# Performance work log

Hardware: AMD Instinct MI355X
Metric: run time of the kernel (lower is better)

The kernel has to match this reference:

```python
"""Hybrid diffusion / flow-matching backbone: one inference step through DEPTH trunk layers.

Even layers: one combined input projection feeding two parallel head groups (A: grouped-query
attention with per-head RMS-normalised q/k and 2-D axial rotary positions; B: differential
attention), outputs concatenated into one output projection. Odd layers: bidirectional RWKV-7
time mixing (one scan per direction, separate decay / in-context-rate parameters, directions
summed). Every layer ends with a squared-ReLU MLP. Every sub-layer uses sandwich RMSNorm and
adaLN (shift, scale, gate from SiLU(cond) through a per-layer linear map); context tokens use the
learned constant c_ctx, latent tokens use the per-request c. Context tokens read only context
tokens and carry no position; latent tokens read all context tokens (cached) plus all latent tokens.

Inputs:
  x_prompt      (BATCH, SEQ, D_MODEL)             context tokens of new requests
  x_sample      (DEC_BATCH, DEC_SEQ, D_MODEL)     noisy latent tokens (grid width GRID_W)
  c             (DEC_BATCH, D_MODEL)              conditioning vectors of the denoising requests
  cache_k_gqa   (DEC_BATCH, N_ATTN_LAYERS, PAST_LEN, GQA_KV_HEADS, HEAD_DIM)
  cache_v_gqa   (DEC_BATCH, N_ATTN_LAYERS, PAST_LEN, GQA_KV_HEADS, HEAD_DIM)
  cache_k_diff  (DEC_BATCH, N_ATTN_LAYERS, PAST_LEN, DIFF_HEADS, 2, HEAD_DIM)
  cache_v_diff  (DEC_BATCH, N_ATTN_LAYERS, PAST_LEN, DIFF_HEADS, 2*HEAD_DIM)
  state_rwkv    (DEC_BATCH, N_RWKV_LAYERS, 2, RWKV_HEADS, HEAD_DIM, HEAD_DIM)  [fwd, bwd] final context states
  c_ctx (D_MODEL,) and the weights.
Outputs (tuple):
  y_prompt        (BATCH, SEQ, D_MODEL)
  y_sample        (DEC_BATCH, DEC_SEQ, D_MODEL)
  new_k_gqa       (BATCH, N_ATTN_LAYERS, SEQ, GQA_KV_HEADS, HEAD_DIM)
  new_v_gqa       (BATCH, N_ATTN_LAYERS, SEQ, GQA_KV_HEADS, HEAD_DIM)
  new_k_diff      (BATCH, N_ATTN_LAYERS, SEQ, DIFF_HEADS, 2, HEAD_DIM)
  new_v_diff      (BATCH, N_ATTN_LAYERS, SEQ, DIFF_HEADS, 2*HEAD_DIM)
  new_state_rwkv  (BATCH, N_RWKV_LAYERS, 2, RWKV_HEADS, HEAD_DIM, HEAD_DIM)
"""
import math
import jax, jax.numpy as jnp
from jax import lax

D_MODEL = 1024
BATCH = 32
SEQ = 256
DEPTH = 4
DEC_BATCH = 4
DEC_SEQ = 2048
PAST_LEN = 512

GRID_W = 64
HEAD_DIM = 64
AXIS_DIM = HEAD_DIM // 2
ROPE_THETA = 10000.0
QBLK = 128
GQA_HEADS = 8
GQA_KV_HEADS = 2
DIFF_HEADS = 4
RWKV_HEADS = D_MODEL // HEAD_DIM
DECAY_LORA = 64
AAA_LORA = 64
GATE_LORA = 128
D_FF = 4 * D_MODEL
N_ATTN_LAYERS = (DEPTH + 1) // 2
N_RWKV_LAYERS = DEPTH // 2
GQA_Q = GQA_HEADS * HEAD_DIM
GQA_KV = GQA_KV_HEADS * HEAD_DIM
DIFF_QK = DIFF_HEADS * 2 * HEAD_DIM
DIFF_V = DIFF_HEADS * 2 * HEAD_DIM
ATTN_IN = GQA_Q + 2 * GQA_KV + 2 * DIFF_QK + DIFF_V
ATTN_SPLITS = (GQA_Q, GQA_Q + GQA_KV, GQA_Q + 2 * GQA_KV, GQA_Q + 2 * GQA_KV + DIFF_QK, GQA_Q + 2 * GQA_KV + 2 * DIFF_QK)
MIX_WIDTH = GQA_Q + DIFF_V
NORM_EPS = 1e-6
LNX_EPS = 64e-5


F32 = jnp.float32


def rms_norm(x, g):
    xf = x.astype(F32)
    y = xf * lax.rsqrt(jnp.mean(xf * xf, axis=-1, keepdims=True) + NORM_EPS)
    return y.astype(x.dtype) * g


def adaln(cond, w, b):
    m = jax.nn.silu(cond) @ w + b
    return jnp.split(m[:, None, :], 6, axis=-1)


def axial_rope(rows):
    row = jnp.repeat(jnp.arange(rows), GRID_W).astype(F32)
    col = jnp.tile(jnp.arange(GRID_W), rows).astype(F32)
    inv = 1.0 / (ROPE_THETA ** (jnp.arange(0, AXIS_DIM, 2, dtype=F32) / AXIS_DIM))
    ar = row[:, None] * inv[None, :]
    ac = col[:, None] * inv[None, :]
    ang = jnp.concatenate([ar, ar, ac, ac], axis=-1)
    return jnp.cos(ang), jnp.sin(ang)


def apply_rope(x, cos, sin):
    bshape = (cos.shape[0],) + (1,) * (x.ndim - 3) + (HEAD_DIM,)
    xh = x.reshape(x.shape[:-1] + (2, 2, AXIS_DIM // 2))
    rot = jnp.stack([-xh[..., 1, :], xh[..., 0, :]], axis=-2).reshape(x.shape)
    return (x.astype(F32) * cos.reshape(bshape) + rot.astype(F32) * sin.reshape(bshape)).astype(x.dtype)


def sweep_query_blocks(fn, q):
    B, T = q.shape[:2]
    nb = T // QBLK
    qb = jnp.moveaxis(q.reshape((B, nb, QBLK) + q.shape[2:]), 1, 0)
    out = lax.map(fn, qb)
    return jnp.moveaxis(out, 0, 1).reshape((B, T) + out.shape[3:])


def gqa_attention(q, k, v):
    B, T = q.shape[:2]
    grp = GQA_HEADS // GQA_KV_HEADS
    qg = q.reshape(B, T, GQA_KV_HEADS, grp, HEAD_DIM)
    scale = HEAD_DIM ** -0.5

    def block(qb):
        s = jnp.einsum('bqhgd,bkhd->bhgqk', qb, k).astype(F32) * scale
        p = jax.nn.softmax(s, axis=-1).astype(v.dtype)
        return jnp.einsum('bhgqk,bkhd->bqhgd', p, v)

    return sweep_query_blocks(block, qg).reshape(B, T, GQA_Q)


def diff_attention(q, k, v, lam):
    scale = HEAD_DIM ** -0.5

    def block(qb):
        s = jnp.einsum('bqhcd,bkhcd->bhcqk', qb, k).astype(F32) * scale
        p = jax.nn.softmax(s, axis=-1)
        pd = (p[:, :, 0] - lam * p[:, :, 1]).astype(v.dtype)
        return jnp.einsum('bhqk,bkhe->bqhe', pd, v)

    return sweep_query_blocks(block, q)


def attn_mixer(h, p, lam_init, rope, ctx):
    w_in, w_out, qk_gain, lam_vec, subln_g = p
    B, T, _ = h.shape
    qa, ka, va, qb, kb, vb = jnp.split(h @ w_in, ATTN_SPLITS, axis=-1)
    qa = rms_norm(qa.reshape(B, T, GQA_HEADS, HEAD_DIM), qk_gain[0])
    ka = rms_norm(ka.reshape(B, T, GQA_KV_HEADS, HEAD_DIM), qk_gain[1])
    va = va.reshape(B, T, GQA_KV_HEADS, HEAD_DIM)
    qb = qb.reshape(B, T, DIFF_HEADS, 2, HEAD_DIM)
    kb = kb.reshape(B, T, DIFF_HEADS, 2, HEAD_DIM)
    vb = vb.reshape(B, T, DIFF_HEADS, 2 * HEAD_DIM)
    side = (ka, va, kb, vb)
    if rope is not None:
        cos, sin = rope
        qa, ka, qb, kb = (apply_rope(t, cos, sin) for t in (qa, ka, qb, kb))
    if ctx is not None:
        ka, va, kb, vb = (jnp.concatenate([cc, t], axis=1) for cc, t in zip(ctx, (ka, va, kb, vb)))
    oa = gqa_attention(qa, ka, va)
    lf = lam_vec.astype(F32)
    lam = jnp.exp(jnp.sum(lf[0] * lf[1])) - jnp.exp(jnp.sum(lf[2] * lf[3])) + lam_init
    ob = rms_norm(diff_attention(qb, kb, vb, lam), subln_g) * (1.0 - lam_init)
    out = jnp.concatenate([oa, ob.reshape(B, T, DIFF_V)], axis=-1) @ w_out
    return out, side


def token_shift_centred(h):
    hp = jnp.pad(h[:, :-1], ((0, 0), (1, 0), (0, 0)))
    hn = jnp.pad(h[:, 1:], ((0, 0), (0, 1), (0, 0)))
    return 0.5 * (hp + hn) - h


def wkv_scan(r, decay, k, v, kk, a, s0, reverse):
    seq = tuple(jnp.moveaxis(t.astype(F32), 1, 0) for t in (r, decay, k, v, kk, kk * a))

    def step(S, inp):
        r_t, w_t, k_t, v_t, kk_t, kka_t = inp
        sk = jnp.einsum('bhvk,bhk->bhv', S, kk_t)
        S = S * w_t[:, :, None, :] - sk[..., None] * kka_t[:, :, None, :] + v_t[..., None] * k_t[:, :, None, :]
        return S, jnp.einsum('bhvk,bhk->bhv', S, r_t)

    sf, ys = lax.scan(step, s0.astype(F32), seq, reverse=reverse)
    return jnp.moveaxis(ys, 0, 1), sf


def rwkv_mixer(h, p, s0):
    mu, w_rkv, w_o, w0, w1, w2, a0, a1, a2, g1, g2, kvec, lnx = p
    B, T, D = h.shape
    hs = (B, T, RWKV_HEADS, HEAD_DIM)
    xx = token_shift_centred(h)
    xr, xw, xk, xv, xa, xg = (h + xx * mu[n] for n in range(6))
    r = (xr @ w_rkv[0]).reshape(hs)
    k = (xk @ w_rkv[1]).reshape(hs)
    v = (xv @ w_rkv[2]).reshape(hs)
    g = jax.nn.sigmoid(xg @ g1) @ g2
    k_k, k_a, r_k = (kvec[n].reshape(RWKV_HEADS, HEAD_DIM) for n in range(3))
    kk = (k * k_k).astype(F32)
    kk = kk * lax.rsqrt(jnp.sum(kk * kk, axis=-1, keepdims=True) + 1e-12)
    ys, bonuses, finals = [], [], []
    for d in range(2):
        wlog = -jax.nn.softplus(-(w0[d] + jnp.tanh(xw @ w1[d]) @ w2[d])) - 0.5
        decay = jnp.exp(-jnp.exp(wlog.astype(F32))).reshape(hs)
        a = jax.nn.sigmoid(a0[d] + (xa @ a1[d]) @ a2[d]).reshape(hs)
        kd = k * (1.0 + (a - 1.0) * k_a)
        y, sf = wkv_scan(r, decay, kd, v, kk, a, s0[:, d], reverse=(d == 1))
        ys.append(y)
        bonuses.append(jnp.sum(r * kd * r_k, axis=-1, keepdims=True) * v)
        finals.append(sf)
    y = ys[0] + ys[1]
    mean = jnp.mean(y, axis=-1, keepdims=True)
    var = jnp.mean(jnp.square(y - mean), axis=-1, keepdims=True)
    y = (y - mean) * lax.rsqrt(var + LNX_EPS)
    y = y.astype(h.dtype) * lnx[0].reshape(RWKV_HEADS, HEAD_DIM) + lnx[1].reshape(RWKV_HEADS, HEAD_DIM)
    y = y + bonuses[0] + bonuses[1]
    out = (y.reshape(B, T, D) * g) @ w_o
    return out, jnp.stack(finals, axis=1).astype(h.dtype)


def trunk_layer(x, cond, w_ada, b_ada, gains, w1, w2, mix_fn):
    sh1, sc1, gt1, sh2, sc2, gt2 = adaln(cond, w_ada, b_ada)
    h = rms_norm(x, gains[0]) * (1.0 + sc1) + sh1
    m, side = mix_fn(h)
    x = x + gt1 * rms_norm(m, gains[1])
    h = rms_norm(x, gains[2]) * (1.0 + sc2) + sh2
    f = jnp.square(jax.nn.relu(h @ w1)) @ w2
    x = x + gt2 * rms_norm(f, gains[3])
    return x, side


def setup_inputs(seed: int = 0) -> dict:
    key = jax.random.key(seed)
    ks = iter(jax.random.split(key, 48))
    D = D_MODEL
    LA, LR = N_ATTN_LAYERS, N_RWKV_LAYERS

    def nrm(shape, scale):
        return scale * jax.random.normal(next(ks), shape, F32)

    def unif(shape, lo, hi):
        return jax.random.uniform(next(ks), shape, F32, lo, hi)

    kv_off = jnp.array([0.85, 1.0, 0.0], F32)[None, :, None]
    kv_sc = jnp.array([0.02, 0.02, 0.1], F32)[None, :, None]
    ln_off = jnp.array([1.0, 0.0], F32)[None, :, None]
    ln_sc = jnp.array([0.02, 0.01], F32)[None, :, None]
    return {
        'x_prompt': nrm((BATCH, SEQ, D), 1.0),
        'x_sample': nrm((DEC_BATCH, DEC_SEQ, D), 1.0),
        'c': nrm((DEC_BATCH, D), 1.0),
        'cache_k_gqa': nrm((DEC_BATCH, LA, PAST_LEN, GQA_KV_HEADS, HEAD_DIM), 1.0),
        'cache_v_gqa': nrm((DEC_BATCH, LA, PAST_LEN, GQA_KV_HEADS, HEAD_DIM), 1.0),
        'cache_k_diff': nrm((DEC_BATCH, LA, PAST_LEN, DIFF_HEADS, 2, HEAD_DIM), 1.0),
        'cache_v_diff': nrm((DEC_BATCH, LA, PAST_LEN, DIFF_HEADS, 2 * HEAD_DIM), 1.0),
        'state_rwkv': nrm((DEC_BATCH, LR, 2, RWKV_HEADS, HEAD_DIM, HEAD_DIM), 0.5),
        'c_ctx': nrm((D,), 1.0),
        'w_ada': nrm((DEPTH, D, 6 * D), 0.5 * D ** -0.5),
        'b_ada': nrm((DEPTH, 6 * D), 0.02),
        'norm_gains': 1.0 + nrm((DEPTH, 4, D), 0.02),
        'attn_w_in': nrm((LA, D, ATTN_IN), D ** -0.5),
        'attn_w_out': nrm((LA, MIX_WIDTH, D), MIX_WIDTH ** -0.5),
        'attn_qk_gain': 1.0 + nrm((LA, 2, HEAD_DIM), 0.02),
        'diff_lambda': nrm((LA, 4, HEAD_DIM), 0.1),
        'diff_subln': 1.0 + nrm((LA, 2 * HEAD_DIM), 0.02),
        'rwkv_mu': unif((LR, 6, D), 0.0, 1.0),
        'rwkv_w_rkv': nrm((LR, 3, D, D), D ** -0.5),
        'rwkv_w_o': nrm((LR, D, D), D ** -0.5),
        'rwkv_w0': unif((LR, 2, D), -5.0, 0.0),
        'rwkv_w1': nrm((LR, 2, D, DECAY_LORA), D ** -0.5),
        'rwkv_w2': nrm((LR, 2, DECAY_LORA, D), 0.1 * DECAY_LORA ** -0.5),
        'rwkv_a0': nrm((LR, 2, D), 0.1),
        'rwkv_a1': nrm((LR, 2, D, AAA_LORA), D ** -0.5),
        'rwkv_a2': nrm((LR, 2, AAA_LORA, D), 0.5 * AAA_LORA ** -0.5),
        'rwkv_g1': nrm((LR, D, GATE_LORA), D ** -0.5),
        'rwkv_g2': nrm((LR, GATE_LORA, D), GATE_LORA ** -0.5),
        'rwkv_kvec': kv_off + kv_sc * jax.random.normal(next(ks), (LR, 3, D), F32),
        'rwkv_lnx': ln_off + ln_sc * jax.random.normal(next(ks), (LR, 2, D), F32),
        'mlp_w1': nrm((DEPTH, D, D_FF), D ** -0.5),
        'mlp_w2': nrm((DEPTH, D_FF, D), D_FF ** -0.5),
    }


def reference(x_prompt, x_sample, c, cache_k_gqa, cache_v_gqa, cache_k_diff, cache_v_diff, state_rwkv,
              c_ctx, w_ada, b_ada, norm_gains, attn_w_in, attn_w_out, attn_qk_gain, diff_lambda, diff_subln,
              rwkv_mu, rwkv_w_rkv, rwkv_w_o, rwkv_w0, rwkv_w1, rwkv_w2, rwkv_a0, rwkv_a1, rwkv_a2,
              rwkv_g1, rwkv_g2, rwkv_kvec, rwkv_lnx, mlp_w1, mlp_w2):
    rows = x_sample.shape[1] // GRID_W
    rope = axial_rope(rows)
    ctx_cond = c_ctx[None, :]
    zero_state = jnp.zeros((x_prompt.shape[0], 2, RWKV_HEADS, HEAD_DIM, HEAD_DIM), x_prompt.dtype)
    xp, xs = x_prompt, x_sample
    kg, vg, kd, vd, st = [], [], [], [], []
    for i in range(DEPTH):
        j = i // 2
        lp = (w_ada[i], b_ada[i], norm_gains[i], mlp_w1[i], mlp_w2[i])
        if i % 2 == 0:
            lam_init = 0.8 - 0.6 * math.exp(-0.3 * i)
            ap = (attn_w_in[j], attn_w_out[j], attn_qk_gain[j], diff_lambda[j], diff_subln[j])
            xp, side = trunk_layer(xp, ctx_cond, *lp, lambda h: attn_mixer(h, ap, lam_init, None, None))
            kg.append(side[0]); vg.append(side[1]); kd.append(side[2]); vd.append(side[3])
            cached = (cache_k_gqa[:, j], cache_v_gqa[:, j], cache_k_diff[:, j], cache_v_diff[:, j])
            xs, _ = trunk_layer(xs, c, *lp, lambda h: attn_mixer(h, ap, lam_init, rope, cached))
        else:
            rp = (rwkv_mu[j], rwkv_w_rkv[j], rwkv_w_o[j], rwkv_w0[j], rwkv_w1[j], rwkv_w2[j],
                  rwkv_a0[j], rwkv_a1[j], rwkv_a2[j], rwkv_g1[j], rwkv_g2[j], rwkv_kvec[j], rwkv_lnx[j])
            xp, sf = trunk_layer(xp, ctx_cond, *lp, lambda h: rwkv_mixer(h, rp, zero_state))
            st.append(sf)
            s0 = state_rwkv[:, j]
            xs, _ = trunk_layer(xs, c, *lp, lambda h: rwkv_mixer(h, rp, s0))
    new_k_gqa = jnp.stack(kg, axis=1)
    new_v_gqa = jnp.stack(vg, axis=1)
    new_k_diff = jnp.stack(kd, axis=1)
    new_v_diff = jnp.stack(vd, axis=1)
    new_state_rwkv = jnp.stack(st, axis=1)
    return (xp, xs, new_k_gqa, new_v_gqa, new_k_diff, new_v_diff, new_state_rwkv)
```

## Files before the change

### kernel.hip

```cpp
#include <hip/hip_runtime.h>
#include <hip/hip_cooperative_groups.h>
#include <cstdio>
#include <cstdint>
namespace cg = cooperative_groups;
namespace pg8 {
#define PG8_LAS __attribute__((address_space(3)))
typedef unsigned short bf16_t;
typedef short bf16x8 __attribute__((ext_vector_type(8)));
typedef float f32x4 __attribute__((ext_vector_type(4)));
typedef unsigned u32x4 __attribute__((ext_vector_type(4)));
constexpr int BM = 256, BK = 64, HALF = 128, HTB = HALF * BK * 2  , STAGE_BYTES = 8 * HTB, NXCD = 8, WGM = 8;

__host__ __device__ __forceinline__ int lds_byte(int r, int c) { const int st = (r >> 4) * 2 + (c >> 5), rr = r & 15, cc = c & 31, ob = rr * 64 + cc * 2; return st * 1024 + (ob ^ (((ob >> 9) & 1) << 5)); }
__host__ __device__ __forceinline__ void stage_rc(int b, int& R, int& C) { const int st = b / 1024, sb = b % 1024, swz = sb ^ (((sb >> 9) & 1) << 5); R = (st >> 1) * 16 + swz / 64; C = (st & 1) * 32 + (swz % 64) / 2; }
__host__ __device__ __forceinline__ int perm32(int rho) { const int n = rho >> 4, i = rho & 15; return 8 * (i >> 2) + 4 * n + (i & 3); }

struct Unit { int pm, pn; };
struct Gemm { const bf16_t* A; const bf16_t* Bt; int M, N, K; };

struct StaticOrder {
    int nM, nN, nwg, G, c;
    __host__ __device__ void init(int M, int N, int G_, int c_) { nM = M / BM; nN = N / BM; nwg = nM * nN; G = G_; c = c_; }
    __host__ __device__ bool next(int i, Unit& u) const {
        const long L = (long)i * G + c; if (L >= nwg) return false;
        int wgid = (int)L; { const int q = nwg / NXCD, r = nwg % NXCD, xcd = wgid % NXCD, off = wgid / NXCD; wgid = (xcd < r ? xcd * (q + 1) : r * (q + 1) + (xcd - r) * q) + off; }
        const int nig = WGM * nN, gid = wgid / nig, fm = gid * WGM, gsz = (nM - fm) < WGM ? (nM - fm) : WGM;
        u.pm = fm + ((wgid % nig) % gsz); u.pn = (wgid % nig) / gsz; return true;
    }
    __device__ __forceinline__ void a_ready(const Unit&) const {}
    __device__ __forceinline__ void done(const Unit&) const {}
};


__device__ __forceinline__ unsigned cvt_pk_bf16(float lo, float hi) { unsigned r; asm volatile("v_cvt_pk_bf16_f32 %0, %1, %2" : "=v"(r) : "v"(lo), "v"(hi)); return r; }

template <int ACT> struct EpiBf16 {
    static constexpr bool PERM = true, AFTER_DRAIN = false;
    bf16_t* O0; int ld0; int nt0; bf16_t* O1; int ld1;
    __device__ __forceinline__ void operator()(const f32x4 (&acc)[2][2][4][2], const Unit& u, int wr, int wc, int fr, int fq) const {
        const int row0 = u.pm * BM + wr * 64 + fr;
        bf16_t* base; int ldc, colt;
        if (u.pn < nt0) { base = O0; ldc = ld0; colt = u.pn * BM; } else { base = O1; ldc = ld1; colt = (u.pn - nt0) * BM; }
        const int col0 = colt + wc * 32 + 8 * fq;
#pragma unroll
        for (int ai = 0; ai < 2; ++ai)
#pragma unroll
            for (int m = 0; m < 4; ++m) { bf16_t* rowp = base + (size_t)(row0 + ai * HALF + m * 16) * ldc + col0;
#pragma unroll
                for (int bj = 0; bj < 2; ++bj) { f32x4 v0 = acc[ai][bj][m][0], v1 = acc[ai][bj][m][1];
                    if (ACT == 2) {
#pragma unroll
                        for (int e = 0; e < 4; ++e) { float a = v0[e] > 0.f ? v0[e] : 0.f; v0[e] = a * a; float b = v1[e] > 0.f ? v1[e] : 0.f; v1[e] = b * b; } }
                    u32x4 w; w.x = cvt_pk_bf16(v0[0], v0[1]); w.y = cvt_pk_bf16(v0[2], v0[3]); w.z = cvt_pk_bf16(v1[0], v1[1]); w.w = cvt_pk_bf16(v1[2], v1[3]);
                    *(u32x4*)(rowp + bj * HALF) = w; } }
    }
    __device__ __forceinline__ void fused(f32x4 (&)[2][2][4][2], const Unit&, int, int, int, int, PG8_LAS unsigned char*, int, int) const {}
};


__device__ __forceinline__ float sig_f(float x) { return 1.0f / (1.0f + __expf(-x)); }
struct RkvOrder {
    int c;
    __device__ __forceinline__ bool next(int i, Unit& u) const {
        int L; if (c < 128) { if (i >= 2) return false; L = c * 2 + i; } else { if (i >= 4) return false; L = 256 + (c - 128) * 4 + i; }
        const int which = L >> 8, r = L & 255; u.pm = which * 64 + (r >> 2); u.pn = which * 4 + (r & 3); return true; }
    __device__ __forceinline__ void a_ready(const Unit&) const {}
    __device__ __forceinline__ void done(const Unit&) const {}
};
struct EpiRkv3 {
    static constexpr bool PERM = true, AFTER_DRAIN = false;
    bf16_t* RKV;
    __device__ __forceinline__ void operator()(const f32x4 (&acc)[2][2][4][2], const Unit& u, int wr, int wc, int fr, int fq) const {
        const int row0 = (u.pm & 63) * BM + wr * 64 + fr, col0 = u.pn * BM + wc * 32 + 8 * fq;
#pragma unroll
        for (int ai = 0; ai < 2; ++ai)
#pragma unroll
            for (int m = 0; m < 4; ++m) { bf16_t* rowp = RKV + (size_t)(row0 + ai * HALF + m * 16) * 3072 + col0;
#pragma unroll
                for (int bj = 0; bj < 2; ++bj) { const f32x4 v0 = acc[ai][bj][m][0], v1 = acc[ai][bj][m][1];
                    u32x4 w; w.x = cvt_pk_bf16(v0[0], v0[1]); w.y = cvt_pk_bf16(v0[2], v0[3]); w.z = cvt_pk_bf16(v1[0], v1[1]); w.w = cvt_pk_bf16(v1[2], v1[3]);
                    *(u32x4*)(rowp + bj * HALF) = w; } }
    }
};
struct EpiL1 {
    static constexpr bool PERM = true, AFTER_DRAIN = false;
    bf16_t* L1;
    __device__ __forceinline__ void operator()(const f32x4 (&acc)[2][2][4][2], const Unit& u, int wr, int wc, int fr, int fq) const {
        const int row0 = u.pm * BM + wr * 64 + fr, colt = u.pn * BM, col0 = colt + wc * 32 + 8 * fq;
#pragma unroll
        for (int ai = 0; ai < 2; ++ai)
#pragma unroll
            for (int m = 0; m < 4; ++m) { bf16_t* rowp = L1 + (size_t)(row0 + ai * HALF + m * 16) * 384 + col0;
#pragma unroll
                for (int bj = 0; bj < 2; ++bj) { f32x4 v0 = acc[ai][bj][m][0], v1 = acc[ai][bj][m][1];
                    const int cb = colt + bj * HALF;
                    if (cb >= 384) continue;
                    if (cb == 0) {
#pragma unroll
                        for (int e = 0; e < 4; ++e) { v0[e] = 1.0f - 2.0f / (1.0f + __expf(2.0f * v0[e])); v1[e] = 1.0f - 2.0f / (1.0f + __expf(2.0f * v1[e])); } }
                    else if (cb == 256) {
#pragma unroll
                        for (int e = 0; e < 4; ++e) { v0[e] = sig_f(v0[e]); v1[e] = sig_f(v1[e]); } }
                    u32x4 w; w.x = cvt_pk_bf16(v0[0], v0[1]); w.y = cvt_pk_bf16(v0[2], v0[3]); w.z = cvt_pk_bf16(v1[0], v1[1]); w.w = cvt_pk_bf16(v1[2], v1[3]);
                    *(u32x4*)(rowp + bj * HALF) = w; } }
    }
};
struct EpiLora2 {
    static constexpr bool PERM = true, AFTER_DRAIN = false;
    bf16_t* o4; size_t ostride; bf16_t* og; const float* a0; const float* w0;
    __device__ __forceinline__ void operator()(const f32x4 (&acc)[2][2][4][2], const Unit& u, int wr, int wc, int fr, int fq) const {
        const int row0 = u.pm * BM + wr * 64 + fr; const int blk = u.pn >> 2, colt = (u.pn & 3) * BM;
        bf16_t* base = (blk < 4) ? o4 + (size_t)blk * ostride : og;
        const float* bs = ((blk < 2) ? a0 : w0) + (blk & 1) * 1024;
        const int col0 = colt + wc * 32 + 8 * fq;
        const float sc = (blk >= 2) ? 0.8750387749719753f : 1.0f;
#pragma unroll
        for (int bj = 0; bj < 2; ++bj) {
            f32x4 b0 = (f32x4){0.f, 0.f, 0.f, 0.f}, b1 = b0;
            if (blk < 4) { b0 = *(const f32x4*)(bs + col0 + bj * HALF); b1 = *(const f32x4*)(bs + col0 + bj * HALF + 4); }
#pragma unroll
            for (int ai = 0; ai < 2; ++ai)
#pragma unroll
                for (int m = 0; m < 4; ++m) { bf16_t* rowp = base + (size_t)(row0 + ai * HALF + m * 16) * 1024 + col0;
                    f32x4 v0 = acc[ai][bj][m][0] + b0, v1 = acc[ai][bj][m][1] + b1;
                    if (blk < 4) {
#pragma unroll
                        for (int e = 0; e < 4; ++e) { v0[e] = sc * sig_f(v0[e]); v1[e] = sc * sig_f(v1[e]); } }
                    u32x4 w; w.x = cvt_pk_bf16(v0[0], v0[1]); w.y = cvt_pk_bf16(v0[2], v0[3]); w.z = cvt_pk_bf16(v1[0], v1[1]); w.w = cvt_pk_bf16(v1[2], v1[3]);
                    *(u32x4*)(rowp + bj * HALF) = w; } }
    }
};


template <class MP> struct EpiQkv {
    static constexpr bool PERM = true, AFTER_DRAIN = false;
    unsigned char* ws; float* out; const float* gain; const float* RC; const float* RS; int j;
    static constexpr size_t oQA = MP::oQA, oQB = MP::oQB, oKAP = MP::oKAP, oVAP = MP::oVAP, oKBP = MP::oKBP, oVBP = MP::oVBP, oKAS = MP::oKAS, oVAS = MP::oVAS, oKBS = MP::oKBS, oVBS = MP::oVBS;
    static constexpr size_t oKG = MP::oKG, oVG = MP::oVG, oKD = MP::oKD, oVD = MP::oVD;
    __device__ __forceinline__ void operator()(const f32x4 (&acc)[2][2][4][2], const Unit& u, int wr, int wc, int fr, int fq) const {
        const int ch = 4 * u.pn + wc; const bool smp = u.pm >= 32;
        const bool isq = (ch < 8) || (ch >= 12 && ch < 20), isk = (ch == 8 || ch == 9) || (ch >= 20 && ch < 28);
        const int dl = 8 * fq;
        const bool hi2 = (fq & 2) != 0;
        f32x4 g[2][2];
#pragma unroll
        for (int bj = 0; bj < 2; ++bj)
#pragma unroll
            for (int n = 0; n < 2; ++n) g[bj][n] = (ch < 10) ? *(const f32x4*)(gain + (ch < 8 ? 0 : 64) + bj * 32 + dl + 4 * n) : (f32x4){1.f, 1.f, 1.f, 1.f};
        constexpr float QS = 0.18033688011112042f;
#pragma unroll
        for (int ai = 0; ai < 2; ++ai)
#pragma unroll
            for (int m = 0; m < 4; ++m) {
                const int mrow = u.pm * BM + ai * HALF + wr * 64 + m * 16 + fr;
                const int b = smp ? ((mrow - 8192) >> 11) : (mrow >> 8), t = smp ? ((mrow - 8192) & 2047) : (mrow & 255);
                f32x4 v[2][2];
#pragma unroll
                for (int bj = 0; bj < 2; ++bj)
#pragma unroll
                    for (int n = 0; n < 2; ++n) v[bj][n] = acc[ai][bj][m][n];
                if (ch < 10) { float ss = 0.f;
#pragma unroll
                    for (int bj = 0; bj < 2; ++bj)
#pragma unroll
                        for (int n = 0; n < 2; ++n) ss += (v[bj][n][0] * v[bj][n][0] + v[bj][n][1] * v[bj][n][1]) + (v[bj][n][2] * v[bj][n][2] + v[bj][n][3] * v[bj][n][3]);
                    ss += __shfl_xor(ss, 16); ss += __shfl_xor(ss, 32);
                    const float ri = 1.0f / sqrtf(ss * (1.0f / 64.0f) + 1e-6f);
#pragma unroll
                    for (int bj = 0; bj < 2; ++bj)
#pragma unroll
                        for (int n = 0; n < 2; ++n) v[bj][n] = v[bj][n] * ri * g[bj][n]; }
                f32x4 vr[2][2];
#pragma unroll
                for (int bj = 0; bj < 2; ++bj)
#pragma unroll
                    for (int n = 0; n < 2; ++n) { vr[bj][n] = v[bj][n];
                        if (smp && (isq || isk)) { f32x4 p; p[0] = __shfl_xor(v[bj][n][0], 32); p[1] = __shfl_xor(v[bj][n][1], 32); p[2] = __shfl_xor(v[bj][n][2], 32); p[3] = __shfl_xor(v[bj][n][3], 32);
                            const f32x4 cs = *(const f32x4*)(RC + t * 64 + bj * 32 + dl + 4 * n), sn = *(const f32x4*)(RS + t * 64 + bj * 32 + dl + 4 * n);
                            const f32x4 rot = hi2 ? p : -p; vr[bj][n] = v[bj][n] * cs + rot * sn; } }
#define EQ_PK8(x0, x1) ((u32x4){cvt_pk_bf16((x0)[0], (x0)[1]), cvt_pk_bf16((x0)[2], (x0)[3]), cvt_pk_bf16((x1)[0], (x1)[1]), cvt_pk_bf16((x1)[2], (x1)[3])})
                const size_t srow = (size_t)(b * 2560 + 512 + t), prow = (size_t)((b * 2 + j) * 256 + t);
#pragma unroll
                for (int bj = 0; bj < 2; ++bj) {
                    const int f0 = bj * 32 + dl;
                    if (isq) { const f32x4 s0 = vr[bj][0] * QS, s1 = vr[bj][1] * QS; const size_t o = (ch < 8) ? oQA + ((size_t)mrow * 512 + ch * 64 + f0) * 2 : oQB + ((size_t)mrow * 512 + (ch - 12) * 64 + f0) * 2;
                        *(u32x4*)(ws + o) = EQ_PK8(s0, s1); }
                    else {
                        const bool gq = ch < 12, kk = isk;
                        const int e = gq ? ((ch & 1) * 64 + f0) : ((ch - (kk ? 20 : 28)) * 64 + f0); const int wdt = gq ? 128 : 512;
                        if (!smp) { const size_t of = (gq ? (kk ? oKG : oVG) : (kk ? oKD : oVD)) + prow * wdt + e; *(f32x4*)(out + of) = v[bj][0]; *(f32x4*)(out + of + 4) = v[bj][1];
                            const size_t o = (gq ? (kk ? oKAP : oVAP) : (kk ? oKBP : oVBP)) + ((size_t)mrow * wdt + e) * 2; *(u32x4*)(ws + o) = EQ_PK8(v[bj][0], v[bj][1]); }
                        else { const size_t o = (gq ? (kk ? oKAS : oVAS) : (kk ? oKBS : oVBS)) + (srow * wdt + e) * 2; *(u32x4*)(ws + o) = EQ_PK8(vr[bj][0], vr[bj][1]); } }
                }
#undef EQ_PK8
            }
    }
};

template <class Epi, class Sched, bool ALIGN_EPI = false, bool SP2 = false>
__device__ __forceinline__ void gemm_phase(PG8_LAS unsigned char* lds, const Gemm g, const Sched& S, const Epi& E, const int wave_index) {
    int lane_o; asm volatile("v_mbcnt_lo_u32_b32 %0, -1, 0\n\tv_mbcnt_hi_u32_b32 %0, -1, %0" : "=v"(lane_o));
    const int wid = wave_index, lane = lane_o, tid = wid * 64 + lane, wr = wid >> 2, wc = wid & 3, fr = lane & 15, fq = lane >> 4;
    const int K = g.K, nt = K / BK;
    unsigned voffA[2], voffB[2];
#pragma unroll
    for (int i = 0; i < 2; ++i) { int R, C; stage_rc(tid * 16 + i * 8192, R, C); const int Rb = Epi::PERM ? ((R & ~31) + perm32(R & 31)) : R;
        voffA[i] = (unsigned)(R * K + C) * 2u; voffB[i] = (unsigned)(Rb * K + C) * 2u; }
    const size_t kstep = (size_t)(BK * 2);
    const size_t hstep = (size_t)HALF * K * 2;
    const size_t tstep = 2 * hstep;
    const unsigned ldsw = (unsigned)wid * 1024u;
    const int aoff = lds_byte(wr * 64 + fr, fq * 8), boff = lds_byte(wc * 32 + fr, fq * 8);
#define PG8_SA(b, h) (((b) * 2 + (h)) * HTB)
#define PG8_SB(b, h) ((4 + (b) * 2 + (h)) * HTB)
#define PG8_STAGE(bufoff, gbase, voff) do { _Pragma("unroll") for (int _i = 0; _i < 2; ++_i) \
        __builtin_amdgcn_global_load_lds((const unsigned*)((const char*)(gbase) + (voff)[_i]), (PG8_LAS unsigned*)(lds + (bufoff) + ldsw + _i * 8192), 16, 0, 0); } while (0)
#define PG8_LDA(dst, b, h) do { _Pragma("unroll") for (int m = 0; m < 4; ++m) _Pragma("unroll") for (int k = 0; k < 2; ++k) dst[m][k] = *(const PG8_LAS bf16x8*)(lds + PG8_SA(b, h) + aoff + m * 2048 + k * 1024); } while (0)
#define PG8_LDB(dst, b, h) do { _Pragma("unroll") for (int n = 0; n < 2; ++n) _Pragma("unroll") for (int k = 0; k < 2; ++k) dst[n][k] = *(const PG8_LAS bf16x8*)(lds + PG8_SB(b, h) + boff + n * 2048 + k * 1024); } while (0)
#define PG8_MMA(ai, bj, At, Bt) do { __builtin_amdgcn_s_setprio(1); _Pragma("unroll") for (int m = 0; m < 4; ++m) _Pragma("unroll") for (int n = 0; n < 2; ++n) _Pragma("unroll") for (int k = 0; k < 2; ++k) \
        acc[ai][bj][m][n] = __builtin_amdgcn_mfma_f32_16x16x32_bf16(Bt[n][k], At[m][k], acc[ai][bj][m][n], 0, 0, 0); __builtin_amdgcn_s_setprio(0); } while (0)
#define PG8_WAIT_V(n) asm volatile("s_waitcnt vmcnt(" #n ")" ::: "memory")
#define PG8_WAIT_L(n) asm volatile("s_waitcnt lgkmcnt(" #n ")" ::: "memory")
#define PG8_BAR __builtin_amdgcn_s_barrier()
#define PG8_SCHED __builtin_amdgcn_sched_barrier(0)
    Unit cur, nxt; int ui = 0;
    if (!S.next(0, cur)) return;
    f32x4 acc[2][2][4][2];
#pragma unroll
    for (int a = 0; a < 2; ++a)
#pragma unroll
        for (int b = 0; b < 2; ++b)
#pragma unroll
            for (int m = 0; m < 4; ++m)
#pragma unroll
                for (int n = 0; n < 2; ++n) acc[a][b][m][n] = (f32x4){0.f, 0.f, 0.f, 0.f};
    bf16x8 At[4][2], B0[2][2], B1[2][2];
    const char* cA = (const char*)g.A + (size_t)cur.pm * tstep; const char* cB = (const char*)g.Bt + (size_t)cur.pn * tstep;
    S.a_ready(cur);
    if constexpr (SP2) {
        PG8_STAGE(PG8_SB(0, 0), cB, voffB); PG8_STAGE(PG8_SB(0, 1), cB + hstep, voffB); PG8_STAGE(PG8_SA(0, 0), cA, voffA); PG8_STAGE(PG8_SA(0, 1), cA + hstep, voffA);
        if (wr == 1) PG8_BAR;
        PG8_WAIT_V(2); PG8_BAR;
        PG8_STAGE(PG8_SB(1, 0), cB + kstep, voffB); PG8_STAGE(PG8_SA(1, 0), cA + kstep, voffA); PG8_STAGE(PG8_SB(1, 1), cB + hstep + kstep, voffB);
        PG8_WAIT_V(6); PG8_BAR;
    } else {
        PG8_STAGE(PG8_SB(0, 0), cB, voffB); PG8_STAGE(PG8_SA(0, 0), cA, voffA); PG8_STAGE(PG8_SB(0, 1), cB + hstep, voffB); PG8_STAGE(PG8_SA(0, 1), cA + hstep, voffA);
        if (wr == 1) PG8_BAR;
        PG8_WAIT_V(4); PG8_BAR;
        PG8_STAGE(PG8_SB(1, 0), cB + kstep, voffB); PG8_STAGE(PG8_SA(1, 0), cA + kstep, voffA); PG8_STAGE(PG8_SB(1, 1), cB + hstep + kstep, voffB);
        PG8_WAIT_V(6); PG8_BAR;
    }
    for (;;) {
        const bool has_next = S.next(ui + 1, nxt);
        const char* nA = has_next ? (const char*)g.A + (size_t)nxt.pm * tstep : cA; const char* nB = has_next ? (const char*)g.Bt + (size_t)nxt.pn * tstep : cB;
#pragma unroll 1
        for (int t = 0; t < nt; t += 2) {
            const bool last = (t == nt - 2);
            const char* a1 = cA + (size_t)(t + 1) * kstep;
            const char* a2 = last ? nA : cA + (size_t)(t + 2) * kstep; const char* b2 = last ? nB : cB + (size_t)(t + 2) * kstep;
            const char* a3 = a2 + kstep; const char* b3 = b2 + kstep;
            if (last && has_next) S.a_ready(nxt);
            if constexpr (SP2) {
            PG8_LDB(B0, 0, 0); PG8_LDB(B1, 0, 1); PG8_SCHED; PG8_LDA(At, 0, 0); PG8_STAGE(PG8_SA(1, 1), a1 + hstep, voffA);
            PG8_WAIT_V(8); PG8_WAIT_L(0); PG8_BAR; PG8_MMA(0, 0, At, B0); PG8_MMA(0, 1, At, B1); PG8_BAR; PG8_SCHED;
            PG8_LDA(At, 0, 1); PG8_STAGE(PG8_SB(0, 0), b2, voffB); PG8_STAGE(PG8_SB(0, 1), b2 + hstep, voffB); PG8_STAGE(PG8_SA(0, 0), a2, voffA);
            PG8_WAIT_V(8); PG8_WAIT_L(0); PG8_BAR; PG8_MMA(1, 0, At, B0); PG8_MMA(1, 1, At, B1); PG8_BAR; PG8_SCHED;
            PG8_LDB(B0, 1, 0); PG8_LDB(B1, 1, 1); PG8_SCHED; PG8_LDA(At, 1, 0); PG8_STAGE(PG8_SA(0, 1), a2 + hstep, voffA);
            PG8_WAIT_V(8); PG8_WAIT_L(0); PG8_BAR; PG8_MMA(0, 0, At, B0); PG8_MMA(0, 1, At, B1); PG8_BAR; PG8_SCHED;
            PG8_LDA(At, 1, 1); PG8_STAGE(PG8_SB(1, 0), b3, voffB); PG8_STAGE(PG8_SB(1, 1), b3 + hstep, voffB); PG8_STAGE(PG8_SA(1, 0), a3, voffA);
            PG8_WAIT_V(8); PG8_WAIT_L(0); PG8_BAR; PG8_MMA(1, 0, At, B0); PG8_MMA(1, 1, At, B1); PG8_BAR; PG8_SCHED;
            } else {
            PG8_LDB(B0, 0, 0); PG8_SCHED; PG8_LDA(At, 0, 0); PG8_STAGE(PG8_SA(1, 1), a1 + hstep, voffA);
            PG8_WAIT_L(8); PG8_BAR; PG8_WAIT_L(0); PG8_MMA(0, 0, At, B0); PG8_BAR; PG8_SCHED;
            PG8_LDB(B1, 0, 1); PG8_STAGE(PG8_SB(0, 0), b2, voffB);
            PG8_BAR; PG8_WAIT_L(0); PG8_MMA(0, 1, At, B1); PG8_BAR;
            PG8_LDA(At, 0, 1); PG8_STAGE(PG8_SA(0, 0), a2, voffA);
            PG8_BAR; PG8_WAIT_L(0); PG8_MMA(1, 0, At, B0); PG8_BAR; PG8_SCHED;
            PG8_STAGE(PG8_SB(0, 1), b2 + hstep, voffB);
            PG8_WAIT_V(6); PG8_BAR; PG8_MMA(1, 1, At, B1); PG8_BAR;
            PG8_LDB(B0, 1, 0); PG8_SCHED; PG8_LDA(At, 1, 0); PG8_STAGE(PG8_SA(0, 1), a2 + hstep, voffA);
            PG8_WAIT_L(8); PG8_BAR; PG8_WAIT_L(0); PG8_MMA(0, 0, At, B0); PG8_BAR; PG8_SCHED;
            PG8_LDB(B1, 1, 1); PG8_STAGE(PG8_SB(1, 0), b3, voffB);
            PG8_BAR; PG8_WAIT_L(0); PG8_MMA(0, 1, At, B1); PG8_BAR;
            PG8_LDA(At, 1, 1); PG8_STAGE(PG8_SA(1, 0), a3, voffA);
            PG8_BAR; PG8_WAIT_L(0); PG8_MMA(1, 0, At, B0); PG8_BAR; PG8_SCHED;
            PG8_STAGE(PG8_SB(1, 1), b3 + hstep, voffB);
            PG8_WAIT_V(6); PG8_BAR; PG8_MMA(1, 1, At, B1); PG8_BAR;
            }
        }
        if constexpr (ALIGN_EPI) { if (wr == 0) PG8_BAR; }
        if constexpr (!Epi::AFTER_DRAIN) { E(acc, cur, wr, wc, fr, fq); S.done(cur); }
        if (!has_next) break;
#pragma unroll
        for (int a = 0; a < 2; ++a)
#pragma unroll
            for (int b = 0; b < 2; ++b)
#pragma unroll
                for (int m = 0; m < 4; ++m)
#pragma unroll
                    for (int n = 0; n < 2; ++n) acc[a][b][m][n] = (f32x4){0.f, 0.f, 0.f, 0.f};
        cur = nxt; cA = nA; cB = nB; ++ui;
        if constexpr (ALIGN_EPI) { if (wr == 1) PG8_BAR; }
    }
    PG8_WAIT_V(0);
    if constexpr (!ALIGN_EPI) { if (wr == 0) PG8_BAR; }
    PG8_BAR;
    if constexpr (Epi::AFTER_DRAIN) { E.fused(acc, cur, wr, wc, fr, fq, lds, wid, lane); S.done(cur); }
#undef PG8_SA
#undef PG8_SB
#undef PG8_STAGE
#undef PG8_LDA
#undef PG8_LDB
#undef PG8_MMA
#undef PG8_WAIT_V
#undef PG8_WAIT_L
#undef PG8_BAR
#undef PG8_SCHED
}
}

#define GAS __attribute__((address_space(1)))
#define LAS __attribute__((address_space(3)))
typedef unsigned short bf16;
typedef unsigned v4u __attribute__((ext_vector_type(4)));
typedef unsigned v2u __attribute__((ext_vector_type(2)));
typedef float f32x4 __attribute__((ext_vector_type(4)));
#define LDS_WAIT() asm volatile("s_waitcnt lgkmcnt(0)" ::: "memory")

#ifndef MK_N_LAUNCHES
#define MK_N_LAUNCHES 1
#endif
#ifndef MK_CG_BARRIER
#define MK_CG_BARRIER 0
#endif

constexpr int D = 1024, NTOK = 16384, NPR = 8192, TP = 256, TS = 2048, PAST = 512, SKV = 2560, FF = 4096, DEPTH = 4;
constexpr int NQKV = 2304, NRKV = 3584, KRKV = 2048;
constexpr int NWAVES = 8;
constexpr size_t O_X = 0, O_KG = 16777216, O_VG = 18874368, O_KD = 20971520, O_VD = 29360128, O_ST = 37748736, OUT_TOTAL = 46137344;
constexpr size_t MiB = 1u << 20;
constexpr size_t WS_CTL = 0, CTL_ZERO_BYTES = 1 * MiB;
constexpr size_t WS_MOD = 65536;
constexpr size_t WS_ROPE = 1 * MiB;
constexpr size_t WS_INV = 2 * MiB;
constexpr size_t WS_W = 4 * MiB;
constexpr size_t W_W1T = WS_W, W_W2T = WS_W + 8 * MiB, W_MIX = WS_W + 16 * MiB;
constexpr size_t W_WINT = W_MIX, W_WOUTT = W_MIX + 6 * MiB;
constexpr size_t W_BTR = W_MIX, W_BTL = W_MIX + 6 * MiB, W_WOT = W_MIX + 14 * MiB, W_BT2 = W_MIX + 16 * MiB;
constexpr size_t AR = 40 * MiB;
constexpr size_t A_H = AR;
constexpr size_t A_QKVRAW = AR + 32 * MiB;
constexpr size_t A_DT = AR + 32 * MiB;
constexpr size_t A_M = AR + 96 * MiB;
constexpr size_t A_QA = AR + 176 * MiB, A_QB = AR + 192 * MiB, A_KAP = AR + 208 * MiB, A_VAP = AR + 210 * MiB, A_KBP = AR + 212 * MiB, A_VBP = AR + 220 * MiB;
constexpr size_t A_KAS = AR + 228 * MiB, A_VAS = AR + 231 * MiB, A_KBS = AR + 234 * MiB, A_VBS = AR + 244 * MiB;
constexpr size_t A_HID = AR + 32 * MiB;
constexpr size_t A_F = AR + 160 * MiB;
constexpr size_t A_A2 = AR + 32 * MiB;
constexpr size_t A_XS = AR + 208 * MiB;
constexpr size_t A_Y = AR + 32 * MiB;
constexpr size_t A_RKV = AR + 96 * MiB;
constexpr size_t A_L1 = AR + 192 * MiB;
constexpr size_t A_G = A_H;
constexpr size_t A_A0 = AR + 208 * MiB, A_A1 = AR + 240 * MiB, A_EW0 = AR + 272 * MiB, A_EW1 = AR + 304 * MiB;
constexpr size_t WS_END = AR + 336 * MiB;
struct QkvMap { static constexpr size_t oQA = A_QA, oQB = A_QB, oKAP = A_KAP, oVAP = A_VAP, oKBP = A_KBP, oVBP = A_VBP, oKAS = A_KAS, oVAS = A_VAS, oKBS = A_KBS, oVBS = A_VBS, oKG = O_KG, oVG = O_VG, oKD = O_KD, oVD = O_VD; };
constexpr int CW_BAR = 4096;

constexpr int RING_OFF = 0, RING_BYTES = 131072;
constexpr int LDSCTL_OFF = RING_BYTES, MISC_OFF = LDSCTL_OFF + 320;
constexpr int LDS_BYTES = 147456;

typedef float f32x2_t __attribute__((ext_vector_type(2))); typedef __bf16 bf16x2_t __attribute__((ext_vector_type(2)));
__device__ __forceinline__ unsigned pk2(float lo, float hi) { const f32x2_t v = {lo, hi}; return __builtin_bit_cast(unsigned, __builtin_convertvector(v, bf16x2_t)); }
__device__ __forceinline__ unsigned f2bf(float f) { return pk2(f, 0.f) & 0xffffu; }
__device__ __forceinline__ float bf2f(unsigned short h) { return __builtin_bit_cast(float, (unsigned)h << 16); }
__device__ __forceinline__ float bflo(unsigned w) { return __builtin_bit_cast(float, w << 16); }
__device__ __forceinline__ float bfhi(unsigned w) { return __builtin_bit_cast(float, w & 0xffff0000u); }
__device__ __forceinline__ float wave_sum(float v) {
#pragma unroll
    for (int o = 1; o < 64; o <<= 1) v += __shfl_xor(v, o);
    return v;
}
__device__ __forceinline__ float sigmoidf_(float x) { return 1.0f / (1.0f + __expf(-x)); }
__device__ __forceinline__ float rdl(float x, int l) { return __builtin_bit_cast(float, __builtin_amdgcn_readlane(__builtin_bit_cast(int, x), l)); }

#define XB_TMO      128
#define XB_XCNT(j)  (256  + 64 * (j))
#define XB_XSUB(j)  (1280 + 64 * (j))
#define XB_XGEN(j)  (2304 + 64 * (j))
#define XB_TOP      3328
#define XB_TOPGEN   3392
#define XCD_BAR_WORDS 3456
#define XB_SPIN_CAP (1u << 18)

__device__ __forceinline__ unsigned xb_ld(unsigned* p)              { return __hip_atomic_load(p, __ATOMIC_RELAXED, __HIP_MEMORY_SCOPE_AGENT); }
__device__ __forceinline__ unsigned xb_add(unsigned* p, unsigned v) { return __hip_atomic_fetch_add(p, v, __ATOMIC_RELAXED, __HIP_MEMORY_SCOPE_AGENT); }
__device__ __forceinline__ unsigned xb_xcc_id() { return (unsigned)__builtin_amdgcn_s_getreg((3 << 11) | 20) & 0xFu; }
#define XB_SPIN(cond, bar) do { unsigned _sp = 0; while (cond) { __builtin_amdgcn_s_sleep(1); \
    if ((++_sp & 255u) == 0u) { if (xb_ld(&(bar)[XB_TMO])) break; if (_sp > XB_SPIN_CAP) { atomicAdd(&(bar)[XB_TMO], 1u); break; } } } } while (0)

struct XcdBarrier {
    unsigned* bar; unsigned x;
    volatile LAS unsigned* st;
};

__device__ __forceinline__ XcdBarrier xcd_barrier_post(unsigned* bar, volatile LAS unsigned* st, bool leader) {
    XcdBarrier b; b.bar = bar; b.x = xb_xcc_id(); b.st = st;
    if (leader) (void)xb_add(&bar[XB_XCNT(b.x)], 1u);
    return b;
}
__device__ __forceinline__ void xcd_barrier_complete(unsigned* bar, unsigned x, unsigned& nloc, unsigned& nx) {
    const unsigned G = gridDim.x * gridDim.y * gridDim.z;
    unsigned sum, cnt, mine, sp = 0u;
    for (;;) {
        sum = 0u; cnt = 0u; mine = 0u;
#pragma unroll
        for (unsigned j = 0; j < 16; ++j) { const unsigned c = xb_ld(&bar[XB_XCNT(j)]); sum += c; cnt += (c > 0u) ? 1u : 0u; mine = (j == x) ? c : mine; }
        if (sum == G) break;
        __builtin_amdgcn_s_sleep(1);
        if ((++sp & 255u) == 0u) { if (xb_ld(&bar[XB_TMO])) break; if (sp > XB_SPIN_CAP) { atomicAdd(&bar[XB_TMO], 1u); break; } }
    }
    nloc = mine > 0u ? mine : 1u; nx = cnt > 0u ? cnt : 1u;
}

__device__ __forceinline__ void xcd_barrier(const XcdBarrier& b, bool leader) {
    asm volatile("s_waitcnt vmcnt(0)" ::: "memory");
    __syncthreads();
    if (leader) {
        unsigned* bar = b.bar;
        __builtin_amdgcn_s_waitcnt(0);
        unsigned nloc = b.st[0], nx = b.st[1];
        if (nloc == 0u) { xcd_barrier_complete(bar, b.x, nloc, nx); b.st[0] = nloc; b.st[1] = nx; }
        const unsigned old = xb_add(&bar[XB_XSUB(b.x)], 1u);
        const unsigned gen = old / nloc;
        if (old + 1u == (gen + 1u) * nloc) {
            __builtin_amdgcn_fence(__ATOMIC_RELEASE, "agent");
            asm volatile("s_waitcnt vmcnt(0)" ::: "memory");
            const unsigned og = xb_add(&bar[XB_TOP], 1u);
            const unsigned tg = og / nx;
            if (og + 1u == (tg + 1u) * nx) xb_add(&bar[XB_TOPGEN], 1u);
            else XB_SPIN(xb_ld(&bar[XB_TOPGEN]) == tg, bar);
            __builtin_amdgcn_fence(__ATOMIC_ACQUIRE, "agent");
            xb_add(&bar[XB_XGEN(b.x)], 1u);
            asm volatile("s_waitcnt vmcnt(0)" ::: "memory");
        } else {
            XB_SPIN(xb_ld(&bar[XB_XGEN(b.x)]) == gen, bar);
            __builtin_amdgcn_fence(__ATOMIC_ACQUIRE, "agent");
            asm volatile("s_waitcnt vmcnt(0)" ::: "memory");
        }
    }
    __syncthreads();
}

struct Args { const float* in[32]; float* out; unsigned char* ws; int ph_lo, ph_hi; };
struct Ids { int tid, lane, wave, gw, ngw, z; };

__device__ __forceinline__ int cond_of(int m) { return m < NPR ? 4 : ((m - NPR) >> 11); }
__device__ __forceinline__ const float* mod_ptr_(const Args& a, const Ids& id, int cond, int layer) { return (const float*)(a.ws + id.z + WS_MOD) + (size_t)(cond * 4 + layer) * 6144; }

__device__ __forceinline__ void tr_item(const float* W, int ldw, int col0, const float* scale, bf16* WT, int ldt, int drow0, int dcol0, LAS float* scr, int kb, int nb, int lane, int dnb = -1) {
    const int k0 = 64 * kb, n0 = 32 * nb, dn0 = 32 * (dnb < 0 ? nb : dnb);
#pragma unroll 8
    for (int i = 0; i < 32; ++i) { const int kk = 2 * i + (lane >> 5); float v = W[(size_t)(k0 + kk) * ldw + col0 + n0 + (lane & 31)]; if (scale) v *= scale[k0 + kk]; scr[kk * 33 + (lane & 31)] = v; }
    LDS_WAIT(); asm volatile("" ::: "memory");
    const int c = lane & 7;
#pragma unroll
    for (int j = 0; j < 4; ++j) { const int n = (lane >> 3) + 8 * j; const LAS float* s = scr + (8 * c) * 33 + n;
        v4u o; o.x = pk2(s[0 * 33], s[1 * 33]); o.y = pk2(s[2 * 33], s[3 * 33]); o.z = pk2(s[4 * 33], s[5 * 33]); o.w = pk2(s[6 * 33], s[7 * 33]);
        *(v4u*)(WT + (size_t)(drow0 + dn0 + n) * ldt + dcol0 + k0 + 8 * c) = o; }
    LDS_WAIT(); asm volatile("" ::: "memory");
}
__device__ __forceinline__ bool tr_matrix(int& r, const float* W, int K, int N, bf16* WT, LAS float* scr, int lane) {
    const int nblk = N / 32, items = (K / 64) * nblk;
    if (r < items) { tr_item(W, N, 0, nullptr, WT, K, 0, 0, scr, r / nblk, r % nblk, lane); return true; }
    r -= items; return false;
}
__device__ __forceinline__ bool tr_rwproj(int& r, const float* W, int ncols, const float* mu, bf16* BT1, int drow0, LAS float* scr, int lane) {
    const int nblk = ncols / 32, items = 16 * nblk * 2;
    if (r < items) { const int half = r / (16 * nblk), q = r % (16 * nblk); tr_item(W, ncols, 0, half ? mu : nullptr, BT1, KRKV, drow0, half * 1024, scr, q / nblk, q % nblk, lane); return true; }
    r -= items; return false;
}
__device__ __forceinline__ void conv_weights(const Args& a, const Ids& id, LAS unsigned char* lds, int layer, int parts = 3) {
    LAS float* scr = (LAS float*)(lds + id.wave * 16384);
    const int j = layer >> 1;
    bf16* W1T = (bf16*)(a.ws + id.z + W_W1T); bf16* W2T = (bf16*)(a.ws + id.z + W_W2T);
    const float* mw1 = a.in[30 + id.z] + (size_t)layer * D * FF; const float* mw2 = a.in[31 + id.z] + (size_t)layer * D * FF;
    if ((layer & 1) == 0) {
        bf16* WINT = (bf16*)(a.ws + id.z + W_WINT); bf16* WOUTT = (bf16*)(a.ws + id.z + W_WOUTT);
        const float* win = a.in[12 + id.z] + (size_t)j * D * NQKV; const float* wout = a.in[13 + id.z] + (size_t)j * D * D;
        const int lo = (parts & 2) ? 0 : 4096, hi = (parts & 1) ? 2048 + 2048 + 1152 + 512 : 4096;
        for (int it = lo + id.gw; it < hi; it += id.ngw) {
            int r = it;
            if (tr_matrix(r, mw1, D, FF, W1T, scr, id.lane)) continue;
            if (tr_matrix(r, mw2, FF, D, W2T, scr, id.lane)) continue;
            if (r < 1152) {
                const int kb = r / 72, nb = r % 72; tr_item(win, NQKV, 0, nullptr, WINT, D, 0, 0, scr, kb, nb, id.lane, (nb & ~7) + 4 * (nb & 1) + ((nb >> 1) & 3)); continue; }
            r -= 1152;
            tr_matrix(r, wout, D, D, WOUTT, scr, id.lane);
        }
    } else {
        bf16* BTR = (bf16*)(a.ws + id.z + W_BTR); bf16* BT1 = (bf16*)(a.ws + id.z + W_BTL); bf16* WOT = (bf16*)(a.ws + id.z + W_WOT);
        const float* mu = a.in[17 + id.z] + (size_t)j * 6 * D;
        const float* wrkv = a.in[18 + id.z] + (size_t)j * 3 * D * D;
        const float* w1 = a.in[21 + id.z] + (size_t)j * 2 * D * 64; const float* a1 = a.in[24 + id.z] + (size_t)j * 2 * D * 64; const float* g1 = a.in[26 + id.z] + (size_t)j * D * 128;
        const float* wo = a.in[19 + id.z] + (size_t)j * D * D;
        bf16* BT2 = (bf16*)(a.ws + id.z + W_BT2); const float* w2 = a.in[22 + id.z] + (size_t)j * 2 * 64 * D; const float* a2 = a.in[25 + id.z] + (size_t)j * 2 * 64 * D; const float* g2 = a.in[27 + id.z] + (size_t)j * 128 * D;
        const int total = 2048 + 2048 + 1536 + 256 + 128 + 512 + 128 + 4 * 32 + 64 + 5120;
        for (int it = id.gw; it < total; it += id.ngw) {
            int r = it;
            if (tr_matrix(r, mw1, D, FF, W1T, scr, id.lane)) continue;
            if (tr_matrix(r, mw2, FF, D, W2T, scr, id.lane)) continue;
            if (tr_matrix(r, wrkv, D, D, BTR, scr, id.lane)) continue;
            if (tr_matrix(r, wrkv + (size_t)D * D, D, D, BTR + (size_t)D * D, scr, id.lane)) continue;
            if (tr_matrix(r, wrkv + (size_t)2 * D * D, D, D, BTR + (size_t)2 * D * D, scr, id.lane)) continue;
            if (tr_rwproj(r, w1, 64, mu + 1 * D, BT1, 0, scr, id.lane)) continue;
            if (tr_rwproj(r, w1 + (size_t)D * 64, 64, mu + 1 * D, BT1, 64, scr, id.lane)) continue;
            if (tr_rwproj(r, a1, 64, mu + 4 * D, BT1, 128, scr, id.lane)) continue;
            if (tr_rwproj(r, a1 + (size_t)D * 64, 64, mu + 4 * D, BT1, 192, scr, id.lane)) continue;
            if (tr_rwproj(r, g1, 128, mu + 5 * D, BT1, 256, scr, id.lane)) continue;
            if (tr_matrix(r, wo, D, D, WOT, scr, id.lane)) continue;
            if (r < 128) {
                v4u z = (v4u){0u, 0u, 0u, 0u}; v4u* p = (v4u*)(BT1 + (size_t)(384 + r) * KRKV);
#pragma unroll
                for (int q = 0; q < 4; ++q) p[id.lane + 64 * q] = z;
                continue; }
            r -= 128;
            if (r < 128) { const int i = r >> 5, q = r & 31; const float* W = (i < 2 ? a2 : w2) + (size_t)(i & 1) * 64 * D; tr_item(W, D, 0, nullptr, BT2, 384, 1024 * i, 64 * (i ^ 2), scr, 0, q, id.lane); continue; }
            r -= 128;
            if (r < 64) { tr_item(g2, D, 0, nullptr, BT2, 384, 4096, 256, scr, r >> 5, r & 31, id.lane); continue; }
            r -= 64;
            { const int blk = r >> 10; const int c0 = (blk < 4) ? 8 * (blk ^ 2) : 32, c1 = (blk < 4) ? 8 * (blk ^ 2) + 8 : 48;
              if (id.lane < 48 && (id.lane < c0 || id.lane >= c1)) *(v4u*)(BT2 + (size_t)r * 384 + 8 * id.lane) = (v4u){0u, 0u, 0u, 0u}; }
        }
    }
}

struct RowV { f32x4 v[4]; };
__device__ __forceinline__ void ld_row(RowV& r, const float* p, int lane) {
#pragma unroll
    for (int j = 0; j < 4; ++j) r.v[j] = ((const f32x4*)p)[lane + 64 * j];
}
__device__ __forceinline__ void ld_row_bf16(RowV& r, const bf16* p, int lane) {
#pragma unroll
    for (int j = 0; j < 4; ++j) { const v2u w = ((const v2u*)p)[lane + 64 * j]; r.v[j] = (f32x4){bflo(w.x), bfhi(w.x), bflo(w.y), bfhi(w.y)}; }
}
__device__ __forceinline__ void st_row(const RowV& r, float* p, int lane) {
#pragma unroll
    for (int j = 0; j < 4; ++j) ((f32x4*)p)[lane + 64 * j] = r.v[j];
}
__device__ __forceinline__ void st_row_bf16(const RowV& r, bf16* p, int lane) {
#pragma unroll
    for (int j = 0; j < 4; ++j) { v2u w; w.x = pk2(r.v[j][0], r.v[j][1]); w.y = pk2(r.v[j][2], r.v[j][3]); ((v2u*)p)[lane + 64 * j] = w; }
}
__device__ __forceinline__ float row_rinv(const RowV& r) {
    float s = 0.f;
#pragma unroll
    for (int j = 0; j < 4; ++j) s += (r.v[j][0] * r.v[j][0] + r.v[j][1] * r.v[j][1]) + (r.v[j][2] * r.v[j][2] + r.v[j][3] * r.v[j][3]);
    s = wave_sum(s);
    return 1.0f / sqrtf(s * (1.0f / 1024.0f) + 1e-6f);
}
__device__ __forceinline__ void norm_mod(RowV& h, const RowV& x, const float* g, const float* sc, const float* sh, int lane) {
    const float ri = row_rinv(x);
#pragma unroll
    for (int j = 0; j < 4; ++j) { const f32x4 gv = ((const f32x4*)g)[lane + 64 * j], scv = ((const f32x4*)sc)[lane + 64 * j], shv = ((const f32x4*)sh)[lane + 64 * j];
        h.v[j] = (x.v[j] * ri) * gv * (scv + 1.0f) + shv; }
}
__device__ __forceinline__ void resid_add(RowV& x, const RowV& m, const float* g, const float* gt, int lane) {
    const float ri = row_rinv(m);
#pragma unroll
    for (int j = 0; j < 4; ++j) { const f32x4 gv = ((const f32x4*)g)[lane + 64 * j], gtv = ((const f32x4*)gt)[lane + 64 * j];
        x.v[j] = x.v[j] + gtv * ((m.v[j] * ri) * gv); }
}

__device__ __forceinline__ float rope_inv(int jj) {
    const float t[16] = {1.0f, 0.5623413324356079f, 0.3162277638912201f, 0.17782793939113617f, 0.10000000149011612f, 0.05623412877321243f, 0.03162277862429619f, 0.017782794311642647f,
                         0.009999999776482582f, 0.005623413249850273f, 0.003162277862429619f, 0.0017782794311642647f, 0.0010000000474974513f, 0.000562341301701963f, 0.0003162277862429619f, 0.00017782794020604342f};
    float r = t[0];
#pragma unroll
    for (int i = 1; i < 16; ++i) r = (jj == i) ? t[i] : r;
    return r;
}
__device__ __forceinline__ void ph_prologue(const Args& a, const Ids& id, LAS unsigned char* lds) {
    float* MOD = (float*)(a.ws + id.z + WS_MOD);
    { LAS float* red = (LAS float*)lds;
      for (int it = blockIdx.x; it < 4 * 96; it += gridDim.x) {
        const int i = it / 96, n = (it % 96) * 64 + id.lane;
        float acc[5];
#pragma unroll
        for (int c = 0; c < 5; ++c) acc[c] = 0.f;
        const float* W = a.in[9 + id.z] + (size_t)i * 1024 * 6144 + n;
#pragma unroll 1
        for (int k0 = 128 * id.wave; k0 < 128 * id.wave + 128; k0 += 64) {
            float sv[5];
#pragma unroll
            for (int c = 0; c < 5; ++c) { const float x = (c < 4) ? a.in[2 + id.z][c * 1024 + k0 + id.lane] : a.in[8 + id.z][k0 + id.lane]; sv[c] = x / (1.0f + __expf(-x)); }
#pragma unroll 16
            for (int kk = 0; kk < 64; ++kk) { const float w = W[(size_t)(k0 + kk) * 6144];
#pragma unroll
                for (int c = 0; c < 5; ++c) acc[c] += w * __shfl(sv[c], kk); }
        }
#pragma unroll
        for (int c = 0; c < 5; ++c) red[(id.wave * 5 + c) * 64 + id.lane] = acc[c];
        __syncthreads();
        if (id.wave < 5) { float s = a.in[10 + id.z][i * 6144 + n];
#pragma unroll
            for (int w8 = 0; w8 < 8; ++w8) s += red[(w8 * 5 + id.wave) * 64 + id.lane];
            MOD[(size_t)(id.wave * 4 + i) * 6144 + n] = s; }
        __syncthreads();
      } }
    { float* RC = (float*)(a.ws + id.z + WS_ROPE); float* RS = RC + 2048 * 64;
      for (int e = id.gw * 64 + id.lane; e < 2048 * 64; e += id.ngw * 64) { const int t = e >> 6, d = e & 63; const int pos = (d < 32) ? (t >> 6) : (t & 63);
          const float ang = (float)pos * rope_inv(d & 15); RC[e] = __cosf(ang); RS[e] = __sinf(ang); } }
    conv_weights(a, id, lds, 0, 1);
}

struct RawBf { v2u v[4]; };
__device__ __forceinline__ void ld_raw_bf(RawBf& r, const bf16* p, int lane) {
#pragma unroll
    for (int j = 0; j < 4; ++j) r.v[j] = ((const v2u*)p)[lane + 64 * j];
}
__device__ __forceinline__ void cvt_raw_bf(RowV& o, const RawBf& r) {
#pragma unroll
    for (int j = 0; j < 4; ++j) o.v[j] = (f32x4){bflo(r.v[j].x), bfhi(r.v[j].x), bflo(r.v[j].y), bfhi(r.v[j].y)};
}
__device__ __forceinline__ const float* x_row_ptr(const Args& a, const Ids& id, int layer, int m) {
    return (layer == 0) ? ((m < NPR) ? a.in[0 + id.z] + (size_t)m * D : a.in[1 + id.z] + (size_t)(m - NPR) * D) : a.out + id.z + O_X + (size_t)m * D;
}
__device__ __forceinline__ void ph_norm0(const Args& a, const Ids& id) {
    bf16* H = (bf16*)(a.ws + id.z + A_H); const float* g0 = a.in[11 + id.z] + (size_t)(0 * 4 + 0) * D;
    int m = id.gw; RowV xn; if (m < NTOK) ld_row(xn, x_row_ptr(a, id, 0, m), id.lane);
    for (; m < NTOK; m += id.ngw) { RowV x = xn, h; if (m + id.ngw < NTOK) ld_row(xn, x_row_ptr(a, id, 0, m + id.ngw), id.lane);
        const float* md = mod_ptr_(a, id, cond_of(m), 0);
        norm_mod(h, x, g0, md + 1024, md + 0, id.lane); st_row_bf16(h, H + (size_t)m * D, id.lane); }
}
__device__ __forceinline__ void ph_resid_norm(const Args& a, const Ids& id, int layer, bool dummy = false) {
    bf16* H = (bf16*)(a.ws + id.z + (dummy ? AR + 224 * MiB : A_H)); float* xout = dummy ? (float*)(a.ws + id.z + A_F) : a.out + id.z + O_X; const bf16* M = (const bf16*)(a.ws + id.z + A_M); const float* g1 = a.in[11 + id.z] + (size_t)(layer * 4 + 1) * D; const float* g2 = a.in[11 + id.z] + (size_t)(layer * 4 + 2) * D;
    int m = id.gw; RowV xn; RawBf mn; if (m < NTOK) { ld_row(xn, x_row_ptr(a, id, layer, m), id.lane); ld_raw_bf(mn, M + (size_t)m * D, id.lane); }
    for (; m < NTOK; m += id.ngw) { RowV x = xn, mm, h; cvt_raw_bf(mm, mn);
        if (m + id.ngw < NTOK) { ld_row(xn, x_row_ptr(a, id, layer, m + id.ngw), id.lane); ld_raw_bf(mn, M + (size_t)(m + id.ngw) * D, id.lane); }
        const float* md = mod_ptr_(a, id, cond_of(m), layer);
        resid_add(x, mm, g1, md + 2048, id.lane); st_row(x, xout + (size_t)m * D, id.lane);
        norm_mod(h, x, g2, md + 4096, md + 3072, id.lane); st_row_bf16(h, H + (size_t)m * D, id.lane); }
}
__device__ __forceinline__ void ph_resid_end(const Args& a, const Ids& id, LAS unsigned char* lds, int layer, bool dummy = false) {
    bf16* H = (bf16*)(a.ws + id.z + (dummy ? AR + 96 * MiB : A_H)); float* xout = dummy ? (float*)(a.ws + id.z + AR + 32 * MiB) : a.out + id.z + O_X; const bf16* F = (const bf16*)(a.ws + id.z + A_F); const float* g3 = a.in[11 + id.z] + (size_t)(layer * 4 + 3) * D;
    const bool next_attn = (layer + 1 < DEPTH) && (((layer + 1) & 1) == 0);
    const float* g0n = a.in[11 + id.z] + (size_t)((layer + 1) * 4 + 0) * D;
    int m = id.gw; RowV xn; RawBf fn; if (m < NTOK) { ld_row(xn, a.out + id.z + O_X + (size_t)m * D, id.lane); ld_raw_bf(fn, F + (size_t)m * D, id.lane); }
    for (; m < NTOK; m += id.ngw) { RowV x = xn, ff; cvt_raw_bf(ff, fn);
        if (m + id.ngw < NTOK) { ld_row(xn, a.out + id.z + O_X + (size_t)(m + id.ngw) * D, id.lane); ld_raw_bf(fn, F + (size_t)(m + id.ngw) * D, id.lane); }
        const float* md = mod_ptr_(a, id, cond_of(m), layer);
        resid_add(x, ff, g3, md + 5120, id.lane); st_row(x, xout + (size_t)m * D, id.lane);
        if (next_attn) { RowV h; const float* mdn = mod_ptr_(a, id, cond_of(m), layer + 1); norm_mod(h, x, g0n, mdn + 1024, mdn + 0, id.lane); st_row_bf16(h, H + (size_t)m * D, id.lane); } }
    if (layer + 1 < DEPTH) conv_weights(a, id, lds, layer + 1, next_attn ? 1 : 3);
}
__device__ __forceinline__ void ph_rw_mix(const Args& a, const Ids& id, int layer) {
    bf16* A2 = (bf16*)(a.ws + id.z + A_A2); bf16* XS = (bf16*)(a.ws + id.z + A_XS); const float* g0 = a.in[11 + id.z] + (size_t)(layer * 4 + 0) * D; const float* mu6 = a.in[17 + id.z] + (size_t)(layer >> 1) * 6 * D;
    for (int g8 = id.gw; g8 < NTOK / 8; g8 += id.ngw) {
        const int m0 = g8 * 8; const int t0 = (m0 < NPR) ? (m0 & (TP - 1)) : ((m0 - NPR) & (TS - 1)); const int T = (m0 < NPR) ? TP : TS;
        const float* md = mod_ptr_(a, id, cond_of(m0), layer); const float* xp = a.out + id.z + O_X + (size_t)m0 * D;
        RowV hp, hc, hn, xr;
#pragma unroll
        for (int q = 0; q < 4; ++q) hp.v[q] = (f32x4){0.f, 0.f, 0.f, 0.f};
        if (t0 > 0) { ld_row(xr, xp - D, id.lane); norm_mod(hp, xr, g0, md + 1024, md + 0, id.lane); }
        ld_row(xr, xp, id.lane); norm_mod(hc, xr, g0, md + 1024, md + 0, id.lane);
#pragma unroll 1
        for (int i = 0; i < 8; ++i) {
#pragma unroll
            for (int q = 0; q < 4; ++q) hn.v[q] = (f32x4){0.f, 0.f, 0.f, 0.f};
            if (t0 + i + 1 < T) { ld_row(xr, xp + (size_t)(i + 1) * D, id.lane); norm_mod(hn, xr, g0, md + 1024, md + 0, id.lane); }
            RowV xx;
#pragma unroll
            for (int q = 0; q < 4; ++q) xx.v[q] = (hp.v[q] + hn.v[q]) * 0.5f - hc.v[q];
            st_row_bf16(hc, A2 + (size_t)(m0 + i) * KRKV, id.lane); st_row_bf16(xx, A2 + (size_t)(m0 + i) * KRKV + D, id.lane);
#pragma unroll
            for (int p = 0; p < 3; ++p) { const float* mu = mu6 + (size_t)(p == 0 ? 0 : p + 1) * D; RowV xm;
#pragma unroll
                for (int q = 0; q < 4; ++q) xm.v[q] = hc.v[q] + xx.v[q] * ((const f32x4*)mu)[id.lane + 64 * q];
                st_row_bf16(xm, XS + ((size_t)p * NTOK + m0 + i) * D, id.lane); }
            hp = hc; hc = hn;
        }
    }
}

__device__ __forceinline__ void row16_sum4(float& a, float& b, float& c, float& d) {
    asm("s_nop 1\n\t"
        "v_add_f32_dpp %0, %0, %0 row_ror:8 row_mask:0xf bank_mask:0xf\n\tv_add_f32_dpp %1, %1, %1 row_ror:8 row_mask:0xf bank_mask:0xf\n\tv_add_f32_dpp %2, %2, %2 row_ror:8 row_mask:0xf bank_mask:0xf\n\tv_add_f32_dpp %3, %3, %3 row_ror:8 row_mask:0xf bank_mask:0xf\n\t"
        "v_add_f32_dpp %0, %0, %0 row_ror:4 row_mask:0xf bank_mask:0xf\n\tv_add_f32_dpp %1, %1, %1 row_ror:4 row_mask:0xf bank_mask:0xf\n\tv_add_f32_dpp %2, %2, %2 row_ror:4 row_mask:0xf bank_mask:0xf\n\tv_add_f32_dpp %3, %3, %3 row_ror:4 row_mask:0xf bank_mask:0xf\n\t"
        "v_add_f32_dpp %0, %0, %0 row_ror:2 row_mask:0xf bank_mask:0xf\n\tv_add_f32_dpp %1, %1, %1 row_ror:2 row_mask:0xf bank_mask:0xf\n\tv_add_f32_dpp %2, %2, %2 row_ror:2 row_mask:0xf bank_mask:0xf\n\tv_add_f32_dpp %3, %3, %3 row_ror:2 row_mask:0xf bank_mask:0xf\n\t"
        "v_add_f32_dpp %0, %0, %0 row_ror:1 row_mask:0xf bank_mask:0xf\n\tv_add_f32_dpp %1, %1, %1 row_ror:1 row_mask:0xf bank_mask:0xf\n\tv_add_f32_dpp %2, %2, %2 row_ror:1 row_mask:0xf bank_mask:0xf\n\tv_add_f32_dpp %3, %3, %3 row_ror:1 row_mask:0xf bank_mask:0xf"
        : "+v"(a), "+v"(b), "+v"(c), "+v"(d));
}
__device__ __forceinline__ f32x4 ld_bf4(const bf16* p) { const v2u w = *(const v2u*)p; return (f32x4){bflo(w.x), bfhi(w.x), bflo(w.y), bfhi(w.y)}; }
__device__ __forceinline__ void ph_att_cache(const Args& a, const Ids& id, int layer) {
    const int j = layer >> 1, lane = id.lane;
    bf16 *KAS = (bf16*)(a.ws + id.z + A_KAS), *VAS = (bf16*)(a.ws + id.z + A_VAS), *KBS = (bf16*)(a.ws + id.z + A_KBS), *VBS = (bf16*)(a.ws + id.z + A_VBS);
    for (int r = id.gw; r < 4 * PAST; r += id.ngw) {
        const int b = r >> 9, pos = r & (PAST - 1);
        const size_t src = (size_t)((b * 2 + j) * PAST + pos), dst = (size_t)(b * SKV + pos);
#pragma unroll
        for (int q = 0; q < 2; ++q) { const int e = lane + 64 * q; KAS[dst * 128 + e] = (bf16)f2bf(a.in[3 + id.z][src * 128 + e]); VAS[dst * 128 + e] = (bf16)f2bf(a.in[4 + id.z][src * 128 + e]); }
#pragma unroll
        for (int q = 0; q < 8; ++q) { const int e = lane + 64 * q; KBS[dst * 512 + e] = (bf16)f2bf(a.in[5 + id.z][src * 512 + e]); VBS[dst * 512 + e] = (bf16)f2bf(a.in[6 + id.z][src * 512 + e]); }
    }
}

typedef short bf16x8_t __attribute__((ext_vector_type(8)));
typedef float f32x16 __attribute__((ext_vector_type(16)));
typedef short v4i16_t __attribute__((ext_vector_type(4)));
constexpr float AT_THR = 8.0f;
constexpr int AT_KP = 144, AT_KBUF = 64 * AT_KP, AT_VOFF = 2 * AT_KBUF, AT_VBUFMAX = 64 * 288, AT_WSF = AT_VOFF + 2 * AT_VBUFMAX;
static_assert(AT_WSF + 8 * 128 <= RING_BYTES, "attention LDS");
template <int NDT>
__device__ __forceinline__ void attn_unit(const bf16* Qrow0, int ldq, const bf16* Kb, int ldk, const bf16* Vb, int ldv, int S, bf16* Obf, bf16* Od, int ldo, LAS unsigned char* lds, const Ids& id) {
    constexpr int VP = (NDT == 2) ? 144 : 288, NVL = NDT / 2;
    const int lane = id.lane, w = id.wave, r32 = lane & 31, hi = lane >> 5, tid = id.tid;
    bf16x8_t qf[4];
    { const bf16* qrow = Qrow0 + (size_t)(32 * w + r32) * ldq;
#pragma unroll
      for (int s = 0; s < 4; ++s) qf[s] = *(const bf16x8_t*)(qrow + 16 * s + 8 * hi); }
    f32x16 o[NDT];
#pragma unroll
    for (int dt = 0; dt < NDT; ++dt)
#pragma unroll
        for (int r = 0; r < 16; ++r) o[dt][r] = 0.f;
    float m_run = 0.f, l_run = 0.f;
    const int NT = S >> 6;
    LAS float* wsf = (LAS float*)(lds + AT_WSF + w * 128);
    const int krow = tid >> 3, kch = tid & 7;
    v4u kreg, vreg[NVL];
#define AT_GLOAD(t) do { kreg = *(const v4u*)(Kb + (size_t)((t) * 64 + krow) * ldk + 8 * kch); \
        if (NDT == 2) vreg[0] = *(const v4u*)(Vb + (size_t)((t) * 64 + krow) * ldv + 8 * kch); \
        else { _Pragma("unroll") for (int i_ = 0; i_ < NVL; ++i_) { const int ix_ = tid + 512 * i_; vreg[i_] = *(const v4u*)(Vb + (size_t)((t) * 64 + (ix_ >> 4)) * ldv + 8 * (ix_ & 15)); } } } while (0)
#define AT_LSTORE(b) do { *(LAS v4u*)(lds + (b) * AT_KBUF + krow * AT_KP + 16 * kch) = kreg; \
        if (NDT == 2) *(LAS v4u*)(lds + AT_VOFF + (b) * AT_VBUFMAX + krow * VP + 16 * kch) = vreg[0]; \
        else { _Pragma("unroll") for (int i_ = 0; i_ < NVL; ++i_) { const int ix_ = tid + 512 * i_; *(LAS v4u*)(lds + AT_VOFF + (b) * AT_VBUFMAX + (ix_ >> 4) * VP + 16 * (ix_ & 15)) = vreg[i_]; } } } while (0)
    AT_GLOAD(0); AT_LSTORE(0);
    __syncthreads();
    const int vbase = (4 * hi + ((lane & 15) >> 2)) * VP + 32 * ((lane >> 4) & 1) + 8 * (lane & 3);
#pragma unroll 1
    for (int t = 0; t < NT; ++t) {
        const int b = t & 1;
        if (t + 1 < NT) AT_GLOAD(t + 1);
        const LAS unsigned char* Kt = lds + b * AT_KBUF + r32 * AT_KP + 16 * hi;
        const LAS unsigned char* Vt = lds + AT_VOFF + b * AT_VBUFMAX + vbase;
        f32x16 p0, p1;
        { const float nm = -m_run;
#pragma unroll
          for (int r = 0; r < 16; ++r) { p0[r] = nm; p1[r] = nm; } }
#pragma unroll
        for (int s = 0; s < 4; ++s) { const bf16x8_t k0 = *(const LAS bf16x8_t*)(Kt + 32 * s), k1 = *(const LAS bf16x8_t*)(Kt + 32 * AT_KP + 32 * s);
            p0 = __builtin_amdgcn_mfma_f32_32x32x16_bf16(k0, qf[s], p0, 0, 0, 0); p1 = __builtin_amdgcn_mfma_f32_32x32x16_bf16(k1, qf[s], p1, 0, 0, 0); }
        float mx = __builtin_fmaxf(p0[0], p1[0]);
#pragma unroll
        for (int r = 1; r < 16; ++r) mx = __builtin_fmaxf(__builtin_fmaxf(mx, p0[r]), p1[r]);
        mx = fmaxf(mx, __shfl_xor(mx, 32));
        if (t == 0 || __any(mx > AT_THR)) {
            const float dl = (t == 0) ? mx : fmaxf(mx, 0.f), al = __builtin_amdgcn_exp2f(-dl); m_run += dl; l_run *= al;
#pragma unroll
            for (int r = 0; r < 16; ++r) { p0[r] -= dl; p1[r] -= dl; }
            if (hi == 0) wsf[r32] = al;
            LDS_WAIT(); asm volatile("" ::: "memory");
            { f32x4 a4[4];
#pragma unroll
              for (int g4 = 0; g4 < 4; ++g4) a4[g4] = *(const LAS f32x4*)(wsf + 8 * g4 + 4 * hi);
#pragma unroll
              for (int dt = 0; dt < NDT; ++dt)
#pragma unroll
                  for (int r = 0; r < 16; ++r) o[dt][r] *= a4[r >> 2][r & 3]; }
            LDS_WAIT(); asm volatile("" ::: "memory");
        }
        float rs = 0.f;
#pragma unroll
        for (int r = 0; r < 16; ++r) { p0[r] = __builtin_amdgcn_exp2f(p0[r]); p1[r] = __builtin_amdgcn_exp2f(p1[r]); rs += p0[r] + p1[r]; }
        l_run += rs;
        bf16x8_t pf[4];
#pragma unroll
        for (int ks = 0; ks < 4; ++ks) { v4u pw;
#pragma unroll
            for (int dd = 0; dd < 4; ++dd) { const int r = 8 * (ks & 1) + 2 * dd; pw[dd] = (ks < 2) ? pk2(p0[r], p0[r + 1]) : pk2(p1[r], p1[r + 1]); }
            pf[ks] = __builtin_bit_cast(bf16x8_t, pw); }
#pragma unroll
        for (int ks = 0; ks < 4; ++ks)
#pragma unroll
            for (int dt = 0; dt < NDT; ++dt) {
                const v4i16_t lo = __builtin_amdgcn_ds_read_tr16_b64_v4i16((LAS v4i16_t*)(Vt + (16 * ks) * VP + 64 * dt));
                const v4i16_t hh = __builtin_amdgcn_ds_read_tr16_b64_v4i16((LAS v4i16_t*)(Vt + (16 * ks + 8) * VP + 64 * dt));
                const bf16x8_t vf = (bf16x8_t){lo[0], lo[1], lo[2], lo[3], hh[0], hh[1], hh[2], hh[3]};
                o[dt] = __builtin_amdgcn_mfma_f32_32x32x16_bf16(pf[ks], vf, o[dt], 0, 0, 0); }
        if (t + 1 < NT) AT_LSTORE(b ^ 1);
        __syncthreads();
    }
#undef AT_GLOAD
#undef AT_LSTORE
    const float lt = l_run + __shfl_xor(l_run, 32);
    int lane_e = lane; asm volatile("" : "+v"(lane_e));
    const int r32e = lane_e & 31, hie = lane_e >> 5;
    if (hi == 0) wsf[r32] = 1.0f / lt;
    LDS_WAIT(); asm volatile("" ::: "memory");
    f32x4 a4[4];
#pragma unroll
    for (int g4 = 0; g4 < 4; ++g4) a4[g4] = *(const LAS f32x4*)(wsf + 8 * g4 + 4 * hi);
    LDS_WAIT(); asm volatile("" ::: "memory");
#pragma unroll
    for (int dt = 0; dt < NDT; ++dt)
#pragma unroll
        for (int r = 0; r < 16; ++r) { const float val = o[dt][r] * a4[r >> 2][r & 3]; const int off = (32 * w + (r & 3) + 8 * (r >> 2) + 4 * hie) * ldo + 32 * dt + r32e;
            (NDT == 2 ? Obf : Od)[off] = (bf16)f2bf(val); }
}
__device__ __forceinline__ void ph_attn(const Args& a, const Ids& id, LAS unsigned char* lds, int G, int vcu) {
    const bf16 *QA = (const bf16*)(a.ws + id.z + A_QA), *QB = (const bf16*)(a.ws + id.z + A_QB), *KAP = (const bf16*)(a.ws + id.z + A_KAP), *VAP = (const bf16*)(a.ws + id.z + A_VAP), *KBP = (const bf16*)(a.ws + id.z + A_KBP), *VBP = (const bf16*)(a.ws + id.z + A_VBP);
    const bf16 *KAS = (const bf16*)(a.ws + id.z + A_KAS), *VAS = (const bf16*)(a.ws + id.z + A_VAS), *KBS = (const bf16*)(a.ws + id.z + A_KBS), *VBS = (const bf16*)(a.ws + id.z + A_VBS);
    bf16* H = (bf16*)(a.ws + id.z + A_H); bf16* DT = (bf16*)(a.ws + id.z + A_DT);
    for (int s = vcu; s < 256; s += G) {
        const int h8 = s & 7;
#pragma unroll 1
        for (int pass = 0; pass < 2; ++pass) {
            size_t m0, kvrow; int S;
            if (pass == 0) { const int b = s >> 6, qb = (s >> 3) & 7; m0 = (size_t)NPR + b * TS + qb * 256; kvrow = (size_t)b * SKV; S = SKV; }
            else { const int b = s >> 3; m0 = (size_t)b * TP; kvrow = m0; S = TP; }
            const bf16* Ka = (pass == 0 ? KAS : KAP) + kvrow * 128 + (h8 >> 2) * 64; const bf16* Va = (pass == 0 ? VAS : VAP) + kvrow * 128 + (h8 >> 2) * 64;
            const bf16* Kd = (pass == 0 ? KBS : KBP) + kvrow * 512 + h8 * 64; const bf16* Vd = (pass == 0 ? VBS : VBP) + kvrow * 512 + (h8 >> 1) * 128;
            attn_unit<2>(QA + m0 * 512 + h8 * 64, 512, Ka, 128, Va, 128, S, H + m0 * D + h8 * 64, nullptr, D, lds, id);
            attn_unit<4>(QB + m0 * 512 + h8 * 64, 512, Kd, 512, Vd, 512, S, nullptr, DT + m0 * D + h8 * 128, D, lds, id);
        }
    }
}
__device__ __forceinline__ void ph_att_comb(const Args& a, const Ids& id, int layer) {
    const int j = layer >> 1, lane = id.lane; const float lam_init = (layer == 0) ? 0.2f : 0.4707130183435842f;
    const float* lf = a.in[15 + id.z] + j * 256; const float* sg = a.in[16 + id.z] + j * 128;
    const float s01 = wave_sum(lf[lane] * lf[64 + lane]), s23 = wave_sum(lf[128 + lane] * lf[192 + lane]);
    const float lam = expf(s01) - expf(s23) + lam_init;
    const bf16* DT = (const bf16*)(a.ws + id.z + A_DT); bf16* H = (bf16*)(a.ws + id.z + A_H);
    const f32x4 gg = *(const f32x4*)(sg + 4 * (lane & 31)) * (1.0f - lam_init);
    for (int m = id.gw; m < NTOK; m += id.ngw) {
        f32x4 v[4];
#pragma unroll
        for (int hd = 0; hd < 4; ++hd) v[hd] = ld_bf4(DT + (size_t)m * D + 256 * hd + 4 * lane);
        float ss[4];
#pragma unroll
        for (int hd = 0; hd < 4; ++hd) { f32x4 o; o[0] = __shfl_xor(v[hd][0], 32); o[1] = __shfl_xor(v[hd][1], 32); o[2] = __shfl_xor(v[hd][2], 32); o[3] = __shfl_xor(v[hd][3], 32);
            v[hd] = v[hd] - o * lam;
            ss[hd] = (lane < 32) ? (v[hd][0] * v[hd][0] + v[hd][1] * v[hd][1]) + (v[hd][2] * v[hd][2] + v[hd][3] * v[hd][3]) : 0.f; }
        row16_sum4(ss[0], ss[1], ss[2], ss[3]);
#pragma unroll
        for (int hd = 0; hd < 4; ++hd) { const float tot = ss[hd] + __shfl_xor(ss[hd], 16); const float ri = 1.0f / sqrtf(tot * (1.0f / 128.0f) + 1e-6f); const f32x4 o = v[hd] * ri * gg;
            if (lane < 32) *(v2u*)(H + (size_t)m * D + 512 + hd * 128 + 4 * lane) = (v2u){pk2(o[0], o[1]), pk2(o[2], o[3])}; }
    }
}

__device__ __forceinline__ void ph_rw_prep(const Args& a, const Ids& id, int layer) {
    const int j = layer >> 1, lane = id.lane;
    const bf16* RKV = (const bf16*)(a.ws + id.z + A_RKV); float* INV = (float*)(a.ws + id.z + WS_INV);
    const float* kk_c = a.in[28 + id.z] + (size_t)(j * 3 + 0) * D;
    for (int m = id.gw; m < NTOK; m += id.ngw) {
#pragma unroll 4
        for (int h = 0; h < 16; ++h) { const float kv = bf2f(RKV[(size_t)m * 3072 + 1024 + h * 64 + lane]) * kk_c[h * 64 + lane]; const float ss = wave_sum(kv * kv); if (lane == 0) INV[m * 16 + h] = 1.0f / sqrtf(ss + 1e-12f); }
    }
}

constexpr int SC_TC = 16;
constexpr int CK_SLOT = 12288, CK_AH = 0, CK_RH = 2304, CK_KCT = 4608, CK_BCT = 6656, CK_VT = 8704, CK_TM = 9728, CK_LAK = 10240, CK_MRB = 10752, CK_MRK = 11264, CK_GC = 11776;
constexpr int CK_TMP = 8 * CK_SLOT, CK_TMPW = 4608;
constexpr int SC_YOFF = (CK_TMP + 4 * CK_TMPW) / 4;
static_assert((SC_YOFF + 4 * SC_TC * 32) * 4 <= RING_BYTES, "scan LDS");
struct ScDesc { int mbase, T, h, dir, half, b; };
__device__ __forceinline__ void sc_desc(ScDesc& d, int slot, int grp, int c) {
    if (grp == 0) { const int cs = slot >> 1; d.b = cs >> 5; d.h = (cs >> 1) & 15; d.dir = cs & 1; d.half = slot & 1; d.T = TS; d.mbase = NPR + d.b * TS; }
    else { const int pu = slot * 8 + (c >> 4), cp = pu >> 1; d.b = cp >> 5; d.h = (cp >> 1) & 15; d.dir = cp & 1; d.half = pu & 1; d.T = TP; d.mbase = d.b * TP; }
}
__device__ __forceinline__ int sc_tok(const ScDesc& d, int grp, int c, int i) { const int s = (grp == 0 ? c : (c & 15)) * SC_TC + i; return d.mbase + (d.dir ? d.T - 1 - s : s); }
typedef float f32x2 __attribute__((ext_vector_type(2)));
typedef short bf16x4_t __attribute__((ext_vector_type(4)));
#define MF16(a_, b_, c_) __builtin_amdgcn_mfma_f32_16x16x16bf16_1k(a_, b_, c_, 0, 0, 0)
#define MF32(a_, b_, c_) __builtin_amdgcn_mfma_f32_16x16x32_bf16(a_, b_, c_, 0, 0, 0)
__device__ __forceinline__ v2u pk4u(const f32x4 v) { return (v2u){pk2(v[0], v[1]), pk2(v[2], v[3])}; }
__device__ __forceinline__ bf16x4_t pk4(const f32x4 v) { return __builtin_bit_cast(bf16x4_t, pk4u(v)); }
__device__ __forceinline__ f32x2 exp2v(const f32x2 x) { return (f32x2){__builtin_amdgcn_exp2f(x[0]), __builtin_amdgcn_exp2f(x[1])}; }
struct CkRaw { unsigned r[8], k[8], a[8], e[8]; float iv[8]; unsigned v[4]; };
__device__ __forceinline__ void ck_load(CkRaw& R, const Args& a, const Ids& id, int grp, int slot, int c) {
    const int lane = id.lane, kp = lane & 31, th = lane >> 5; ScDesc d; sc_desc(d, slot, grp, c);
    const int sc = (grp == 0 ? c : (c & 15)) * SC_TC, s0 = sc + 8 * th; const int m0 = d.mbase + (d.dir ? d.T - 1 - s0 : s0); const int ms = d.dir ? -1 : 1;
    const unsigned char* bR = a.ws + id.z + A_RKV; const unsigned char* bA = a.ws + id.z + (d.dir ? A_A1 : A_A0); const unsigned char* bE = a.ws + id.z + (d.dir ? A_EW1 : A_EW0); const unsigned char* bI = a.ws + id.z + WS_INV;
    const unsigned oR = (unsigned)m0 * 6144u + (unsigned)(d.h * 128 + 4 * kp), oA = (unsigned)m0 * 2048u + (unsigned)(d.h * 128 + 4 * kp), oI = (unsigned)m0 * 64u + (unsigned)(d.h * 4);
    const unsigned sR = (unsigned)(ms * 6144), sA = (unsigned)(ms * 2048), sI = (unsigned)(ms * 64);
#pragma unroll
    for (int it = 0; it < 8; ++it) {
        R.r[it] = *(const unsigned*)(bR + (oR + it * sR)); R.k[it] = *(const unsigned*)(bR + (oR + it * sR + 2048u)); R.a[it] = *(const unsigned*)(bA + (oA + it * sA)); R.e[it] = *(const unsigned*)(bE + (oA + it * sA));
        R.iv[it] = *(const float*)(bI + (oI + it * sI)); }
    const int ip = lane & 15, tq = lane >> 4, sv = sc + 4 * tq; const int mv = d.mbase + (d.dir ? d.T - 1 - sv : sv);
    const unsigned oV = (unsigned)mv * 6144u + (unsigned)(4096 + d.h * 128 + d.half * 64 + 4 * ip);
#pragma unroll
    for (int x = 0; x < 4; ++x) R.v[x] = *(const unsigned*)(bR + (oV + x * sR));
}
__device__ __forceinline__ void ck_derive(const CkRaw& Rin, const Args& a, const Ids& id, LAS unsigned char* sb, LAS unsigned char* tb, int layer, int grp, int slot, int c) {
    CkRaw R = Rin;
#pragma unroll
    for (int it = 0; it < 8; ++it) asm volatile("" : "+v"(R.r[it]), "+v"(R.k[it]), "+v"(R.a[it]), "+v"(R.e[it]), "+v"(R.iv[it]));
#pragma unroll
    for (int x = 0; x < 4; ++x) asm volatile("" : "+v"(R.v[x]));
    const int lane = id.lane, kp = lane & 31, th = lane >> 5, j = layer >> 1; ScDesc d; sc_desc(d, slot, grp, c);
    const f32x2 kkc = *(const f32x2*)(a.in[28 + id.z] + (size_t)(j * 3 + 0) * D + d.h * 64 + 2 * kp), kac = *(const f32x2*)(a.in[28 + id.z] + (size_t)(j * 3 + 1) * D + d.h * 64 + 2 * kp);
    f32x2 cs = (f32x2){0.f, 0.f};
#pragma unroll
    for (int it = 0; it < 8; ++it) cs = cs + (f32x2){bflo(R.e[it]), bfhi(R.e[it])};
    const f32x2 oth = (f32x2){__shfl_xor(cs[0], 32), __shfl_xor(cs[1], 32)};
    const f32x2 carry = th ? oth : (f32x2){0.f, 0.f}, cumC = cs + oth;
    const f32x2 gC = exp2v(-cumC);
    f32x2 gprev = exp2v(-carry), cum = carry;
    unsigned kct0[4], kct1[4], bct0[4], bct1[4]; f32x2 kcp = (f32x2){0.f, 0.f}, bcp = (f32x2){0.f, 0.f};
#pragma unroll
    for (int it = 0; it < 8; ++it) {
        cum = cum + (f32x2){bflo(R.e[it]), bfhi(R.e[it])}; const f32x2 g = exp2v(-cum), ig = exp2v(cum);
        const f32x2 k2 = (f32x2){bflo(R.k[it]), bfhi(R.k[it])}, a2 = (f32x2){bflo(R.a[it]), bfhi(R.a[it])}, r2 = (f32x2){bflo(R.r[it]), bfhi(R.r[it])};
        const f32x2 kk = k2 * kkc * R.iv[it], Ah = kk * gprev, Bh = kk * a2 * ig, Kh = k2 * ((a2 - 1.0f) * kac + 1.0f) * ig, Rh = r2 * g, Kc = Kh * gC, Bc = Bh * gC;
        gprev = g;
        const int ro = (8 * th + it) * 144 + 4 * kp;
        *(LAS unsigned*)(sb + CK_AH + ro) = pk2(Ah[0], Ah[1]); *(LAS unsigned*)(sb + CK_RH + ro) = pk2(Rh[0], Rh[1]);
        *(LAS unsigned*)(tb + ro) = pk2(Bh[0], Bh[1]); *(LAS unsigned*)(tb + 2304 + ro) = pk2(Kh[0], Kh[1]);
        if (it & 1) { kct0[it >> 1] = pk2(kcp[0], Kc[0]); kct1[it >> 1] = pk2(kcp[1], Kc[1]); bct0[it >> 1] = pk2(bcp[0], Bc[0]); bct1[it >> 1] = pk2(bcp[1], Bc[1]); }
        else { kcp = Kc; bcp = Bc; }
    }
    *(LAS v4u*)(sb + CK_KCT + (2 * kp) * 32 + 16 * th) = (v4u){kct0[0], kct0[1], kct0[2], kct0[3]}; *(LAS v4u*)(sb + CK_KCT + (2 * kp + 1) * 32 + 16 * th) = (v4u){kct1[0], kct1[1], kct1[2], kct1[3]};
    *(LAS v4u*)(sb + CK_BCT + (2 * kp) * 32 + 16 * th) = (v4u){bct0[0], bct0[1], bct0[2], bct0[3]}; *(LAS v4u*)(sb + CK_BCT + (2 * kp + 1) * 32 + 16 * th) = (v4u){bct1[0], bct1[1], bct1[2], bct1[3]};
    if (th == 0) *(LAS f32x2*)(sb + CK_GC + 8 * kp) = gC;
    const int ip = lane & 15, tq = lane >> 4;
    *(LAS v2u*)(sb + CK_VT + (2 * ip) * 32 + 8 * tq) = (v2u){(R.v[0] & 0xffffu) | (R.v[1] << 16), (R.v[2] & 0xffffu) | (R.v[3] << 16)};
    *(LAS v2u*)(sb + CK_VT + (2 * ip + 1) * 32 + 8 * tq) = (v2u){(R.v[0] >> 16) | (R.v[1] & 0xffff0000u), (R.v[2] >> 16) | (R.v[3] & 0xffff0000u)};
}
__device__ __forceinline__ void ck_products(const Ids& id, LAS unsigned char* sb, const LAS unsigned char* tb) {
    const int ln = id.lane & 15, q = id.lane >> 4;
    const f32x4 zero = (f32x4){0.f, 0.f, 0.f, 0.f};
    f32x4 P0 = zero, P1 = zero, P2 = zero, P3 = zero, P4 = zero;
#pragma unroll
    for (int ks = 0; ks < 2; ++ks) { const int fo = ln * 144 + 64 * ks + 16 * q;
        const bf16x8_t ah = *(const LAS bf16x8_t*)(sb + CK_AH + fo), rh = *(const LAS bf16x8_t*)(sb + CK_RH + fo), bh = *(const LAS bf16x8_t*)(tb + fo), kh = *(const LAS bf16x8_t*)(tb + 2304 + fo);
        P0 = MF32(ah, bh, P0);
        P1 = MF32(bh, ah, P1);
        P2 = MF32(kh, ah, P2);
        P3 = MF32(bh, rh, P3);
        P4 = MF32(kh, rh, P4); }
    f32x4 b1, a1, z0, lak, mrb, mrk;
#pragma unroll
    for (int jj = 0; jj < 4; ++jj) { const int row = 4 * q + jj;
        b1[jj] = (ln < row) ? -P0[jj] : 0.f;
        a1[jj] = (row < ln) ? -P1[jj] : 0.f;
        z0[jj] = a1[jj] + ((row == ln) ? 1.f : 0.f);
        lak[jj] = (row < ln) ? P2[jj] : 0.f; mrb[jj] = (row <= ln) ? P3[jj] : 0.f; mrk[jj] = (row <= ln) ? P4[jj] : 0.f; }
    *(LAS v2u*)(sb + CK_LAK + ln * 32 + 8 * q) = pk4u(lak); *(LAS v2u*)(sb + CK_MRB + ln * 32 + 8 * q) = pk4u(mrb); *(LAS v2u*)(sb + CK_MRK + ln * 32 + 8 * q) = pk4u(mrk);
    const bf16x4_t a1b = pk4(a1), b1b = pk4(b1);
    const f32x4 b2 = MF16(a1b, b1b, zero), a2 = MF16(b1b, a1b, zero);
    const bf16x4_t b2b = pk4(b2), a2b = pk4(a2);
    const f32x4 z1 = MF16(b2b, pk4(z0), z0);
    const f32x4 b4 = MF16(a2b, b2b, zero), a4 = MF16(b2b, a2b, zero);
    const bf16x4_t b4b = pk4(b4), a4b = pk4(a4);
    const f32x4 z2 = MF16(b4b, pk4(z1), z1);
    const f32x4 b8 = MF16(a4b, b4b, zero);
    const f32x4 z3 = MF16(pk4(b8), pk4(z2), z2);
    *(LAS v2u*)(sb + CK_TM + ln * 32 + 8 * q) = pk4u(z3);
}
__device__ __forceinline__ void sc_flush(const Args& a, const Ids& id, const LAS float* L, int hw, int slot, int c) {
    bf16* Y = (bf16*)(a.ws + id.z + A_Y);
#pragma unroll
    for (int q = 0; q < 2; ++q) { const int idx = hw * 64 + id.lane + 256 * q, fg = idx >> 8, s = (idx >> 4) & 15, rp = idx & 15; ScDesc d; sc_desc(d, slot, fg, c);
        const f32x2 yv = *(const LAS f32x2*)(L + SC_YOFF + ((c & 1) * 2 + fg) * SC_TC * 32 + s * 32 + 2 * rp);
        *(unsigned*)(Y + ((size_t)d.dir * NTOK + sc_tok(d, fg, c, s)) * D + d.h * 64 + d.half * 32 + 2 * rp) = pk2(yv[0], yv[1]); }
}
__device__ __forceinline__ void ph_rw_scan(const Args& a, const Ids& id, LAS unsigned char* lds, int layer, int G, int vcu) {
    const int j = layer >> 1, lane = id.lane, w = id.wave;
    LAS float* L = (LAS float*)lds;
    constexpr int NC = TS / SC_TC;
    for (int slot = vcu; slot < 256; slot += G) {
        if (w >= 4) {
            const int hw = w - 4, hg = hw >> 1, hp = hw & 1; CkRaw R;
            LAS unsigned char* tb = lds + CK_TMP + hw * CK_TMPW;
            ck_load(R, a, id, hg, slot, hp);
            ck_derive(R, a, id, lds + (hg * 4 + hp) * CK_SLOT, tb, layer, hg, slot, hp);
            if (hp == 0) { ck_products(id, lds + (hg * 4) * CK_SLOT, tb); ck_load(R, a, id, hg, slot, 2); }
            __syncthreads();
#pragma unroll 1
            for (int n = 0; n < NC; ++n) {
                if ((n & 1) == hp) { if (n + 2 < NC) ck_derive(R, a, id, lds + (hg * 4 + ((n + 2) & 3)) * CK_SLOT, tb, layer, hg, slot, n + 2); }
                else { if (n + 3 < NC) ck_load(R, a, id, hg, slot, n + 3); if (n + 1 < NC) ck_products(id, lds + (hg * 4 + ((n + 1) & 3)) * CK_SLOT, tb); }
                if (n > 0) sc_flush(a, id, L, hw, slot, n - 1);
                __syncthreads();
            }
            sc_flush(a, id, L, hw, slot, NC - 1);
        } else {
            const int grp = w >> 1, ln = lane & 15, q = lane >> 4, i0l = 16 * (w & 1);
            const f32x4 zero = (f32x4){0.f, 0.f, 0.f, 0.f};
            f32x4 S0 = zero, S1 = zero, S2 = zero, S3 = zero;
            if (grp == 0) { ScDesc d; sc_desc(d, slot, 0, 0);
                const float* sp = a.in[7 + id.z] + ((((size_t)(d.b * 2 + j) * 2 + d.dir) * 16 + d.h) * 64 + d.half * 32 + i0l + ln) * 64 + 4 * q;
                S0 = *(const f32x4*)sp; S1 = *(const f32x4*)(sp + 16); S2 = *(const f32x4*)(sp + 32); S3 = *(const f32x4*)(sp + 48); }
            __syncthreads();
#pragma unroll 1
            for (int c = 0; c < NC; ++c) {
                if (grp == 1 && (c & 15) == 0) { S0 = zero; S1 = zero; S2 = zero; S3 = zero; }
                const LAS unsigned char* sb = lds + (grp * 4 + (c & 3)) * CK_SLOT;
                const bf16x8_t sf0 = __builtin_bit_cast(bf16x8_t, (v4u){pk2(S0[0], S0[1]), pk2(S0[2], S0[3]), pk2(S1[0], S1[1]), pk2(S1[2], S1[3])});
                const bf16x8_t sf1 = __builtin_bit_cast(bf16x8_t, (v4u){pk2(S2[0], S2[1]), pk2(S2[2], S2[3]), pk2(S3[0], S3[1]), pk2(S3[2], S3[3])});
                const int po = ln * 144 + 8 * q;
                const v2u ah0 = *(const LAS v2u*)(sb + CK_AH + po), ah1 = *(const LAS v2u*)(sb + CK_AH + po + 32), ah2 = *(const LAS v2u*)(sb + CK_AH + po + 64), ah3 = *(const LAS v2u*)(sb + CK_AH + po + 96);
                const v2u rh0 = *(const LAS v2u*)(sb + CK_RH + po), rh1 = *(const LAS v2u*)(sb + CK_RH + po + 32), rh2 = *(const LAS v2u*)(sb + CK_RH + po + 64), rh3 = *(const LAS v2u*)(sb + CK_RH + po + 96);
                const int so = ln * 32 + 8 * q;
                const bf16x4_t vt = *(const LAS bf16x4_t*)(sb + CK_VT + i0l * 32 + so), lak = *(const LAS bf16x4_t*)(sb + CK_LAK + so), mrk = *(const LAS bf16x4_t*)(sb + CK_MRK + so),
                               mrb = *(const LAS bf16x4_t*)(sb + CK_MRB + so), tm = *(const LAS bf16x4_t*)(sb + CK_TM + so);
                f32x4 u0 = MF16(lak, vt, zero), y = MF16(mrk, vt, zero);
                u0 = MF32(__builtin_bit_cast(bf16x8_t, (v4u){ah0.x, ah0.y, ah1.x, ah1.y}), sf0, u0); u0 = MF32(__builtin_bit_cast(bf16x8_t, (v4u){ah2.x, ah2.y, ah3.x, ah3.y}), sf1, u0);
                y = MF32(__builtin_bit_cast(bf16x8_t, (v4u){rh0.x, rh0.y, rh1.x, rh1.y}), sf0, y); y = MF32(__builtin_bit_cast(bf16x8_t, (v4u){rh2.x, rh2.y, rh3.x, rh3.y}), sf1, y);
                const f32x4 gc0 = *(const LAS f32x4*)(sb + CK_GC + 16 * q), gc1 = *(const LAS f32x4*)(sb + CK_GC + 64 + 16 * q), gc2 = *(const LAS f32x4*)(sb + CK_GC + 128 + 16 * q), gc3 = *(const LAS f32x4*)(sb + CK_GC + 192 + 16 * q);
                S0 = MF16(*(const LAS bf16x4_t*)(sb + CK_KCT + so), vt, S0 * gc0); S1 = MF16(*(const LAS bf16x4_t*)(sb + CK_KCT + 512 + so), vt, S1 * gc1);
                S2 = MF16(*(const LAS bf16x4_t*)(sb + CK_KCT + 1024 + so), vt, S2 * gc2); S3 = MF16(*(const LAS bf16x4_t*)(sb + CK_KCT + 1536 + so), vt, S3 * gc3);
                const f32x4 u = MF16(tm, pk4(u0), zero);
                const bf16x4_t nub = pk4(-u);
                y = MF16(mrb, nub, y);
                S0 = MF16(*(const LAS bf16x4_t*)(sb + CK_BCT + so), nub, S0); S1 = MF16(*(const LAS bf16x4_t*)(sb + CK_BCT + 512 + so), nub, S1);
                S2 = MF16(*(const LAS bf16x4_t*)(sb + CK_BCT + 1024 + so), nub, S2); S3 = MF16(*(const LAS bf16x4_t*)(sb + CK_BCT + 1536 + so), nub, S3);
                LAS float* yb = L + SC_YOFF + ((c & 1) * 2 + grp) * SC_TC * 32 + i0l + ln;
#pragma unroll
                for (int jj = 0; jj < 4; ++jj) yb[(4 * q + jj) * 32] = y[jj];
                if (grp == 1 && (c & 15) == 15) { ScDesc d; sc_desc(d, slot, 1, c);
                    float* dp = a.out + id.z + O_ST + ((((size_t)(d.b * 2 + j) * 2 + d.dir) * 16 + d.h) * 64 + d.half * 32 + i0l + ln) * 64 + 4 * q;
                    *(f32x4*)dp = S0; *(f32x4*)(dp + 16) = S1; *(f32x4*)(dp + 32) = S2; *(f32x4*)(dp + 48) = S3; }
                __syncthreads();
            }
        }
        __syncthreads();
    }
}
__device__ __forceinline__ void ph_rw_post(const Args& a, const Ids& id, int layer) {
    const int j = layer >> 1, lane = id.lane;
    const bf16* RKV = (const bf16*)(a.ws + id.z + A_RKV); const bf16* Y = (const bf16*)(a.ws + id.z + A_Y);
    const bf16 *A0 = (const bf16*)(a.ws + id.z + A_A0), *A1 = (const bf16*)(a.ws + id.z + A_A1); bf16* H = (bf16*)(a.ws + id.z + A_H);
    const float* kvec = a.in[28 + id.z] + (size_t)j * 3 * D; const float* lnx = a.in[29 + id.z] + (size_t)j * 2 * D;
    f32x4 ka[4], rk[4], l0[4], l1[4];
#pragma unroll
    for (int q = 0; q < 4; ++q) { const int c = 4 * lane + 256 * q; ka[q] = *(const f32x4*)(kvec + D + c); rk[q] = *(const f32x4*)(kvec + 2 * D + c); l0[q] = *(const f32x4*)(lnx + c); l1[q] = *(const f32x4*)(lnx + D + c); }
    for (int m = id.gw; m < NTOK; m += id.ngw) {
        f32x4 y[4], r[4], k[4], v[4], a0[4], a1[4], g[4];
#pragma unroll
        for (int q = 0; q < 4; ++q) { const int c = 4 * lane + 256 * q; y[q] = ld_bf4(Y + (size_t)m * D + c) + ld_bf4(Y + ((size_t)NTOK + m) * D + c);
            r[q] = ld_bf4(RKV + (size_t)m * 3072 + c); k[q] = ld_bf4(RKV + (size_t)m * 3072 + 1024 + c); v[q] = ld_bf4(RKV + (size_t)m * 3072 + 2048 + c);
            a0[q] = ld_bf4(A0 + (size_t)m * D + c); a1[q] = ld_bf4(A1 + (size_t)m * D + c); g[q] = ld_bf4(H + (size_t)m * D + c); }
        float s[4], qv[4], bs[4];
#pragma unroll
        for (int q = 0; q < 4; ++q) s[q] = (y[q][0] + y[q][1]) + (y[q][2] + y[q][3]);
        row16_sum4(s[0], s[1], s[2], s[3]);
#pragma unroll
        for (int q = 0; q < 4; ++q) { const float mean = s[q] * (1.0f / 64.0f); y[q] = y[q] - mean; qv[q] = (y[q][0] * y[q][0] + y[q][1] * y[q][1]) + (y[q][2] * y[q][2] + y[q][3] * y[q][3]);
            const f32x4 kds = k[q] * ((a0[q] - 1.0f) * ka[q] + 1.0f) + k[q] * ((a1[q] - 1.0f) * ka[q] + 1.0f); const f32x4 t = r[q] * kds * rk[q]; bs[q] = (t[0] + t[1]) + (t[2] + t[3]); }
        row16_sum4(qv[0], qv[1], qv[2], qv[3]);
        row16_sum4(bs[0], bs[1], bs[2], bs[3]);
#pragma unroll
        for (int q = 0; q < 4; ++q) { const float ri = 1.0f / sqrtf(qv[q] * (1.0f / 64.0f) + 64e-5f); const f32x4 o = ((y[q] * ri) * l0[q] + l1[q] + v[q] * bs[q]) * g[q];
            *(v2u*)(H + (size_t)m * D + 4 * lane + 256 * q) = (v2u){pk2(o[0], o[1]), pk2(o[2], o[3])}; }
    }
}

enum Kind { K_PRO = 0, K_NORM0 = 1, K_QKV = 2, K_APOST = 3, K_ATTN = 4, K_ACOMB = 5, K_MIXOUT = 6, K_RNORM = 7, K_MLP1 = 8, K_MLP2 = 9, K_REND = 10,
            K_RMIX = 11, K_RKV = 12, K_RPREP = 13, K_RSCAN = 14, K_RPOST = 15 };
constexpr int NPH = 38;
#ifndef PROBE_MASK
#define PROBE_MASK 0
#endif
#ifndef PROBE_REPS
#define PROBE_REPS 1
#endif
template <int KIND, int LAYER>
__device__ __forceinline__ void run_phase(const Args& a, LAS unsigned char* lds, int G, int bx, int vcu, int wave_s, int rep) {
    Ids id; { int lv; asm volatile("v_mbcnt_lo_u32_b32 %0, -1, 0\n\tv_mbcnt_hi_u32_b32 %0, -1, %0" : "=v"(lv)); int zz; asm volatile("s_mov_b32 %0, 0" : "=s"(zz)); id.lane = lv; id.z = zz; }
    id.wave = wave_s; id.tid = wave_s * 64 + id.lane; id.gw = vcu * NWAVES + id.wave; id.ngw = G * NWAVES;
    constexpr int layer = LAYER;
    if constexpr (KIND == K_PRO) ph_prologue(a, id, lds);
    else if constexpr (KIND == K_NORM0) ph_norm0(a, id);
    else if constexpr (KIND == K_QKV) {
        constexpr int j = layer >> 1;
        pg8::Gemm g{(const bf16*)(a.ws + id.z + A_H), (const bf16*)(a.ws + id.z + W_WINT), NTOK, NQKV, D}; pg8::StaticOrder S; S.init(NTOK, NQKV, G, bx);
        const float* RC = (const float*)(a.ws + id.z + WS_ROPE);
        pg8::EpiQkv<QkvMap> E{a.ws + id.z, a.out + id.z, a.in[14 + id.z] + j * 128, RC, RC + 2048 * 64, j};
        pg8::gemm_phase<pg8::EpiQkv<QkvMap>, pg8::StaticOrder, true, true>(lds + RING_OFF, g, S, E, id.wave);
        { Ids id2 = id; int lv; asm volatile("v_mbcnt_lo_u32_b32 %0, -1, 0\n\tv_mbcnt_hi_u32_b32 %0, -1, %0" : "=v"(lv)); int zz; asm volatile("s_mov_b32 %0, 0" : "=s"(zz));
          id2.lane = lv; id2.z = zz; id2.tid = id.wave * 64 + lv;
          if (G == 256) { if (bx >= 64) { id2.gw = (bx - 64) * NWAVES + id.wave; id2.ngw = 192 * NWAVES; ph_att_cache(a, id2, layer); conv_weights(a, id2, lds, layer, 2); } }
          else { ph_att_cache(a, id2, layer); conv_weights(a, id2, lds, layer, 2); } }
    }
    else if constexpr (KIND == K_MIXOUT) {
        pg8::Gemm g{(const bf16*)(a.ws + id.z + A_H), (const bf16*)(a.ws + id.z + ((layer & 1) ? W_WOT : W_WOUTT)), NTOK, D, D}; pg8::StaticOrder S; S.init(NTOK, D, G, bx);
        pg8::EpiBf16<0> E{(bf16*)(a.ws + id.z + A_M), D, 1 << 20, nullptr, 0};
        pg8::gemm_phase<pg8::EpiBf16<0>, pg8::StaticOrder, true, true>(lds + RING_OFF, g, S, E, id.wave);
    }
    else if constexpr (KIND == K_MLP2) {
        pg8::Gemm g{(const bf16*)(a.ws + id.z + A_HID), (const bf16*)(a.ws + id.z + W_W2T), NTOK, D, FF}; pg8::StaticOrder S; S.init(NTOK, D, G, bx);
        pg8::EpiBf16<0> E{(bf16*)(a.ws + id.z + A_F), D, 1 << 20, nullptr, 0};
        pg8::gemm_phase<pg8::EpiBf16<0>, pg8::StaticOrder, true, true>(lds + RING_OFF, g, S, E, id.wave);
    }
    else if constexpr (KIND == K_MLP1) {
        pg8::Gemm g{(const bf16*)(a.ws + id.z + A_H), (const bf16*)(a.ws + id.z + W_W1T), NTOK, FF, D}; pg8::StaticOrder S; S.init(NTOK, FF, G, bx);
        pg8::EpiBf16<2> E{(bf16*)(a.ws + id.z + A_HID), FF, 1 << 20, nullptr, 0};
        pg8::gemm_phase<pg8::EpiBf16<2>, pg8::StaticOrder, true, true>(lds + RING_OFF, g, S, E, id.wave);
    }
    else if constexpr (KIND == K_RKV) {
        {
            pg8::Gemm g{(const bf16*)(a.ws + id.z + A_A2), (const bf16*)(a.ws + id.z + W_BTL), NTOK, 512, KRKV}; pg8::StaticOrder S; S.init(NTOK, 512, G, bx);
            pg8::EpiL1 E{(bf16*)(a.ws + id.z + A_L1)};
            pg8::gemm_phase<pg8::EpiL1, pg8::StaticOrder, true, true>(lds + RING_OFF, g, S, E, id.wave); }
        {
            pg8::Gemm g{(const bf16*)(a.ws + id.z + A_XS), (const bf16*)(a.ws + id.z + W_BTR), 3 * NTOK, 3072, D}; pg8::RkvOrder S{bx};
            pg8::EpiRkv3 E{(bf16*)(a.ws + id.z + A_RKV)};
            pg8::gemm_phase<pg8::EpiRkv3, pg8::RkvOrder, true, true>(lds + RING_OFF, g, S, E, id.wave); }
    }
    else if constexpr (KIND == K_RPREP) {
        constexpr int j = layer >> 1;
        pg8::Gemm g{(const bf16*)(a.ws + id.z + A_L1), (const bf16*)(a.ws + id.z + W_BT2), NTOK, 5120, 384}; pg8::StaticOrder S; S.init(NTOK, 5120, G, bx);
        static_assert(A_A1 - A_A0 == 32 * MiB && A_EW0 - A_A0 == 64 * MiB && A_EW1 - A_A0 == 96 * MiB, "EpiLora2 output stride");
        pg8::EpiLora2 E{(bf16*)(a.ws + id.z + A_A0), (size_t)16 * MiB, (bf16*)(a.ws + id.z + A_G), a.in[23 + id.z] + (size_t)j * 2 * D, a.in[20 + id.z] + (size_t)j * 2 * D};
        pg8::gemm_phase<pg8::EpiLora2, pg8::StaticOrder, true, true>(lds + RING_OFF, g, S, E, id.wave);
        { Ids id2 = id; int lv; asm volatile("v_mbcnt_lo_u32_b32 %0, -1, 0\n\tv_mbcnt_hi_u32_b32 %0, -1, %0" : "=v"(lv)); int zz; asm volatile("s_mov_b32 %0, 0" : "=s"(zz));
          id2.lane = lv; id2.z = zz; id2.tid = id.wave * 64 + lv; ph_rw_prep(a, id2, layer); }
    }
    else if constexpr (KIND == K_ATTN) ph_attn(a, id, lds, G, vcu);
    else if constexpr (KIND == K_ACOMB) ph_att_comb(a, id, layer);
    else if constexpr (KIND == K_RNORM) ph_resid_norm(a, id, layer, rep + 1 < (((PROBE_MASK >> K_RNORM) & 1) ? PROBE_REPS : 1));
    else if constexpr (KIND == K_REND) ph_resid_end(a, id, lds, layer, rep + 1 < (((PROBE_MASK >> K_REND) & 1) ? PROBE_REPS : 1));
    else if constexpr (KIND == K_RMIX) ph_rw_mix(a, id, layer);
    else if constexpr (KIND == K_RSCAN) { if (rep > 0) { ph_rw_prep(a, id, layer); __syncthreads(); cg::this_grid().sync(); } ph_rw_scan(a, id, lds, layer, G, vcu); }
    else if constexpr (KIND == K_RPOST) ph_rw_post(a, id, layer);
}

__global__ void __launch_bounds__(NWAVES * 64, 2) mega_fwd(Args a) {
    extern __shared__ __attribute__((aligned(16))) unsigned char lds_raw[];
    LAS unsigned char* lds = (LAS unsigned char*)lds_raw;
    const int G = gridDim.x, bx = blockIdx.x; const int vcu = (G % 8 == 0) ? (bx % 8) * (G / 8) + bx / 8 : bx;
    volatile LAS unsigned* MISC = (volatile LAS unsigned*)(lds + MISC_OFF);
    for (int u = threadIdx.x; u < (LDS_BYTES - LDSCTL_OFF) / 4; u += NWAVES * 64) ((LAS unsigned*)(lds + LDSCTL_OFF))[u] = 0u;
    __syncthreads();
#if MK_N_LAUNCHES == 1 && !MK_CG_BARRIER
    XcdBarrier bar = xcd_barrier_post((unsigned*)(a.ws + WS_CTL) + CW_BAR, MISC + 8, threadIdx.x == 0);
#endif
    (void)MISC;
    const int lo = a.ph_lo, hi = a.ph_hi;
    const int wave_s = __builtin_amdgcn_readfirstlane(threadIdx.x >> 6);
#if MK_N_LAUNCHES == 1
#if MK_CG_BARRIER
#define GRID_BAR(ph) cg::this_grid().sync()
#else
#define GRID_BAR(ph) do { if ((ph) == 0) cg::this_grid().sync(); else { int l_; asm volatile("v_mbcnt_lo_u32_b32 %0, -1, 0\n\tv_mbcnt_hi_u32_b32 %0, -1, %0" : "=v"(l_)); xcd_barrier(bar, wave_s == 0 && l_ == 0); } } while (0)
#endif
#else
#define GRID_BAR(ph) do { } while (0)
#endif
#define PHASE(ph, KIND, LAYER) do { if (lo <= (ph) && (ph) < hi) { constexpr int nrep_ = ((PROBE_MASK >> (KIND)) & 1) ? PROBE_REPS : 1; \
        _Pragma("unroll 1") for (int rep_ = 0; rep_ < nrep_; ++rep_) { run_phase<KIND, LAYER>(a, lds, G, bx, vcu, wave_s, rep_); if (rep_ + 1 < nrep_) { __syncthreads(); cg::this_grid().sync(); } } \
        if ((ph) + 1 < hi) GRID_BAR(ph); } } while (0)
#define ATTN_LAYER(p0, L) PHASE((p0) + 0, K_QKV, L); PHASE((p0) + 1, K_ATTN, L); PHASE((p0) + 2, K_ACOMB, L); PHASE((p0) + 3, K_MIXOUT, L); \
        PHASE((p0) + 4, K_RNORM, L); PHASE((p0) + 5, K_MLP1, L); PHASE((p0) + 6, K_MLP2, L); PHASE((p0) + 7, K_REND, L)
#define RWKV_LAYER(p0, L) PHASE((p0) + 0, K_RMIX, L); PHASE((p0) + 1, K_RKV, L); PHASE((p0) + 2, K_RPREP, L); PHASE((p0) + 3, K_RSCAN, L); PHASE((p0) + 4, K_RPOST, L); PHASE((p0) + 5, K_MIXOUT, L); \
        PHASE((p0) + 6, K_RNORM, L); PHASE((p0) + 7, K_MLP1, L); PHASE((p0) + 8, K_MLP2, L); PHASE((p0) + 9, K_REND, L)
    PHASE(0, K_PRO, 0); PHASE(1, K_NORM0, 0);
    ATTN_LAYER(2, 0); RWKV_LAYER(10, 1); ATTN_LAYER(20, 2); RWKV_LAYER(28, 3);
#undef PHASE
#undef ATTN_LAYER
#undef RWKV_LAYER
#undef GRID_BAR
}

extern "C" void kernel_launch(void* const* d_in, const int* in_sizes, int n_in, void* d_out, int out_size, void* d_ws, size_t ws_size, hipStream_t stream) {
    static int grid = 0;
    if (grid == 0) {
        if (n_in != 32 || (size_t)out_size != OUT_TOTAL || ws_size < WS_END) { fprintf(stderr, "kernel_launch: unexpected problem (n_in %d, out %d, ws %zu; need ws >= %zu); nothing launched\n", n_in, out_size, ws_size, (size_t)WS_END); grid = -1; return; }
        int dev = 0, cus = 0, per_cu = 0;
        if (hipGetDevice(&dev) != hipSuccess || hipDeviceGetAttribute(&cus, hipDeviceAttributeMultiprocessorCount, dev) != hipSuccess) { grid = -1; return; }
        if (hipFuncSetAttribute((const void*)mega_fwd, hipFuncAttributeMaxDynamicSharedMemorySize, LDS_BYTES) != hipSuccess) { fprintf(stderr, "kernel_launch: hipFuncSetAttribute failed\n"); grid = -1; return; }
        if (hipOccupancyMaxActiveBlocksPerMultiprocessor(&per_cu, (const void*)mega_fwd, NWAVES * 64, LDS_BYTES) != hipSuccess || per_cu < 1) { fprintf(stderr, "kernel_launch: occupancy query failed (%d)\n", per_cu); (void)hipGetLastError(); per_cu = 1; }
        grid = cus * (per_cu < 1 ? 1 : 1);
        fprintf(stderr, "kernel_launch: %d CUs, occupancy %d/CU, grid %d\n", cus, per_cu, grid);
    }
    if (grid < 0) return;
    (void)in_sizes;
    if (hipMemsetAsync((char*)d_ws + WS_CTL, 0, CTL_ZERO_BYTES, stream) != hipSuccess) { fprintf(stderr, "kernel_launch: memset failed\n"); return; }
    Args a{};
    for (int i = 0; i < 32; ++i) a.in[i] = (const float*)d_in[i];
    a.out = (float*)d_out; a.ws = (unsigned char*)d_ws;
#if MK_N_LAUNCHES == 1
    a.ph_lo = 0; a.ph_hi = NPH;
    void* args[] = {&a};
    hipError_t e = hipLaunchCooperativeKernel((const void*)mega_fwd, dim3(grid), dim3(NWAVES * 64), args, LDS_BYTES, stream);
    if (e != hipSuccess) fprintf(stderr, "kernel_launch: cooperative launch failed: %s (grid %d)\n", hipGetErrorString(e), grid);
#else
    for (int ph = 0; ph < NPH; ++ph) {
        a.ph_lo = ph; a.ph_hi = ph + 1;
        hipLaunchKernelGGL(mega_fwd, dim3(grid), dim3(NWAVES * 64), LDS_BYTES, stream, a);
    }
#endif
}
```

Before: 3.598 ms.

## Fuse residual-end with RWKV token mix, store residual in bf16, restructure scan

Adds a fused phase that does the post-attention residual end and the next RWKV layer's token-shift mixing together, dropping two grid barriers per RWKV pair. The residual stream is now kept in bf16 between layers (fp32 only at the final layer), which halves residual traffic at some cost in precision. The change also swaps the LoRA GEMM for a dedicated tile routine, replaces shuffle reductions with DPP adds, precomputes the bonus term during the scan, and re-lays out the scan LDS into full-head slots. The many coupled edits carry risks of correctness and precision drift.

After: 3.053 ms. 15.1% less time.

```diff
diff --git a/kernel.hip b/kernel.hip
--- a/kernel.hip
+++ b/kernel.hip
@@ -377,13 +377,13 @@
 __device__ __forceinline__ float bf2f(unsigned short h) { return __builtin_bit_cast(float, (unsigned)h << 16); }
 __device__ __forceinline__ float bflo(unsigned w) { return __builtin_bit_cast(float, w << 16); }
 __device__ __forceinline__ float bfhi(unsigned w) { return __builtin_bit_cast(float, w & 0xffff0000u); }
-__device__ __forceinline__ float wave_sum(float v) {
-#pragma unroll
-    for (int o = 1; o < 64; o <<= 1) v += __shfl_xor(v, o);
-    return v;
-}
 __device__ __forceinline__ float sigmoidf_(float x) { return 1.0f / (1.0f + __expf(-x)); }
 __device__ __forceinline__ float rdl(float x, int l) { return __builtin_bit_cast(float, __builtin_amdgcn_readlane(__builtin_bit_cast(int, x), l)); }
+__device__ __forceinline__ float wave_sum(float v) {
+    asm("s_nop 1\n\tv_add_f32_dpp %0, %0, %0 row_ror:8 row_mask:0xf bank_mask:0xf\n\ts_nop 1\n\tv_add_f32_dpp %0, %0, %0 row_ror:4 row_mask:0xf bank_mask:0xf\n\ts_nop 1\n\t"
+        "v_add_f32_dpp %0, %0, %0 row_ror:2 row_mask:0xf bank_mask:0xf\n\ts_nop 1\n\tv_add_f32_dpp %0, %0, %0 row_ror:1 row_mask:0xf bank_mask:0xf\n\ts_nop 1" : "+v"(v));
+    return (rdl(v, 0) + rdl(v, 16)) + (rdl(v, 32) + rdl(v, 48));
+}
 
 #define XB_TMO      128
 #define XB_XCNT(j)  (256  + 64 * (j))
@@ -636,22 +636,25 @@
 }
 __device__ __forceinline__ void ph_resid_norm(const Args& a, const Ids& id, int layer, bool dummy = false) {
     bf16* H = (bf16*)(a.ws + id.z + (dummy ? AR + 224 * MiB : A_H)); float* xout = dummy ? (float*)(a.ws + id.z + A_F) : a.out + id.z + O_X; const bf16* M = (const bf16*)(a.ws + id.z + A_M); const float* g1 = a.in[11 + id.z] + (size_t)(layer * 4 + 1) * D; const float* g2 = a.in[11 + id.z] + (size_t)(layer * 4 + 2) * D;
-    int m = id.gw; RowV xn; RawBf mn; if (m < NTOK) { ld_row(xn, x_row_ptr(a, id, layer, m), id.lane); ld_raw_bf(mn, M + (size_t)m * D, id.lane); }
-    for (; m < NTOK; m += id.ngw) { RowV x = xn, mm, h; cvt_raw_bf(mm, mn);
-        if (m + id.ngw < NTOK) { ld_row(xn, x_row_ptr(a, id, layer, m + id.ngw), id.lane); ld_raw_bf(mn, M + (size_t)(m + id.ngw) * D, id.lane); }
+    int m = id.gw; RowV xn; RawBf xbn, mn;
+    if (m < NTOK) { if (layer == 0) ld_row(xn, x_row_ptr(a, id, 0, m), id.lane); else ld_raw_bf(xbn, (const bf16*)(a.out + id.z + O_X + (size_t)m * D) + ((layer & 1) ? 1024 : 0), id.lane); ld_raw_bf(mn, M + (size_t)m * D, id.lane); }
+    for (; m < NTOK; m += id.ngw) { RowV x, mm, h; if (layer == 0) x = xn; else cvt_raw_bf(x, xbn); cvt_raw_bf(mm, mn);
+        if (m + id.ngw < NTOK) { if (layer == 0) ld_row(xn, x_row_ptr(a, id, 0, m + id.ngw), id.lane); else ld_raw_bf(xbn, (const bf16*)(a.out + id.z + O_X + (size_t)(m + id.ngw) * D) + ((layer & 1) ? 1024 : 0), id.lane);
+                                 ld_raw_bf(mn, M + (size_t)(m + id.ngw) * D, id.lane); }
         const float* md = mod_ptr_(a, id, cond_of(m), layer);
-        resid_add(x, mm, g1, md + 2048, id.lane); st_row(x, xout + (size_t)m * D, id.lane);
+        resid_add(x, mm, g1, md + 2048, id.lane); st_row_bf16(x, (bf16*)(xout + (size_t)m * D), id.lane);
         norm_mod(h, x, g2, md + 4096, md + 3072, id.lane); st_row_bf16(h, H + (size_t)m * D, id.lane); }
 }
 __device__ __forceinline__ void ph_resid_end(const Args& a, const Ids& id, LAS unsigned char* lds, int layer, bool dummy = false) {
     bf16* H = (bf16*)(a.ws + id.z + (dummy ? AR + 96 * MiB : A_H)); float* xout = dummy ? (float*)(a.ws + id.z + AR + 32 * MiB) : a.out + id.z + O_X; const bf16* F = (const bf16*)(a.ws + id.z + A_F); const float* g3 = a.in[11 + id.z] + (size_t)(layer * 4 + 3) * D;
     const bool next_attn = (layer + 1 < DEPTH) && (((layer + 1) & 1) == 0);
     const float* g0n = a.in[11 + id.z] + (size_t)((layer + 1) * 4 + 0) * D;
-    int m = id.gw; RowV xn; RawBf fn; if (m < NTOK) { ld_row(xn, a.out + id.z + O_X + (size_t)m * D, id.lane); ld_raw_bf(fn, F + (size_t)m * D, id.lane); }
-    for (; m < NTOK; m += id.ngw) { RowV x = xn, ff; cvt_raw_bf(ff, fn);
-        if (m + id.ngw < NTOK) { ld_row(xn, a.out + id.z + O_X + (size_t)(m + id.ngw) * D, id.lane); ld_raw_bf(fn, F + (size_t)(m + id.ngw) * D, id.lane); }
+    int m = id.gw; RawBf xbn, fn; if (m < NTOK) { ld_raw_bf(xbn, (const bf16*)(a.out + id.z + O_X + (size_t)m * D), id.lane); ld_raw_bf(fn, F + (size_t)m * D, id.lane); }
+    for (; m < NTOK; m += id.ngw) { RowV x, ff; cvt_raw_bf(x, xbn); cvt_raw_bf(ff, fn);
+        if (m + id.ngw < NTOK) { ld_raw_bf(xbn, (const bf16*)(a.out + id.z + O_X + (size_t)(m + id.ngw) * D), id.lane); ld_raw_bf(fn, F + (size_t)(m + id.ngw) * D, id.lane); }
         const float* md = mod_ptr_(a, id, cond_of(m), layer);
-        resid_add(x, ff, g3, md + 5120, id.lane); st_row(x, xout + (size_t)m * D, id.lane);
+        resid_add(x, ff, g3, md + 5120, id.lane);
+        if (layer + 1 == DEPTH) st_row(x, xout + (size_t)m * D, id.lane); else st_row_bf16(x, (bf16*)(xout + (size_t)m * D), id.lane);
         if (next_attn) { RowV h; const float* mdn = mod_ptr_(a, id, cond_of(m), layer + 1); norm_mod(h, x, g0n, mdn + 1024, mdn + 0, id.lane); st_row_bf16(h, H + (size_t)m * D, id.lane); } }
     if (layer + 1 < DEPTH) conv_weights(a, id, lds, layer + 1, next_attn ? 1 : 3);
 }
@@ -663,13 +666,15 @@
         RowV hp, hc, hn, xr;
 #pragma unroll
         for (int q = 0; q < 4; ++q) hp.v[q] = (f32x4){0.f, 0.f, 0.f, 0.f};
-        if (t0 > 0) { ld_row(xr, xp - D, id.lane); norm_mod(hp, xr, g0, md + 1024, md + 0, id.lane); }
-        ld_row(xr, xp, id.lane); norm_mod(hc, xr, g0, md + 1024, md + 0, id.lane);
+        if (t0 > 0) { ld_row_bf16(xr, (const bf16*)(xp - D), id.lane); norm_mod(hp, xr, g0, md + 1024, md + 0, id.lane); }
+        ld_row_bf16(xr, (const bf16*)xp, id.lane); norm_mod(hc, xr, g0, md + 1024, md + 0, id.lane);
+        RawBf nx; if (t0 + 1 < T) ld_raw_bf(nx, (const bf16*)(xp + D), id.lane);
 #pragma unroll 1
         for (int i = 0; i < 8; ++i) {
 #pragma unroll
             for (int q = 0; q < 4; ++q) hn.v[q] = (f32x4){0.f, 0.f, 0.f, 0.f};
-            if (t0 + i + 1 < T) { ld_row(xr, xp + (size_t)(i + 1) * D, id.lane); norm_mod(hn, xr, g0, md + 1024, md + 0, id.lane); }
+            const RawBf cu = nx; if (i + 2 <= 8 && t0 + i + 2 < T) ld_raw_bf(nx, (const bf16*)(xp + (size_t)(i + 2) * D), id.lane);
+            if (t0 + i + 1 < T) { cvt_raw_bf(xr, cu); norm_mod(hn, xr, g0, md + 1024, md + 0, id.lane); }
             RowV xx;
 #pragma unroll
             for (int q = 0; q < 4; ++q) xx.v[q] = (hp.v[q] + hn.v[q]) * 0.5f - hc.v[q];
@@ -682,6 +687,44 @@
             hp = hc; hc = hn;
         }
     }
+}
+
+__device__ __forceinline__ void ph_rend_mix(const Args& a, const Ids& id, LAS unsigned char* lds, int layer) {
+    const int nl = layer + 1;
+    bf16* A2 = (bf16*)(a.ws + id.z + A_A2); bf16* XS = (bf16*)(a.ws + id.z + A_XS); const bf16* F = (const bf16*)(a.ws + id.z + A_F);
+    const float* g3 = a.in[11 + id.z] + (size_t)(layer * 4 + 3) * D; const float* g0 = a.in[11 + id.z] + (size_t)(nl * 4 + 0) * D; const float* mu6 = a.in[17 + id.z] + (size_t)(nl >> 1) * 6 * D;
+    for (int g8 = id.gw; g8 < NTOK / 8; g8 += id.ngw) {
+        const int m0 = g8 * 8; const int t0 = (m0 < NPR) ? (m0 & (TP - 1)) : ((m0 - NPR) & (TS - 1)); const int T = (m0 < NPR) ? TP : TS;
+        const float* mdp = mod_ptr_(a, id, cond_of(m0), layer); const float* md = mod_ptr_(a, id, cond_of(m0), nl);
+        float* xp = a.out + id.z + O_X + (size_t)m0 * D; const bf16* fp = F + (size_t)m0 * D;
+        RowV hp, hc, hn, xr, fr; RawBf nx, nf;
+#pragma unroll
+        for (int q = 0; q < 4; ++q) hp.v[q] = (f32x4){0.f, 0.f, 0.f, 0.f};
+        if (t0 > 0) { ld_row_bf16(xr, (const bf16*)(xp - D), id.lane); ld_row_bf16(fr, fp - D, id.lane); resid_add(xr, fr, g3, mdp + 5120, id.lane); norm_mod(hp, xr, g0, md + 1024, md + 0, id.lane); }
+        ld_row_bf16(xr, (const bf16*)xp, id.lane); ld_row_bf16(fr, fp, id.lane); resid_add(xr, fr, g3, mdp + 5120, id.lane); st_row_bf16(xr, (bf16*)xp + 1024, id.lane);
+        norm_mod(hc, xr, g0, md + 1024, md + 0, id.lane);
+        if (t0 + 1 < T) { ld_raw_bf(nx, (const bf16*)(xp + D), id.lane); ld_raw_bf(nf, fp + D, id.lane); }
+#pragma unroll 1
+        for (int i = 0; i < 8; ++i) {
+#pragma unroll
+            for (int q = 0; q < 4; ++q) hn.v[q] = (f32x4){0.f, 0.f, 0.f, 0.f};
+            const RawBf cu = nx, cf = nf; if (i + 2 <= 8 && t0 + i + 2 < T) { ld_raw_bf(nx, (const bf16*)(xp + (size_t)(i + 2) * D), id.lane); ld_raw_bf(nf, fp + (size_t)(i + 2) * D, id.lane); }
+            if (t0 + i + 1 < T) { cvt_raw_bf(xr, cu); cvt_raw_bf(fr, cf); resid_add(xr, fr, g3, mdp + 5120, id.lane);
+                if (i + 1 < 8) st_row_bf16(xr, (bf16*)(xp + (size_t)(i + 1) * D) + 1024, id.lane);
+                norm_mod(hn, xr, g0, md + 1024, md + 0, id.lane); }
+            RowV xx;
+#pragma unroll
+            for (int q = 0; q < 4; ++q) xx.v[q] = (hp.v[q] + hn.v[q]) * 0.5f - hc.v[q];
+            st_row_bf16(hc, A2 + (size_t)(m0 + i) * KRKV, id.lane); st_row_bf16(xx, A2 + (size_t)(m0 + i) * KRKV + D, id.lane);
+#pragma unroll
+            for (int p = 0; p < 3; ++p) { const float* mu = mu6 + (size_t)(p == 0 ? 0 : p + 1) * D; RowV xm;
+#pragma unroll
+                for (int q = 0; q < 4; ++q) xm.v[q] = hc.v[q] + xx.v[q] * ((const f32x4*)mu)[id.lane + 64 * q];
+                st_row_bf16(xm, XS + ((size_t)p * NTOK + m0 + i) * D, id.lane); }
+            hp = hc; hc = hn;
+        }
+    }
+    conv_weights(a, id, lds, nl, 3);
 }
 
 __device__ __forceinline__ void row16_sum4(float& a, float& b, float& c, float& d) {
@@ -850,122 +893,256 @@
     }
 }
 
+__device__ __forceinline__ void lora2_phase(LAS unsigned char* lds, const bf16* A, const bf16* Bt, const pg8::EpiLora2& E, int G, int bx, const Ids& id) {
+    const int wid = id.wave, lane = id.lane, tid = id.tid, wr = wid >> 2, wc = wid & 3, fr = lane & 15, fq = lane >> 4;
+    constexpr int PT = 144;
+    LAS unsigned char* As = lds; LAS unsigned char* Bs = lds + 256 * PT;
+    const int colr = 32 * wc + 8 * (fr >> 2) + (fr & 3);
+#pragma unroll 1
+    for (int u = bx; u < 256; u += G) {
+        const int pm = u >> 2, pn = 16 + (u & 3); const int kofs = 256, nch = 2;
+        f32x4 acc[2][2][4][2];
+#pragma unroll
+        for (int ai = 0; ai < 2; ++ai)
+#pragma unroll
+            for (int bj = 0; bj < 2; ++bj)
+#pragma unroll
+                for (int m = 0; m < 4; ++m) { acc[ai][bj][m][0] = (f32x4){0.f, 0.f, 0.f, 0.f}; acc[ai][bj][m][1] = (f32x4){0.f, 0.f, 0.f, 0.f}; }
+#pragma unroll 1
+        for (int ch = 0; ch < nch; ++ch) {
+            const bf16* Ag = A + (size_t)(pm * 256) * 384 + kofs + 64 * ch; const bf16* Bg = Bt + (size_t)(pn * 256) * 384 + kofs + 64 * ch;
+#pragma unroll
+            for (int i = 0; i < 4; ++i) { const int idx = tid + 512 * i, r = idx >> 3, c8 = idx & 7;
+                *(LAS v4u*)(As + r * PT + 16 * c8) = *(const v4u*)(Ag + (size_t)r * 384 + 8 * c8); *(LAS v4u*)(Bs + r * PT + 16 * c8) = *(const v4u*)(Bg + (size_t)r * 384 + 8 * c8); }
+            __syncthreads();
+#pragma unroll
+            for (int ks = 0; ks < 2; ++ks) {
+                bf16x8_t bo[2][4], ao[2][2];
+#pragma unroll
+                for (int ai = 0; ai < 2; ++ai)
+#pragma unroll
+                    for (int m = 0; m < 4; ++m) bo[ai][m] = *(const LAS bf16x8_t*)(As + (128 * ai + 64 * wr + 16 * m + fr) * PT + 64 * ks + 16 * fq);
+#pragma unroll
+                for (int bj = 0; bj < 2; ++bj)
+#pragma unroll
+                    for (int n = 0; n < 2; ++n) ao[bj][n] = *(const LAS bf16x8_t*)(Bs + (128 * bj + colr + 4 * n) * PT + 64 * ks + 16 * fq);
+#pragma unroll
+                for (int ai = 0; ai < 2; ++ai)
+#pragma unroll
+                    for (int bj = 0; bj < 2; ++bj)
+#pragma unroll
+                        for (int m = 0; m < 4; ++m)
+#pragma unroll
+                            for (int n = 0; n < 2; ++n) acc[ai][bj][m][n] = __builtin_amdgcn_mfma_f32_16x16x32_bf16(ao[bj][n], bo[ai][m], acc[ai][bj][m][n], 0, 0, 0);
+            }
+            __syncthreads();
+        }
+        E(acc, pg8::Unit{pm, pn}, wr, wc, fr, fq);
+    }
+}
 __device__ __forceinline__ void ph_rw_prep(const Args& a, const Ids& id, int layer) {
-    const int j = layer >> 1, lane = id.lane;
-    const bf16* RKV = (const bf16*)(a.ws + id.z + A_RKV); float* INV = (float*)(a.ws + id.z + WS_INV);
-    const float* kk_c = a.in[28 + id.z] + (size_t)(j * 3 + 0) * D;
-    for (int m = id.gw; m < NTOK; m += id.ngw) {
-#pragma unroll 4
-        for (int h = 0; h < 16; ++h) { const float kv = bf2f(RKV[(size_t)m * 3072 + 1024 + h * 64 + lane]) * kk_c[h * 64 + lane]; const float ss = wave_sum(kv * kv); if (lane == 0) INV[m * 16 + h] = 1.0f / sqrtf(ss + 1e-12f); }
+    const int j = layer >> 1, lane = id.lane, h = lane >> 2, qd = lane & 3;
+    const bf16* RKV = (const bf16*)(a.ws + id.z + A_RKV) + 1024 + h * 64 + 16 * qd; float* INV = (float*)(a.ws + id.z + WS_INV);
+    const f32x4* kc = (const f32x4*)(a.in[28 + id.z] + (size_t)(j * 3 + 0) * D + h * 64 + 16 * qd);
+    const f32x4 c0 = kc[0], c1 = kc[1], c2 = kc[2], c3 = kc[3];
+    int m = id.gw; v4u wa, wb; if (m < NTOK) { wa = *(const v4u*)(RKV + (size_t)m * 3072); wb = *(const v4u*)(RKV + (size_t)m * 3072 + 8); }
+    for (; m < NTOK; m += id.ngw) {
+        const v4u w0 = wa, w1 = wb;
+        if (m + id.ngw < NTOK) { wa = *(const v4u*)(RKV + (size_t)(m + id.ngw) * 3072); wb = *(const v4u*)(RKV + (size_t)(m + id.ngw) * 3072 + 8); }
+        const f32x4 t0 = (f32x4){bflo(w0.x), bfhi(w0.x), bflo(w0.y), bfhi(w0.y)} * c0, t1 = (f32x4){bflo(w0.z), bfhi(w0.z), bflo(w0.w), bfhi(w0.w)} * c1,
+                    t2 = (f32x4){bflo(w1.x), bfhi(w1.x), bflo(w1.y), bfhi(w1.y)} * c2, t3 = (f32x4){bflo(w1.z), bfhi(w1.z), bflo(w1.w), bfhi(w1.w)} * c3;
+        const f32x4 q4 = t0 * t0 + t1 * t1 + t2 * t2 + t3 * t3;
+        float s = (q4[0] + q4[1]) + (q4[2] + q4[3]);
+        asm("s_nop 1\n\tv_add_f32_dpp %0, %0, %0 quad_perm:[1,0,3,2] row_mask:0xf bank_mask:0xf\n\ts_nop 1\n\tv_add_f32_dpp %0, %0, %0 quad_perm:[2,3,0,1] row_mask:0xf bank_mask:0xf\n\ts_nop 1" : "+v"(s));
+        if (qd == 0) INV[m * 16 + h] = 1.0f / sqrtf(s + 1e-12f);
     }
 }
 
 constexpr int SC_TC = 16;
-constexpr int CK_SLOT = 12288, CK_AH = 0, CK_RH = 2304, CK_KCT = 4608, CK_BCT = 6656, CK_VT = 8704, CK_TM = 9728, CK_LAK = 10240, CK_MRB = 10752, CK_MRK = 11264, CK_GC = 11776;
-constexpr int CK_TMP = 8 * CK_SLOT, CK_TMPW = 4608;
-constexpr int SC_YOFF = (CK_TMP + 4 * CK_TMPW) / 4;
-static_assert((SC_YOFF + 4 * SC_TC * 32) * 4 <= RING_BYTES, "scan LDS");
-struct ScDesc { int mbase, T, h, dir, half, b; };
-__device__ __forceinline__ void sc_desc(ScDesc& d, int slot, int grp, int c) {
-    if (grp == 0) { const int cs = slot >> 1; d.b = cs >> 5; d.h = (cs >> 1) & 15; d.dir = cs & 1; d.half = slot & 1; d.T = TS; d.mbase = NPR + d.b * TS; }
-    else { const int pu = slot * 8 + (c >> 4), cp = pu >> 1; d.b = cp >> 5; d.h = (cp >> 1) & 15; d.dir = cp & 1; d.half = pu & 1; d.T = TP; d.mbase = d.b * TP; }
-}
-__device__ __forceinline__ int sc_tok(const ScDesc& d, int grp, int c, int i) { const int s = (grp == 0 ? c : (c & 15)) * SC_TC + i; return d.mbase + (d.dir ? d.T - 1 - s : s); }
+constexpr int CK_AH = 0, CK_RH = 2560, CK_VT = 5120, CK_KCT = 7680, CK_BCT = 10240, CK_TM = 12288, CK_LAK = 12800, CK_MRB = 13312, CK_MRK = 13824, CK_GC = 14336, CK_SLOT = 16384;
+constexpr int CK_TMP = 4 * CK_SLOT, CK_TMPW = 4608;
+constexpr int SC_YOFF = (CK_TMP + 2 * CK_TMPW) / 4;
+constexpr int CK_BSL = (SC_YOFF + 2 * SC_TC * 64) * 4;
+static_assert(CK_BSL + 1024 <= RING_BYTES, "scan LDS");
+constexpr size_t A_BS = AR + 208 * MiB;
+constexpr int CK_AEW = CK_BSL + 1024;
+constexpr int CK_L1F = CK_AEW + 2 * 4608;
+static_assert(CK_L1F + 2 * 4096 <= RING_BYTES, "scan LDS");
+constexpr int SC_NC = TS / SC_TC;
+struct ScDesc { int mbase, T, h, dir, b; };
+__device__ __forceinline__ void sc_desc(ScDesc& d, int slot, int c) {
+    if (slot < 128) { d.b = slot >> 5; d.h = (slot >> 1) & 15; d.dir = slot & 1; d.T = TS; d.mbase = NPR + d.b * TS; }
+    else { const int cp = (slot - 128) * 8 + (c >> 4); d.b = cp >> 5; d.h = (cp >> 1) & 15; d.dir = cp & 1; d.T = TP; d.mbase = d.b * TP; }
+}
+__device__ __forceinline__ int sc_cbase(int slot, int c) { return (slot < 128 ? c : (c & 15)) * SC_TC; }
+__device__ __forceinline__ int sc_tok(const ScDesc& d, int s) { return d.mbase + (d.dir ? d.T - 1 - s : s); }
 typedef float f32x2 __attribute__((ext_vector_type(2)));
 typedef short bf16x4_t __attribute__((ext_vector_type(4)));
-#define MF16(a_, b_, c_) __builtin_amdgcn_mfma_f32_16x16x16bf16_1k(a_, b_, c_, 0, 0, 0)
 #define MF32(a_, b_, c_) __builtin_amdgcn_mfma_f32_16x16x32_bf16(a_, b_, c_, 0, 0, 0)
+__device__ __forceinline__ f32x4 mf16_pad(const bf16x4_t a, const bf16x4_t b, const f32x4 c) {
+    const bf16x8_t a8 = (bf16x8_t){a[0], a[1], a[2], a[3], 0, 0, 0, 0}, b8 = (bf16x8_t){b[0], b[1], b[2], b[3], 0, 0, 0, 0};
+    return __builtin_amdgcn_mfma_f32_16x16x32_bf16(a8, b8, c, 0, 0, 0);
+}
+#define MF16(a_, b_, c_) mf16_pad(a_, b_, c_)
 __device__ __forceinline__ v2u pk4u(const f32x4 v) { return (v2u){pk2(v[0], v[1]), pk2(v[2], v[3])}; }
 __device__ __forceinline__ bf16x4_t pk4(const f32x4 v) { return __builtin_bit_cast(bf16x4_t, pk4u(v)); }
 __device__ __forceinline__ f32x2 exp2v(const f32x2 x) { return (f32x2){__builtin_amdgcn_exp2f(x[0]), __builtin_amdgcn_exp2f(x[1])}; }
-struct CkRaw { unsigned r[8], k[8], a[8], e[8]; float iv[8]; unsigned v[4]; };
-__device__ __forceinline__ void ck_load(CkRaw& R, const Args& a, const Ids& id, int grp, int slot, int c) {
-    const int lane = id.lane, kp = lane & 31, th = lane >> 5; ScDesc d; sc_desc(d, slot, grp, c);
-    const int sc = (grp == 0 ? c : (c & 15)) * SC_TC, s0 = sc + 8 * th; const int m0 = d.mbase + (d.dir ? d.T - 1 - s0 : s0); const int ms = d.dir ? -1 : 1;
-    const unsigned char* bR = a.ws + id.z + A_RKV; const unsigned char* bA = a.ws + id.z + (d.dir ? A_A1 : A_A0); const unsigned char* bE = a.ws + id.z + (d.dir ? A_EW1 : A_EW0); const unsigned char* bI = a.ws + id.z + WS_INV;
-    const unsigned oR = (unsigned)m0 * 6144u + (unsigned)(d.h * 128 + 4 * kp), oA = (unsigned)m0 * 2048u + (unsigned)(d.h * 128 + 4 * kp), oI = (unsigned)m0 * 64u + (unsigned)(d.h * 4);
-    const unsigned sR = (unsigned)(ms * 6144), sA = (unsigned)(ms * 2048), sI = (unsigned)(ms * 64);
-#pragma unroll
-    for (int it = 0; it < 8; ++it) {
-        R.r[it] = *(const unsigned*)(bR + (oR + it * sR)); R.k[it] = *(const unsigned*)(bR + (oR + it * sR + 2048u)); R.a[it] = *(const unsigned*)(bA + (oA + it * sA)); R.e[it] = *(const unsigned*)(bE + (oA + it * sA));
+template <int CTRL> __device__ __forceinline__ float dpp_f(float v) { return __builtin_bit_cast(float, __builtin_amdgcn_update_dpp(0, __builtin_bit_cast(int, v), CTRL, 0xf, 0xf, true)); }
+__device__ __forceinline__ float bperm_f(int srclane, float v) { return __builtin_bit_cast(float, __builtin_amdgcn_ds_bpermute(srclane << 2, __builtin_bit_cast(int, v))); }
+struct CkKv { f32x2 kkc, kac, rkc; };
+struct CkRaw { unsigned r[2], k[2]; float iv[2]; unsigned v[2]; bf16x8_t lf[4]; };
+__device__ __forceinline__ void ck_load(CkRaw& R, const Args& a, const Ids& id, int slot, int c, int hq) {
+    const int lane = id.lane, kp = 8 * hq + (lane & 7), tq = lane >> 3; ScDesc d; sc_desc(d, slot, c);
+    const int s0 = sc_cbase(slot, c) + 2 * tq; const int m0 = sc_tok(d, s0); const int ms = d.dir ? -1 : 1;
+    const unsigned char* bR = a.ws + id.z + A_RKV; const unsigned char* bI = a.ws + id.z + WS_INV;
+    const unsigned oR = (unsigned)m0 * 6144u + (unsigned)(d.h * 128 + 4 * kp), oI = (unsigned)m0 * 64u + (unsigned)(d.h * 4);
+    const unsigned sR = (unsigned)(ms * 6144), sI = (unsigned)(ms * 64);
+#pragma unroll
+    for (int it = 0; it < 2; ++it) {
+        R.r[it] = *(const unsigned*)(bR + (oR + it * sR)); R.k[it] = *(const unsigned*)(bR + (oR + it * sR + 2048u)); R.v[it] = *(const unsigned*)(bR + (oR + it * sR + 4096u));
         R.iv[it] = *(const float*)(bI + (oI + it * sI)); }
-    const int ip = lane & 15, tq = lane >> 4, sv = sc + 4 * tq; const int mv = d.mbase + (d.dir ? d.T - 1 - sv : sv);
-    const unsigned oV = (unsigned)mv * 6144u + (unsigned)(4096 + d.h * 128 + d.half * 64 + 4 * ip);
-#pragma unroll
-    for (int x = 0; x < 4; ++x) R.v[x] = *(const unsigned*)(bR + (oV + x * sR));
-}
-__device__ __forceinline__ void ck_derive(const CkRaw& Rin, const Args& a, const Ids& id, LAS unsigned char* sb, LAS unsigned char* tb, int layer, int grp, int slot, int c) {
+    if (hq == 3) { const int c2 = c + 2 < SC_NC ? c + 2 : SC_NC - 1; ScDesc d2; sc_desc(d2, slot, c2);
+        const bf16* L1 = (const bf16*)(a.ws + id.z + A_L1) + (size_t)sc_tok(d2, sc_cbase(slot, c2) + (lane & 15)) * 384 + 8 * (lane >> 4) + 64 * d2.dir;
+        R.lf[0] = *(const bf16x8_t*)(L1 + 128); R.lf[1] = *(const bf16x8_t*)(L1 + 160); R.lf[2] = *(const bf16x8_t*)L1; R.lf[3] = *(const bf16x8_t*)(L1 + 32); }
+}
+__device__ __forceinline__ void ck_derive(const CkRaw& Rin, const Args& a, const Ids& id, LAS unsigned char* sb, LAS unsigned char* tb, LAS unsigned char* bsl, const LAS unsigned char* aew, LAS unsigned char* l1f, CkKv& kv, int layer, int slot, int c, int hq, bool tail = false) {
+    if (tail) asm volatile("s_waitcnt vmcnt(0)" ::: "memory");
+    else if (hq == 3) asm volatile("s_waitcnt vmcnt(12)" ::: "memory"); else asm volatile("s_waitcnt vmcnt(8)" ::: "memory");
     CkRaw R = Rin;
 #pragma unroll
-    for (int it = 0; it < 8; ++it) asm volatile("" : "+v"(R.r[it]), "+v"(R.k[it]), "+v"(R.a[it]), "+v"(R.e[it]), "+v"(R.iv[it]));
-#pragma unroll
-    for (int x = 0; x < 4; ++x) asm volatile("" : "+v"(R.v[x]));
-    const int lane = id.lane, kp = lane & 31, th = lane >> 5, j = layer >> 1; ScDesc d; sc_desc(d, slot, grp, c);
-    const f32x2 kkc = *(const f32x2*)(a.in[28 + id.z] + (size_t)(j * 3 + 0) * D + d.h * 64 + 2 * kp), kac = *(const f32x2*)(a.in[28 + id.z] + (size_t)(j * 3 + 1) * D + d.h * 64 + 2 * kp);
-    f32x2 cs = (f32x2){0.f, 0.f};
-#pragma unroll
-    for (int it = 0; it < 8; ++it) cs = cs + (f32x2){bflo(R.e[it]), bfhi(R.e[it])};
-    const f32x2 oth = (f32x2){__shfl_xor(cs[0], 32), __shfl_xor(cs[1], 32)};
-    const f32x2 carry = th ? oth : (f32x2){0.f, 0.f}, cumC = cs + oth;
+    for (int it = 0; it < 2; ++it) asm volatile("" : "+v"(R.r[it]), "+v"(R.k[it]), "+v"(R.iv[it]), "+v"(R.v[it]));
+    if (hq == 3) { asm volatile("" : "+v"(R.lf[0]), "+v"(R.lf[1]), "+v"(R.lf[2]), "+v"(R.lf[3]));
+#pragma unroll
+        for (int f = 0; f < 4; ++f) *(LAS bf16x8_t*)(l1f + f * 1024 + id.lane * 16) = R.lf[f]; }
+    const int lane = id.lane, kp = 8 * hq + (lane & 7), tq = lane >> 3, j = layer >> 1; ScDesc d; sc_desc(d, slot, c);
+    if (slot < 128 ? c == 0 : (c & 15) == 0) {
+        const float* kvp = a.in[28 + id.z] + (size_t)(j * 3) * D + d.h * 64 + 2 * kp;
+        kv.kkc = *(const f32x2*)kvp; kv.kac = *(const f32x2*)(kvp + D); kv.rkc = *(const f32x2*)(kvp + 2 * D);
+        asm volatile("s_waitcnt vmcnt(0)" : "+v"(kv.kkc), "+v"(kv.kac), "+v"(kv.rkc) :: "memory"); }
+    const f32x2 kkc = kv.kkc, kac = kv.kac;
+    const unsigned ra0 = *(const LAS unsigned*)(aew + (2 * tq) * 144 + 4 * kp), ra1 = *(const LAS unsigned*)(aew + (2 * tq + 1) * 144 + 4 * kp);
+    const unsigned re0 = *(const LAS unsigned*)(aew + 2304 + (2 * tq) * 144 + 4 * kp), re1 = *(const LAS unsigned*)(aew + 2304 + (2 * tq + 1) * 144 + 4 * kp);
+    const f32x2 e0 = (f32x2){bflo(re0), bfhi(re0)}, e1 = (f32x2){bflo(re1), bfhi(re1)}, tot = e0 + e1;
+    const int tl = ((lane & 7) << 3) | (lane >> 3), ts = lane & 7;
+    const f32x2 yt = (f32x2){bperm_f(tl, tot[0]), bperm_f(tl, tot[1])};
+    const float m1 = ts >= 1 ? 1.f : 0.f, m2 = ts >= 2 ? 1.f : 0.f, m4 = ts >= 4 ? 1.f : 0.f;
+    const f32x2 p1 = yt + (f32x2){dpp_f<0x111>(yt[0]), dpp_f<0x111>(yt[1])} * m1;
+    const f32x2 p2 = p1 + (f32x2){dpp_f<0x112>(p1[0]), dpp_f<0x112>(p1[1])} * m2;
+    const f32x2 p3 = p2 + (f32x2){dpp_f<0x114>(p2[0]), dpp_f<0x114>(p2[1])} * m4;
+    f32x2 ct = yt + (f32x2){dpp_f<0xB1>(yt[0]), dpp_f<0xB1>(yt[1])};
+    ct = ct + (f32x2){dpp_f<0x4E>(ct[0]), dpp_f<0x4E>(ct[1])};
+    ct = ct + (f32x2){dpp_f<0x141>(ct[0]), dpp_f<0x141>(ct[1])};
+    const f32x2 s3 = (f32x2){bperm_f(tl, p3[0]), bperm_f(tl, p3[1])}, cumC = (f32x2){bperm_f(tl, ct[0]), bperm_f(tl, ct[1])};
+    const f32x2 carry = s3 - tot;
     const f32x2 gC = exp2v(-cumC);
     f32x2 gprev = exp2v(-carry), cum = carry;
-    unsigned kct0[4], kct1[4], bct0[4], bct1[4]; f32x2 kcp = (f32x2){0.f, 0.f}, bcp = (f32x2){0.f, 0.f};
-#pragma unroll
-    for (int it = 0; it < 8; ++it) {
-        cum = cum + (f32x2){bflo(R.e[it]), bfhi(R.e[it])}; const f32x2 g = exp2v(-cum), ig = exp2v(cum);
-        const f32x2 k2 = (f32x2){bflo(R.k[it]), bfhi(R.k[it])}, a2 = (f32x2){bflo(R.a[it]), bfhi(R.a[it])}, r2 = (f32x2){bflo(R.r[it]), bfhi(R.r[it])};
-        const f32x2 kk = k2 * kkc * R.iv[it], Ah = kk * gprev, Bh = kk * a2 * ig, Kh = k2 * ((a2 - 1.0f) * kac + 1.0f) * ig, Rh = r2 * g, Kc = Kh * gC, Bc = Bh * gC;
+    f32x2 kcp = (f32x2){0.f, 0.f}, bcp = (f32x2){0.f, 0.f};
+    const f32x2 rkc = kv.rkc; float bon0 = 0.f, bon1 = 0.f;
+#pragma unroll
+    for (int it = 0; it < 2; ++it) {
+        cum = cum + (it == 0 ? e0 : e1); const f32x2 g = exp2v(-cum), ig = exp2v(cum);
+        const f32x2 k2 = (f32x2){bflo(R.k[it]), bfhi(R.k[it])}, a2 = (f32x2){bflo(it == 0 ? ra0 : ra1), bfhi(it == 0 ? ra0 : ra1)}, r2 = (f32x2){bflo(R.r[it]), bfhi(R.r[it])};
+        const f32x2 kdv = k2 * ((a2 - 1.0f) * kac + 1.0f);
+        const f32x2 kk = k2 * kkc * R.iv[it], Ah = kk * gprev, Bh = kk * a2 * ig, Kh = kdv * ig, Rh = r2 * g, Kc = Kh * gC, Bc = Bh * gC;
+        { const f32x2 bp = r2 * kdv * rkc; if (it == 0) bon0 = bp[0] + bp[1]; else bon1 = bp[0] + bp[1]; }
         gprev = g;
-        const int ro = (8 * th + it) * 144 + 4 * kp;
+        const int ro = (2 * tq + it) * 144 + 4 * kp;
         *(LAS unsigned*)(sb + CK_AH + ro) = pk2(Ah[0], Ah[1]); *(LAS unsigned*)(sb + CK_RH + ro) = pk2(Rh[0], Rh[1]);
         *(LAS unsigned*)(tb + ro) = pk2(Bh[0], Bh[1]); *(LAS unsigned*)(tb + 2304 + ro) = pk2(Kh[0], Kh[1]);
-        if (it & 1) { kct0[it >> 1] = pk2(kcp[0], Kc[0]); kct1[it >> 1] = pk2(kcp[1], Kc[1]); bct0[it >> 1] = pk2(bcp[0], Bc[0]); bct1[it >> 1] = pk2(bcp[1], Bc[1]); }
+        if (it == 1) { *(LAS unsigned*)(sb + CK_KCT + (2 * kp) * 32 + 4 * tq) = pk2(kcp[0], Kc[0]); *(LAS unsigned*)(sb + CK_KCT + (2 * kp + 1) * 32 + 4 * tq) = pk2(kcp[1], Kc[1]);
+                       *(LAS unsigned*)(sb + CK_BCT + (2 * kp) * 32 + 4 * tq) = pk2(bcp[0], Bc[0]); *(LAS unsigned*)(sb + CK_BCT + (2 * kp + 1) * 32 + 4 * tq) = pk2(bcp[1], Bc[1]); }
         else { kcp = Kc; bcp = Bc; }
     }
-    *(LAS v4u*)(sb + CK_KCT + (2 * kp) * 32 + 16 * th) = (v4u){kct0[0], kct0[1], kct0[2], kct0[3]}; *(LAS v4u*)(sb + CK_KCT + (2 * kp + 1) * 32 + 16 * th) = (v4u){kct1[0], kct1[1], kct1[2], kct1[3]};
-    *(LAS v4u*)(sb + CK_BCT + (2 * kp) * 32 + 16 * th) = (v4u){bct0[0], bct0[1], bct0[2], bct0[3]}; *(LAS v4u*)(sb + CK_BCT + (2 * kp + 1) * 32 + 16 * th) = (v4u){bct1[0], bct1[1], bct1[2], bct1[3]};
-    if (th == 0) *(LAS f32x2*)(sb + CK_GC + 8 * kp) = gC;
-    const int ip = lane & 15, tq = lane >> 4;
-    *(LAS v2u*)(sb + CK_VT + (2 * ip) * 32 + 8 * tq) = (v2u){(R.v[0] & 0xffffu) | (R.v[1] << 16), (R.v[2] & 0xffffu) | (R.v[3] << 16)};
-    *(LAS v2u*)(sb + CK_VT + (2 * ip + 1) * 32 + 8 * tq) = (v2u){(R.v[0] >> 16) | (R.v[1] & 0xffff0000u), (R.v[2] >> 16) | (R.v[3] & 0xffff0000u)};
-}
-__device__ __forceinline__ void ck_products(const Ids& id, LAS unsigned char* sb, const LAS unsigned char* tb) {
+    if (tq == 0) *(LAS f32x2*)(sb + CK_GC + 8 * kp) = gC;
+    asm volatile("s_nop 1\n\t"
+        "v_add_f32_dpp %0, %0, %0 quad_perm:[1,0,3,2] row_mask:0xf bank_mask:0xf\n\tv_add_f32_dpp %1, %1, %1 quad_perm:[1,0,3,2] row_mask:0xf bank_mask:0xf\n\ts_nop 1\n\t"
+        "v_add_f32_dpp %0, %0, %0 quad_perm:[2,3,0,1] row_mask:0xf bank_mask:0xf\n\tv_add_f32_dpp %1, %1, %1 quad_perm:[2,3,0,1] row_mask:0xf bank_mask:0xf\n\ts_nop 1\n\t"
+        "v_add_f32_dpp %0, %0, %0 row_half_mirror row_mask:0xf bank_mask:0xf\n\tv_add_f32_dpp %1, %1, %1 row_half_mirror row_mask:0xf bank_mask:0xf\n\ts_nop 1" : "+v"(bon0), "+v"(bon1));
+    if ((lane & 7) == 0) *(LAS f32x2*)(bsl + (hq * 16 + 2 * tq) * 4) = (f32x2){bon0, bon1};
+    *(LAS unsigned*)(sb + CK_VT + (2 * kp) * 32 + 4 * tq) = (R.v[0] & 0xffffu) | (R.v[1] << 16);
+    *(LAS unsigned*)(sb + CK_VT + (2 * kp + 1) * 32 + 4 * tq) = (R.v[0] >> 16) | (R.v[1] & 0xffff0000u);
+}
+struct CkAew { bf16x8_t la0, la1, le0, le1, wa0, wa1, we0, we1; f32x4 ba, be; };
+__device__ __forceinline__ void ck_aew_load(CkAew& F, const Args& a, const Ids& id, int layer, int slot, int c, int w) {
+    const int lane = id.lane, ln = lane & 15, q = lane >> 4, j = layer >> 1; ScDesc d; sc_desc(d, slot, c);
+    const int tok = sc_tok(d, sc_cbase(slot, c) + ln);
+    const int ka = 128 + 64 * d.dir, ke = 64 * d.dir;
+    const bf16* L1 = (const bf16*)(a.ws + id.z + A_L1) + (size_t)tok * 384 + 8 * q;
+    const bf16* W2 = (const bf16*)(a.ws + id.z + W_BT2) + (size_t)(d.h * 64 + 16 * w + ln) * 384 + 8 * q;
+    const bf16* Wa = W2 + (size_t)(d.dir * 1024) * 384 + ka; const bf16* We = W2 + (size_t)((2 + d.dir) * 1024) * 384 + ke;
+    F.la0 = *(const bf16x8_t*)(L1 + ka); F.la1 = *(const bf16x8_t*)(L1 + ka + 32); F.le0 = *(const bf16x8_t*)(L1 + ke); F.le1 = *(const bf16x8_t*)(L1 + ke + 32);
+    F.wa0 = *(const bf16x8_t*)Wa; F.wa1 = *(const bf16x8_t*)(Wa + 32); F.we0 = *(const bf16x8_t*)We; F.we1 = *(const bf16x8_t*)(We + 32);
+    const size_t bo = (size_t)j * 2 * D + d.dir * 1024 + d.h * 64 + 16 * w + 4 * q;
+    F.ba = *(const f32x4*)(a.in[23 + id.z] + bo); F.be = *(const f32x4*)(a.in[20 + id.z] + bo);
+}
+__device__ __forceinline__ void ck_aew_loadW(CkAew& F, const Args& a, const Ids& id, int layer, int slot, int c, int w) {
+    const int lane = id.lane, ln = lane & 15, q = lane >> 4, j = layer >> 1; ScDesc d; sc_desc(d, slot, c);
+    const int ka = 128 + 64 * d.dir, ke = 64 * d.dir;
+    const bf16* W2 = (const bf16*)(a.ws + id.z + W_BT2) + (size_t)(d.h * 64 + 16 * w + ln) * 384 + 8 * q;
+    const bf16* Wa = W2 + (size_t)(d.dir * 1024) * 384 + ka; const bf16* We = W2 + (size_t)((2 + d.dir) * 1024) * 384 + ke;
+    F.wa0 = *(const bf16x8_t*)Wa; F.wa1 = *(const bf16x8_t*)(Wa + 32); F.we0 = *(const bf16x8_t*)We; F.we1 = *(const bf16x8_t*)(We + 32);
+    const size_t bo = (size_t)j * 2 * D + d.dir * 1024 + d.h * 64 + 16 * w + 4 * q;
+    F.ba = *(const f32x4*)(a.in[23 + id.z] + bo); F.be = *(const f32x4*)(a.in[20 + id.z] + bo);
+}
+__device__ __forceinline__ void ck_aew_finish(CkAew& F, const Ids& id, LAS unsigned char* dst, int w, const LAS unsigned char* l1f = nullptr) {
+    if (l1f) { F.la0 = *(const LAS bf16x8_t*)(l1f + id.lane * 16); F.la1 = *(const LAS bf16x8_t*)(l1f + 1024 + id.lane * 16); F.le0 = *(const LAS bf16x8_t*)(l1f + 2048 + id.lane * 16); F.le1 = *(const LAS bf16x8_t*)(l1f + 3072 + id.lane * 16); }
+    asm volatile("s_waitcnt vmcnt(0)" : "+v"(F.la0), "+v"(F.la1), "+v"(F.le0), "+v"(F.le1), "+v"(F.wa0), "+v"(F.wa1), "+v"(F.we0), "+v"(F.we1), "+v"(F.ba), "+v"(F.be) :: "memory");
     const int ln = id.lane & 15, q = id.lane >> 4;
     const f32x4 zero = (f32x4){0.f, 0.f, 0.f, 0.f};
-    f32x4 P0 = zero, P1 = zero, P2 = zero, P3 = zero, P4 = zero;
-#pragma unroll
-    for (int ks = 0; ks < 2; ++ks) { const int fo = ln * 144 + 64 * ks + 16 * q;
-        const bf16x8_t ah = *(const LAS bf16x8_t*)(sb + CK_AH + fo), rh = *(const LAS bf16x8_t*)(sb + CK_RH + fo), bh = *(const LAS bf16x8_t*)(tb + fo), kh = *(const LAS bf16x8_t*)(tb + 2304 + fo);
-        P0 = MF32(ah, bh, P0);
-        P1 = MF32(bh, ah, P1);
-        P2 = MF32(kh, ah, P2);
-        P3 = MF32(bh, rh, P3);
-        P4 = MF32(kh, rh, P4); }
-    f32x4 b1, a1, z0, lak, mrb, mrk;
-#pragma unroll
-    for (int jj = 0; jj < 4; ++jj) { const int row = 4 * q + jj;
-        b1[jj] = (ln < row) ? -P0[jj] : 0.f;
-        a1[jj] = (row < ln) ? -P1[jj] : 0.f;
-        z0[jj] = a1[jj] + ((row == ln) ? 1.f : 0.f);
-        lak[jj] = (row < ln) ? P2[jj] : 0.f; mrb[jj] = (row <= ln) ? P3[jj] : 0.f; mrk[jj] = (row <= ln) ? P4[jj] : 0.f; }
-    *(LAS v2u*)(sb + CK_LAK + ln * 32 + 8 * q) = pk4u(lak); *(LAS v2u*)(sb + CK_MRB + ln * 32 + 8 * q) = pk4u(mrb); *(LAS v2u*)(sb + CK_MRK + ln * 32 + 8 * q) = pk4u(mrk);
-    const bf16x4_t a1b = pk4(a1), b1b = pk4(b1);
-    const f32x4 b2 = MF16(a1b, b1b, zero), a2 = MF16(b1b, a1b, zero);
-    const bf16x4_t b2b = pk4(b2), a2b = pk4(a2);
-    const f32x4 z1 = MF16(b2b, pk4(z0), z0);
-    const f32x4 b4 = MF16(a2b, b2b, zero), a4 = MF16(b2b, a2b, zero);
-    const bf16x4_t b4b = pk4(b4), a4b = pk4(a4);
-    const f32x4 z2 = MF16(b4b, pk4(z1), z1);
-    const f32x4 b8 = MF16(a4b, b4b, zero);
-    const f32x4 z3 = MF16(pk4(b8), pk4(z2), z2);
-    *(LAS v2u*)(sb + CK_TM + ln * 32 + 8 * q) = pk4u(z3);
-}
-__device__ __forceinline__ void sc_flush(const Args& a, const Ids& id, const LAS float* L, int hw, int slot, int c) {
+    f32x4 da = MF32(F.wa0, F.la0, zero); da = MF32(F.wa1, F.la1, da);
+    f32x4 de = MF32(F.we0, F.le0, zero); de = MF32(F.we1, F.le1, de);
+#pragma unroll
+    for (int jj = 0; jj < 4; ++jj) {
+        da[jj] = __builtin_amdgcn_rcpf(1.0f + __builtin_amdgcn_exp2f(-1.4426950408889634f * (da[jj] + F.ba[jj])));
+        de[jj] = 0.8750387749719753f * __builtin_amdgcn_rcpf(1.0f + __builtin_amdgcn_exp2f(-1.4426950408889634f * (de[jj] + F.be[jj]))); }
+    *(LAS v2u*)(dst + ln * 144 + 2 * (16 * w + 4 * q)) = pk4u(da); *(LAS v2u*)(dst + 2304 + ln * 144 + 2 * (16 * w + 4 * q)) = pk4u(de);
+}
+__device__ __forceinline__ void ck_products(const Ids& id, LAS unsigned char* sb, const LAS unsigned char* tb, int hq) {
+    const int ln = id.lane & 15, q = id.lane >> 4;
+    const f32x4 zero = (f32x4){0.f, 0.f, 0.f, 0.f};
+    if (hq == 0) {
+        f32x4 P0 = zero, P1 = zero;
+#pragma unroll
+        for (int ks = 0; ks < 2; ++ks) { const int fo = ln * 144 + 64 * ks + 16 * q;
+            const bf16x8_t ah = *(const LAS bf16x8_t*)(sb + CK_AH + fo), bh = *(const LAS bf16x8_t*)(tb + fo);
+            P0 = MF32(ah, bh, P0);
+            P1 = MF32(bh, ah, P1); }
+        f32x4 b1, a1, z0;
+#pragma unroll
+        for (int jj = 0; jj < 4; ++jj) { const int row = 4 * q + jj;
+            b1[jj] = (ln < row) ? -P0[jj] : 0.f;
+            a1[jj] = (row < ln) ? -P1[jj] : 0.f;
+            z0[jj] = a1[jj] + ((row == ln) ? 1.f : 0.f); }
+        const bf16x4_t a1b = pk4(a1), b1b = pk4(b1);
+        const f32x4 b2 = MF16(a1b, b1b, zero), a2 = MF16(b1b, a1b, zero);
+        const bf16x4_t b2b = pk4(b2), a2b = pk4(a2);
+        const f32x4 z1 = MF16(b2b, pk4(z0), z0);
+        const f32x4 b4 = MF16(a2b, b2b, zero), a4 = MF16(b2b, a2b, zero);
+        const bf16x4_t b4b = pk4(b4), a4b = pk4(a4);
+        const f32x4 z2 = MF16(b4b, pk4(z1), z1);
+        const f32x4 b8 = MF16(a4b, b4b, zero);
+        const f32x4 z3 = MF16(pk4(b8), pk4(z2), z2);
+        *(LAS v2u*)(sb + CK_TM + ln * 32 + 8 * q) = pk4u(z3);
+    } else {
+        const LAS unsigned char* pa = tb + (hq == 2 ? 0 : 2304); const LAS unsigned char* pb = sb + (hq == 1 ? CK_AH : CK_RH);
+        f32x4 P = zero;
+#pragma unroll
+        for (int ks = 0; ks < 2; ++ks) { const int fo = ln * 144 + 64 * ks + 16 * q; P = MF32(*(const LAS bf16x8_t*)(pa + fo), *(const LAS bf16x8_t*)(pb + fo), P); }
+        f32x4 m;
+#pragma unroll
+        for (int jj = 0; jj < 4; ++jj) { const int row = 4 * q + jj; m[jj] = ((hq == 1) ? (row < ln) : (row <= ln)) ? P[jj] : 0.f; }
+        *(LAS v2u*)(sb + (hq == 1 ? CK_LAK : (hq == 2 ? CK_MRB : CK_MRK)) + ln * 32 + 8 * q) = pk4u(m);
+    }
+}
+__device__ __forceinline__ void sc_flush(const Args& a, const Ids& id, const LAS float* L, int hq, int slot, int c) {
     bf16* Y = (bf16*)(a.ws + id.z + A_Y);
-#pragma unroll
-    for (int q = 0; q < 2; ++q) { const int idx = hw * 64 + id.lane + 256 * q, fg = idx >> 8, s = (idx >> 4) & 15, rp = idx & 15; ScDesc d; sc_desc(d, slot, fg, c);
-        const f32x2 yv = *(const LAS f32x2*)(L + SC_YOFF + ((c & 1) * 2 + fg) * SC_TC * 32 + s * 32 + 2 * rp);
-        *(unsigned*)(Y + ((size_t)d.dir * NTOK + sc_tok(d, fg, c, s)) * D + d.h * 64 + d.half * 32 + 2 * rp) = pk2(yv[0], yv[1]); }
+    ScDesc d; sc_desc(d, slot, c); const int cb = sc_cbase(slot, c);
+#pragma unroll
+    for (int qq = 0; qq < 2; ++qq) { const int idx = hq * 64 + id.lane + 256 * qq, s = idx >> 5, rp = idx & 31;
+        const f32x2 yv = *(const LAS f32x2*)(L + SC_YOFF + (c & 1) * SC_TC * 64 + s * 64 + 2 * rp);
+        *(unsigned*)(Y + ((size_t)d.dir * NTOK + sc_tok(d, cb + s)) * D + d.h * 64 + 2 * rp) = pk2(yv[0], yv[1]); }
+    if (hq == 0 && id.lane < 16) { const LAS float* bl = L + CK_BSL / 4 + (c & 3) * 64 + id.lane;
+        ((float*)(a.ws + id.z + A_BS))[((size_t)d.dir * NTOK + sc_tok(d, cb + id.lane)) * 16 + d.h] = (bl[0] + bl[16]) + (bl[32] + bl[48]); }
 }
 __device__ __forceinline__ void ph_rw_scan(const Args& a, const Ids& id, LAS unsigned char* lds, int layer, int G, int vcu) {
     const int j = layer >> 1, lane = id.lane, w = id.wave;
@@ -973,32 +1150,52 @@
     constexpr int NC = TS / SC_TC;
     for (int slot = vcu; slot < 256; slot += G) {
         if (w >= 4) {
-            const int hw = w - 4, hg = hw >> 1, hp = hw & 1; CkRaw R;
-            LAS unsigned char* tb = lds + CK_TMP + hw * CK_TMPW;
-            ck_load(R, a, id, hg, slot, hp);
-            ck_derive(R, a, id, lds + (hg * 4 + hp) * CK_SLOT, tb, layer, hg, slot, hp);
-            if (hp == 0) { ck_products(id, lds + (hg * 4) * CK_SLOT, tb); ck_load(R, a, id, hg, slot, 2); }
+            const int hq = w - 4; CkRaw R0, R1; CkKv kv;
+            __builtin_amdgcn_s_setprio(2);
+            LAS unsigned char* tg = lds + CK_TMP;
+            ck_load(R0, a, id, slot, 0, hq); ck_load(R1, a, id, slot, 1, hq);
+            __syncthreads();
+            ck_derive(R0, a, id, lds, tg, lds + CK_BSL, lds + CK_AEW, lds + CK_L1F, kv, layer, slot, 0, hq);
+            ck_load(R0, a, id, slot, 2, hq);
+            ck_derive(R1, a, id, lds + CK_SLOT, tg + CK_TMPW, lds + CK_BSL + 256, lds + CK_AEW + 4608, lds + CK_L1F + 4096, kv, layer, slot, 1, hq);
+            ck_load(R1, a, id, slot, 3, hq);
+            __syncthreads();
+            ck_products(id, lds, tg, hq);
             __syncthreads();
 #pragma unroll 1
-            for (int n = 0; n < NC; ++n) {
-                if ((n & 1) == hp) { if (n + 2 < NC) ck_derive(R, a, id, lds + (hg * 4 + ((n + 2) & 3)) * CK_SLOT, tb, layer, hg, slot, n + 2); }
-                else { if (n + 3 < NC) ck_load(R, a, id, hg, slot, n + 3); if (n + 1 < NC) ck_products(id, lds + (hg * 4 + ((n + 1) & 3)) * CK_SLOT, tb); }
-                if (n > 0) sc_flush(a, id, L, hw, slot, n - 1);
+            for (int n = 0; n < NC; n += 2) {
+                ck_products(id, lds + ((n + 1) & 3) * CK_SLOT, tg + CK_TMPW, hq);
+                if (n + 2 < NC) ck_derive(R0, a, id, lds + ((n + 2) & 3) * CK_SLOT, tg, lds + CK_BSL + ((n + 2) & 3) * 256, lds + CK_AEW, lds + CK_L1F, kv, layer, slot, n + 2, hq, n + 3 >= NC);
+                if (n > 0) sc_flush(a, id, L, hq, slot, n - 1);
+                if (n + 4 < NC) ck_load(R0, a, id, slot, n + 4, hq);
+                __syncthreads();
+                if (n + 2 < NC) ck_products(id, lds + ((n + 2) & 3) * CK_SLOT, tg, hq);
+                if (n + 3 < NC) ck_derive(R1, a, id, lds + ((n + 3) & 3) * CK_SLOT, tg + CK_TMPW, lds + CK_BSL + ((n + 3) & 3) * 256, lds + CK_AEW + 4608, lds + CK_L1F + 4096, kv, layer, slot, n + 3, hq, n + 4 >= NC);
+                sc_flush(a, id, L, hq, slot, n);
+                if (n + 5 < NC) ck_load(R1, a, id, slot, n + 5, hq);
                 __syncthreads();
             }
-            sc_flush(a, id, L, hw, slot, NC - 1);
+            sc_flush(a, id, L, hq, slot, NC - 1);
+            __builtin_amdgcn_s_setprio(0);
         } else {
-            const int grp = w >> 1, ln = lane & 15, q = lane >> 4, i0l = 16 * (w & 1);
+            const int ln = lane & 15, q = lane >> 4, i0l = 16 * w; const bool prompt = slot >= 128;
             const f32x4 zero = (f32x4){0.f, 0.f, 0.f, 0.f};
             f32x4 S0 = zero, S1 = zero, S2 = zero, S3 = zero;
-            if (grp == 0) { ScDesc d; sc_desc(d, slot, 0, 0);
-                const float* sp = a.in[7 + id.z] + ((((size_t)(d.b * 2 + j) * 2 + d.dir) * 16 + d.h) * 64 + d.half * 32 + i0l + ln) * 64 + 4 * q;
+            if (!prompt) { ScDesc d; sc_desc(d, slot, 0);
+                const float* sp = a.in[7 + id.z] + ((((size_t)(d.b * 2 + j) * 2 + d.dir) * 16 + d.h) * 64 + i0l + ln) * 64 + 4 * q;
                 S0 = *(const f32x4*)sp; S1 = *(const f32x4*)(sp + 16); S2 = *(const f32x4*)(sp + 32); S3 = *(const f32x4*)(sp + 48); }
+            CkAew F;
+            ck_aew_load(F, a, id, layer, slot, 0, w); ck_aew_finish(F, id, lds + CK_AEW, w);
+            ck_aew_load(F, a, id, layer, slot, 1, w); ck_aew_finish(F, id, lds + CK_AEW + 4608, w);
+            __syncthreads();
+            __syncthreads();
+            ck_aew_load(F, a, id, layer, slot, 2, w); ck_aew_finish(F, id, lds + CK_AEW, w);
             __syncthreads();
 #pragma unroll 1
             for (int c = 0; c < NC; ++c) {
-                if (grp == 1 && (c & 15) == 0) { S0 = zero; S1 = zero; S2 = zero; S3 = zero; }
-                const LAS unsigned char* sb = lds + (grp * 4 + (c & 3)) * CK_SLOT;
+                if (prompt && (c & 15) == 0) { S0 = zero; S1 = zero; S2 = zero; S3 = zero; }
+                if (c + 3 < NC && prompt && ((c + 3) & 15) == 0) ck_aew_loadW(F, a, id, layer, slot, c + 3, w);
+                const LAS unsigned char* sb = lds + (c & 3) * CK_SLOT;
                 const bf16x8_t sf0 = __builtin_bit_cast(bf16x8_t, (v4u){pk2(S0[0], S0[1]), pk2(S0[2], S0[3]), pk2(S1[0], S1[1]), pk2(S1[2], S1[3])});
                 const bf16x8_t sf1 = __builtin_bit_cast(bf16x8_t, (v4u){pk2(S2[0], S2[1]), pk2(S2[2], S2[3]), pk2(S3[0], S3[1]), pk2(S3[2], S3[3])});
                 const int po = ln * 144 + 8 * q;
@@ -1018,12 +1215,13 @@
                 y = MF16(mrb, nub, y);
                 S0 = MF16(*(const LAS bf16x4_t*)(sb + CK_BCT + so), nub, S0); S1 = MF16(*(const LAS bf16x4_t*)(sb + CK_BCT + 512 + so), nub, S1);
                 S2 = MF16(*(const LAS bf16x4_t*)(sb + CK_BCT + 1024 + so), nub, S2); S3 = MF16(*(const LAS bf16x4_t*)(sb + CK_BCT + 1536 + so), nub, S3);
-                LAS float* yb = L + SC_YOFF + ((c & 1) * 2 + grp) * SC_TC * 32 + i0l + ln;
-#pragma unroll
-                for (int jj = 0; jj < 4; ++jj) yb[(4 * q + jj) * 32] = y[jj];
-                if (grp == 1 && (c & 15) == 15) { ScDesc d; sc_desc(d, slot, 1, c);
-                    float* dp = a.out + id.z + O_ST + ((((size_t)(d.b * 2 + j) * 2 + d.dir) * 16 + d.h) * 64 + d.half * 32 + i0l + ln) * 64 + 4 * q;
+                LAS float* yb = L + SC_YOFF + (c & 1) * SC_TC * 64 + i0l + ln;
+#pragma unroll
+                for (int jj = 0; jj < 4; ++jj) yb[(4 * q + jj) * 64] = y[jj];
+                if (prompt && (c & 15) == 15) { ScDesc d; sc_desc(d, slot, c);
+                    float* dp = a.out + id.z + O_ST + ((((size_t)(d.b * 2 + j) * 2 + d.dir) * 16 + d.h) * 64 + i0l + ln) * 64 + 4 * q;
                     *(f32x4*)dp = S0; *(f32x4*)(dp + 16) = S1; *(f32x4*)(dp + 32) = S2; *(f32x4*)(dp + 48) = S3; }
+                if (c + 3 < NC) ck_aew_finish(F, id, lds + CK_AEW + ((c + 3) & 1) * 4608, w, lds + CK_L1F + ((c + 3) & 1) * 4096);
                 __syncthreads();
             }
         }
@@ -1033,26 +1231,23 @@
 __device__ __forceinline__ void ph_rw_post(const Args& a, const Ids& id, int layer) {
     const int j = layer >> 1, lane = id.lane;
     const bf16* RKV = (const bf16*)(a.ws + id.z + A_RKV); const bf16* Y = (const bf16*)(a.ws + id.z + A_Y);
-    const bf16 *A0 = (const bf16*)(a.ws + id.z + A_A0), *A1 = (const bf16*)(a.ws + id.z + A_A1); bf16* H = (bf16*)(a.ws + id.z + A_H);
-    const float* kvec = a.in[28 + id.z] + (size_t)j * 3 * D; const float* lnx = a.in[29 + id.z] + (size_t)j * 2 * D;
-    f32x4 ka[4], rk[4], l0[4], l1[4];
-#pragma unroll
-    for (int q = 0; q < 4; ++q) { const int c = 4 * lane + 256 * q; ka[q] = *(const f32x4*)(kvec + D + c); rk[q] = *(const f32x4*)(kvec + 2 * D + c); l0[q] = *(const f32x4*)(lnx + c); l1[q] = *(const f32x4*)(lnx + D + c); }
+    const float* BS = (const float*)(a.ws + id.z + A_BS); bf16* H = (bf16*)(a.ws + id.z + A_H);
+    const float* lnx = a.in[29 + id.z] + (size_t)j * 2 * D;
+    f32x4 l0[4], l1[4];
+#pragma unroll
+    for (int q = 0; q < 4; ++q) { const int c = 4 * lane + 256 * q; l0[q] = *(const f32x4*)(lnx + c); l1[q] = *(const f32x4*)(lnx + D + c); }
     for (int m = id.gw; m < NTOK; m += id.ngw) {
-        f32x4 y[4], r[4], k[4], v[4], a0[4], a1[4], g[4];
+        f32x4 y[4], v[4], g[4]; float s[4], qv[4], bs[4];
 #pragma unroll
         for (int q = 0; q < 4; ++q) { const int c = 4 * lane + 256 * q; y[q] = ld_bf4(Y + (size_t)m * D + c) + ld_bf4(Y + ((size_t)NTOK + m) * D + c);
-            r[q] = ld_bf4(RKV + (size_t)m * 3072 + c); k[q] = ld_bf4(RKV + (size_t)m * 3072 + 1024 + c); v[q] = ld_bf4(RKV + (size_t)m * 3072 + 2048 + c);
-            a0[q] = ld_bf4(A0 + (size_t)m * D + c); a1[q] = ld_bf4(A1 + (size_t)m * D + c); g[q] = ld_bf4(H + (size_t)m * D + c); }
-        float s[4], qv[4], bs[4];
+            v[q] = ld_bf4(RKV + (size_t)m * 3072 + 2048 + c); g[q] = ld_bf4(H + (size_t)m * D + c);
+            bs[q] = BS[(size_t)m * 16 + (lane >> 4) + 4 * q] + BS[((size_t)NTOK + m) * 16 + (lane >> 4) + 4 * q]; }
 #pragma unroll
         for (int q = 0; q < 4; ++q) s[q] = (y[q][0] + y[q][1]) + (y[q][2] + y[q][3]);
         row16_sum4(s[0], s[1], s[2], s[3]);
 #pragma unroll
-        for (int q = 0; q < 4; ++q) { const float mean = s[q] * (1.0f / 64.0f); y[q] = y[q] - mean; qv[q] = (y[q][0] * y[q][0] + y[q][1] * y[q][1]) + (y[q][2] * y[q][2] + y[q][3] * y[q][3]);
-            const f32x4 kds = k[q] * ((a0[q] - 1.0f) * ka[q] + 1.0f) + k[q] * ((a1[q] - 1.0f) * ka[q] + 1.0f); const f32x4 t = r[q] * kds * rk[q]; bs[q] = (t[0] + t[1]) + (t[2] + t[3]); }
+        for (int q = 0; q < 4; ++q) { const float mean = s[q] * (1.0f / 64.0f); y[q] = y[q] - mean; qv[q] = (y[q][0] * y[q][0] + y[q][1] * y[q][1]) + (y[q][2] * y[q][2] + y[q][3] * y[q][3]); }
         row16_sum4(qv[0], qv[1], qv[2], qv[3]);
-        row16_sum4(bs[0], bs[1], bs[2], bs[3]);
 #pragma unroll
         for (int q = 0; q < 4; ++q) { const float ri = 1.0f / sqrtf(qv[q] * (1.0f / 64.0f) + 64e-5f); const f32x4 o = ((y[q] * ri) * l0[q] + l1[q] + v[q] * bs[q]) * g[q];
             *(v2u*)(H + (size_t)m * D + 4 * lane + 256 * q) = (v2u){pk2(o[0], o[1]), pk2(o[2], o[3])}; }
@@ -1060,8 +1255,8 @@
 }
 
 enum Kind { K_PRO = 0, K_NORM0 = 1, K_QKV = 2, K_APOST = 3, K_ATTN = 4, K_ACOMB = 5, K_MIXOUT = 6, K_RNORM = 7, K_MLP1 = 8, K_MLP2 = 9, K_REND = 10,
-            K_RMIX = 11, K_RKV = 12, K_RPREP = 13, K_RSCAN = 14, K_RPOST = 15 };
-constexpr int NPH = 38;
+            K_RMIX = 11, K_RKV = 12, K_RPREP = 13, K_RSCAN = 14, K_RPOST = 15, K_RENDMIX = 16 };
+constexpr int NPH = 36;
 #ifndef PROBE_MASK
 #define PROBE_MASK 0
 #endif
@@ -1113,10 +1308,9 @@
     }
     else if constexpr (KIND == K_RPREP) {
         constexpr int j = layer >> 1;
-        pg8::Gemm g{(const bf16*)(a.ws + id.z + A_L1), (const bf16*)(a.ws + id.z + W_BT2), NTOK, 5120, 384}; pg8::StaticOrder S; S.init(NTOK, 5120, G, bx);
         static_assert(A_A1 - A_A0 == 32 * MiB && A_EW0 - A_A0 == 64 * MiB && A_EW1 - A_A0 == 96 * MiB, "EpiLora2 output stride");
         pg8::EpiLora2 E{(bf16*)(a.ws + id.z + A_A0), (size_t)16 * MiB, (bf16*)(a.ws + id.z + A_G), a.in[23 + id.z] + (size_t)j * 2 * D, a.in[20 + id.z] + (size_t)j * 2 * D};
-        pg8::gemm_phase<pg8::EpiLora2, pg8::StaticOrder, true, true>(lds + RING_OFF, g, S, E, id.wave);
+        lora2_phase(lds + RING_OFF, (const bf16*)(a.ws + id.z + A_L1), (const bf16*)(a.ws + id.z + W_BT2), E, G, bx, id);
         { Ids id2 = id; int lv; asm volatile("v_mbcnt_lo_u32_b32 %0, -1, 0\n\tv_mbcnt_hi_u32_b32 %0, -1, %0" : "=v"(lv)); int zz; asm volatile("s_mov_b32 %0, 0" : "=s"(zz));
           id2.lane = lv; id2.z = zz; id2.tid = id.wave * 64 + lv; ph_rw_prep(a, id2, layer); }
     }
@@ -1125,6 +1319,7 @@
     else if constexpr (KIND == K_RNORM) ph_resid_norm(a, id, layer, rep + 1 < (((PROBE_MASK >> K_RNORM) & 1) ? PROBE_REPS : 1));
     else if constexpr (KIND == K_REND) ph_resid_end(a, id, lds, layer, rep + 1 < (((PROBE_MASK >> K_REND) & 1) ? PROBE_REPS : 1));
     else if constexpr (KIND == K_RMIX) ph_rw_mix(a, id, layer);
+    else if constexpr (KIND == K_RENDMIX) ph_rend_mix(a, id, lds, layer);
     else if constexpr (KIND == K_RSCAN) { if (rep > 0) { ph_rw_prep(a, id, layer); __syncthreads(); cg::this_grid().sync(); } ph_rw_scan(a, id, lds, layer, G, vcu); }
     else if constexpr (KIND == K_RPOST) ph_rw_post(a, id, layer);
 }
@@ -1155,11 +1350,11 @@
         _Pragma("unroll 1") for (int rep_ = 0; rep_ < nrep_; ++rep_) { run_phase<KIND, LAYER>(a, lds, G, bx, vcu, wave_s, rep_); if (rep_ + 1 < nrep_) { __syncthreads(); cg::this_grid().sync(); } } \
         if ((ph) + 1 < hi) GRID_BAR(ph); } } while (0)
 #define ATTN_LAYER(p0, L) PHASE((p0) + 0, K_QKV, L); PHASE((p0) + 1, K_ATTN, L); PHASE((p0) + 2, K_ACOMB, L); PHASE((p0) + 3, K_MIXOUT, L); \
-        PHASE((p0) + 4, K_RNORM, L); PHASE((p0) + 5, K_MLP1, L); PHASE((p0) + 6, K_MLP2, L); PHASE((p0) + 7, K_REND, L)
-#define RWKV_LAYER(p0, L) PHASE((p0) + 0, K_RMIX, L); PHASE((p0) + 1, K_RKV, L); PHASE((p0) + 2, K_RPREP, L); PHASE((p0) + 3, K_RSCAN, L); PHASE((p0) + 4, K_RPOST, L); PHASE((p0) + 5, K_MIXOUT, L); \
-        PHASE((p0) + 6, K_RNORM, L); PHASE((p0) + 7, K_MLP1, L); PHASE((p0) + 8, K_MLP2, L); PHASE((p0) + 9, K_REND, L)
+        PHASE((p0) + 4, K_RNORM, L); PHASE((p0) + 5, K_MLP1, L); PHASE((p0) + 6, K_MLP2, L); PHASE((p0) + 7, K_RENDMIX, L)
+#define RWKV_LAYER(p0, L) PHASE((p0) + 0, K_RKV, L); PHASE((p0) + 1, K_RPREP, L); PHASE((p0) + 2, K_RSCAN, L); PHASE((p0) + 3, K_RPOST, L); PHASE((p0) + 4, K_MIXOUT, L); \
+        PHASE((p0) + 5, K_RNORM, L); PHASE((p0) + 6, K_MLP1, L); PHASE((p0) + 7, K_MLP2, L); PHASE((p0) + 8, K_REND, L)
     PHASE(0, K_PRO, 0); PHASE(1, K_NORM0, 0);
-    ATTN_LAYER(2, 0); RWKV_LAYER(10, 1); ATTN_LAYER(20, 2); RWKV_LAYER(28, 3);
+    ATTN_LAYER(2, 0); RWKV_LAYER(10, 1); ATTN_LAYER(19, 2); RWKV_LAYER(27, 3);
 #undef PHASE
 #undef ATTN_LAYER
 #undef RWKV_LAYER
```
